# Kernel tuning notes

Measured on AMD Instinct MI355X. Metric: run time of the kernel, lower is better.

Reference implementation:

```python
"""One inference step (prompt group + sample group) of a 2-layer hybrid decoder trunk.

Each layer (pre-RMSNorm, adaLN shift/scale/gate from a per-sequence conditioning vector c):
  x = x + 0.5 * gate1 * SwiGLU_1(mod1(rmsnorm(x)))            # macaron half-step FFN
  x = x + gate2 * Mixer(mod2(rmsnorm(x)))                      # parallel token mixers
  x = x + 0.5 * gate3 * SwiGLU_2(mod3(rmsnorm(x)))            # macaron half-step FFN
Mixer: one combined input projection whose columns are partitioned among
  A) gated DeltaNet (8 heads, dk=dv=128, short causal conv on q|k|v, per-head decay, delta rule),
  B) GLA (4 heads, dk=128, dv=256, low-rank rank-16 data-dependent key-wise forget gate),
  C) Mamba-2 SSD (32 heads of dim 64, 4 B/C groups, state 128, causal conv on x|B|C, SiLU gate),
  plus three per-channel D_MODEL-wide sigmoid branch gates. Each branch is projected to D_MODEL,
  gated, summed, then passed through one output projection. Final RMSNorm.
All recurrences are exact per-token causal recurrences evaluated chunk by chunk with carried state.

Inputs: x_prompt (BATCH, SEQ, D_MODEL), x_sample (DEC_BATCH, DEC_SEQ, D_MODEL),
  state_gdn_conv (DEPTH, DEC_BATCH, CONV_WIDTH-1, GDN_CONV_DIM)
  state_gdn      (DEPTH, DEC_BATCH, GDN_HEADS, GDN_DK, GDN_DV)
  state_gla      (DEPTH, DEC_BATCH, GLA_HEADS, GLA_DK, GLA_DV)
  state_ssd_conv (DEPTH, DEC_BATCH, CONV_WIDTH-1, SSD_CONV_DIM)
  state_ssd      (DEPTH, DEC_BATCH, SSD_HEADS, SSD_HEADDIM, SSD_STATE)
  c_prompt (BATCH, D_MODEL), c_sample (DEC_BATCH, D_MODEL), then weights.
Output tuple:
  (y_prompt (BATCH, SEQ, D_MODEL), y_sample (DEC_BATCH, DEC_SEQ, D_MODEL),
   prompt states: gdn_conv (DEPTH, BATCH, CONV_WIDTH-1, GDN_CONV_DIM), gdn (DEPTH, BATCH, GDN_HEADS, GDN_DK, GDN_DV),
                  gla (DEPTH, BATCH, GLA_HEADS, GLA_DK, GLA_DV), ssd_conv (DEPTH, BATCH, CONV_WIDTH-1, SSD_CONV_DIM),
                  ssd (DEPTH, BATCH, SSD_HEADS, SSD_HEADDIM, SSD_STATE),
   sample states: the same five arrays with leading dims (DEPTH, DEC_BATCH, ...)).
"""
import math
import jax, jax.numpy as jnp
from jax import lax
import numpy as np

D_MODEL = 2048
BATCH = 4
SEQ = 2048
DEPTH = 2
DEC_BATCH = 128
DEC_SEQ = 1

GDN_HEADS = 8
GDN_DK = 128
GDN_DV = 128
GLA_HEADS = 4
GLA_DK = 128
GLA_DV = 256
GLA_RANK = 16
GLA_TAU = 16.0
SSD_HEADS = 32
SSD_HEADDIM = 64
SSD_GROUPS = 4
SSD_STATE = 128
SSD_INNER = SSD_HEADS * SSD_HEADDIM
SSD_NORM_GROUPS = SSD_GROUPS
CONV_WIDTH = 4
CHUNK = 64
D_FF = 5504
N_BRANCH = 3
N_MOD = 9
EPS = 1e-6

GDN_QK = GDN_HEADS * GDN_DK
GDN_V = GDN_HEADS * GDN_DV
GDN_CONV_DIM = 2 * GDN_QK + GDN_V
GLA_QK = GLA_HEADS * GLA_DK
GLA_V = GLA_HEADS * GLA_DV
SSD_BC = SSD_GROUPS * SSD_STATE
SSD_CONV_DIM = SSD_INNER + 2 * SSD_BC
IN_SPLITS = (GDN_CONV_DIM, GDN_V, GDN_HEADS, GDN_HEADS,
             GLA_QK, GLA_QK, GLA_V, GLA_RANK, GLA_V,
             SSD_INNER, SSD_CONV_DIM, SSD_HEADS,
             N_BRANCH * D_MODEL)
IN_TOTAL = sum(IN_SPLITS)


def split_cols(t, sizes):
    offs = [int(o) for o in np.cumsum(sizes)[:-1]]
    return jnp.split(t, offs, axis=-1)


def rms_norm(x, w):
    xf = x.astype(jnp.float32)
    y = xf * lax.rsqrt(jnp.mean(xf * xf, axis=-1, keepdims=True) + EPS)
    return (y * w.astype(jnp.float32)).astype(x.dtype)


def l2norm(x):
    return x * lax.rsqrt(jnp.sum(x * x, axis=-1, keepdims=True) + EPS)


def swiglu(h, wg, wu, wd):
    return (jax.nn.silu(h @ wg) * (h @ wu)) @ wd


def causal_conv(x, buf, w):
    """Depthwise causal conv. x (B,L,C), buf (B,W-1,C) previous inputs, w (W,C)."""
    L = x.shape[1]
    xp = jnp.concatenate([buf.astype(x.dtype), x], axis=1)
    y = xp[:, 0:L] * w[0]
    for j in range(1, CONV_WIDTH):
        y = y + xp[:, j:j + L] * w[j]
    return y, xp[:, xp.shape[1] - (CONV_WIDTH - 1):]


def to_chunks(t, chunk):
    b, l = t.shape[:2]
    return jnp.moveaxis(t.reshape((b, l // chunk, chunk) + t.shape[2:]), 1, 0)


def from_chunks(t):
    n, b, c = t.shape[:3]
    return jnp.moveaxis(t, 0, 1).reshape((b, n * c) + t.shape[3:])


def gated_delta_rule(q, k, v, beta, g, S0, chunk):
    """S_t = exp(g_t)(I - beta_t k_t k_t^T) S_{t-1} + beta_t k_t v_t^T ; o_t = q_t^T S_t.
    q,k (B,L,H,DK), v (B,L,H,DV), beta,g (B,L,H), S0 (B,H,DK,DV). WY form per chunk."""
    tri = jnp.tril(jnp.ones((chunk, chunk), bool))
    strict = jnp.tril(jnp.ones((chunk, chunk), bool), -1)
    eye = jnp.eye(chunk, dtype=jnp.float32)
    dv = v.shape[-1]

    def step(S, inp):
        qc, kc, vc, bc, gc = inp
        gcum = jnp.cumsum(gc, axis=1).transpose(0, 2, 1)
        decay = jnp.exp(jnp.where(tri, gcum[..., :, None] - gcum[..., None, :], -jnp.inf))
        bt = bc.transpose(0, 2, 1)
        kk = jnp.einsum('bthd,bshd->bhts', kc, kc)
        a_mat = eye + jnp.where(strict, bt[..., :, None] * decay * kk, 0.0)
        rhs = jnp.concatenate([jnp.einsum('bshv,bhs->bhsv', vc, bt),
                               jnp.einsum('bshd,bhs->bhsd', kc, bt * jnp.exp(gcum))], axis=-1)
        sol = lax.linalg.triangular_solve(a_mat, rhs, left_side=True, lower=True, unit_diagonal=True)
        w = sol[..., :dv] - jnp.einsum('bhsd,bhdv->bhsv', sol[..., dv:], S)
        qk = jnp.einsum('bthd,bshd->bhts', qc, kc) * decay
        o = (jnp.einsum('bthd,bhdv->bhtv', qc, S) * jnp.exp(gcum)[..., None]
             + jnp.einsum('bhts,bhsv->bhtv', qk, w))
        g_last = gcum[..., -1:]
        S = S * jnp.exp(g_last)[..., None] + jnp.einsum('bshd,bhs,bhsv->bhdv', kc, jnp.exp(g_last - gcum), w)
        return S, o.transpose(0, 2, 1, 3)

    S, o = lax.scan(step, S0, tuple(to_chunks(t, chunk) for t in (q, k, v, beta, g)))
    return from_chunks(o), S


def gla_recurrence(q, k, v, log_a, S0, chunk):
    """S_t = diag(exp(log_a_t)) S_{t-1} + k_t^T v_t ; o_t = q_t S_t.
    q,k,log_a (B,L,H,DK), v (B,L,H,DV), S0 (B,H,DK,DV)."""
    tri = jnp.tril(jnp.ones((chunk, chunk), bool))[None, :, :, None, None]

    def step(S, inp):
        qc, kc, vc, ac = inp
        b = jnp.cumsum(ac, axis=1)
        decay = jnp.exp(jnp.where(tri, b[:, :, None] - b[:, None, :], -jnp.inf))
        att = jnp.sum(qc[:, :, None] * kc[:, None, :] * decay, axis=-1)
        o = (jnp.einsum('btsh,bshv->bthv', att, vc)
             + jnp.einsum('bthd,bhdv->bthv', qc * jnp.exp(b), S))
        b_last = b[:, -1]
        S = S * jnp.exp(b_last)[..., None] + jnp.einsum('bshd,bshv->bhdv', kc * jnp.exp(b_last[:, None] - b), vc)
        return S, o

    S, o = lax.scan(step, S0, tuple(to_chunks(t, chunk) for t in (q, k, v, log_a)))
    return from_chunks(o), S


def ssd_recurrence(x, dt, A, Bm, Cm, h0, chunk):
    """h_t = exp(dt_t A) h_{t-1} + dt_t x_t B_t^T ; y_t = h_t C_t.
    x (B,L,H,P), dt (B,L,H), A (H,), Bm,Cm (B,L,G,N), h0 (B,H,P,N)."""
    tri = jnp.tril(jnp.ones((chunk, chunk), bool))
    rep = x.shape[2] // Bm.shape[2]

    def step(h, inp):
        xc, dtc, bc, cc = inp
        acum = jnp.cumsum(dtc * A, axis=1).transpose(0, 2, 1)
        decay = jnp.exp(jnp.where(tri, acum[..., :, None] - acum[..., None, :], -jnp.inf))
        cb = jnp.repeat(jnp.einsum('btgn,bsgn->bgts', cc, bc), rep, axis=1)
        xdt = xc * dtc[..., None]
        ch = jnp.repeat(cc, rep, axis=2)
        bh = jnp.repeat(bc, rep, axis=2)
        y = (jnp.einsum('bhts,bshp->bthp', cb * decay, xdt)
             + jnp.einsum('bthn,bhpn->bthp', ch, h) * jnp.exp(acum).transpose(0, 2, 1)[..., None])
        a_last = acum[..., -1:]
        h = h * jnp.exp(a_last)[..., None] + jnp.einsum('bshn,bhs,bshp->bhpn', bh, jnp.exp(a_last - acum), xdt)
        return h, y

    h, y = lax.scan(step, h0, tuple(to_chunks(t, chunk) for t in (x, dt, Bm, Cm)))
    return from_chunks(y), h


def token_mixer(xn, p, conv_a_buf, s_a, s_b, conv_c_buf, s_c):
    f32 = jnp.float32
    bsz, L, _ = xn.shape
    (qkv_a, z_a, beta_a, dec_a, q_b, k_b, v_b, lr_b, r_b,
     z_c, xbc_c, dt_c, gates) = split_cols(xn @ p['w_in'], IN_SPLITS)

    qkv_a, conv_a_new = causal_conv(qkv_a, conv_a_buf, p['gdn_conv_w'])
    q_a, k_a, v_a = split_cols(jax.nn.silu(qkv_a.astype(f32)), (GDN_QK, GDN_QK, GDN_V))
    q_a = l2norm(q_a.reshape(bsz, L, GDN_HEADS, GDN_DK)) * (GDN_DK ** -0.5)
    k_a = l2norm(k_a.reshape(bsz, L, GDN_HEADS, GDN_DK))
    v_a = v_a.reshape(bsz, L, GDN_HEADS, GDN_DV)
    beta_a = jax.nn.sigmoid(beta_a.astype(f32))
    g_a = -jnp.exp(p['gdn_a_log'].astype(f32)) * jax.nn.softplus(dec_a.astype(f32) + p['gdn_dt_bias'].astype(f32))

    q_b = q_b.astype(f32).reshape(bsz, L, GLA_HEADS, GLA_DK) * (GLA_DK ** -0.5)
    k_b = k_b.astype(f32).reshape(bsz, L, GLA_HEADS, GLA_DK)
    v_b = v_b.astype(f32).reshape(bsz, L, GLA_HEADS, GLA_DV)
    la_b = (jax.nn.log_sigmoid((lr_b @ p['gla_w_gate'] + p['gla_b_gate']).astype(f32)) / GLA_TAU
            ).reshape(bsz, L, GLA_HEADS, GLA_DK)

    xbc_c, conv_c_new = causal_conv(xbc_c, conv_c_buf, p['ssd_conv_w'])
    xbc_c = jax.nn.silu((xbc_c + p['ssd_conv_b']).astype(f32))
    x_c, b_c, c_c = split_cols(xbc_c, (SSD_INNER, SSD_BC, SSD_BC))
    x_c = x_c.reshape(bsz, L, SSD_HEADS, SSD_HEADDIM)
    b_c = b_c.reshape(bsz, L, SSD_GROUPS, SSD_STATE)
    c_c = c_c.reshape(bsz, L, SSD_GROUPS, SSD_STATE)
    dt = jax.nn.softplus(dt_c.astype(f32) + p['ssd_dt_bias'].astype(f32))
    A = -jnp.exp(p['ssd_a_log'].astype(f32))

    chunk = min(CHUNK, L)
    Lp = -(-L // chunk) * chunk

    def pad(t):
        return jnp.pad(t, [(0, 0), (0, Lp - L)] + [(0, 0)] * (t.ndim - 2))

    o_a, s_a_new = gated_delta_rule(pad(q_a), pad(k_a), pad(v_a), pad(beta_a), pad(g_a), s_a.astype(f32), chunk)
    o_b, s_b_new = gla_recurrence(pad(q_b), pad(k_b), pad(v_b), pad(la_b), s_b.astype(f32), chunk)
    y_c, s_c_new = ssd_recurrence(pad(x_c), pad(dt), A, pad(b_c), pad(c_c), s_c.astype(f32), chunk)

    o_a = (rms_norm(o_a[:, :L], p['gdn_norm_w'])
           * jax.nn.silu(z_a.astype(f32).reshape(bsz, L, GDN_HEADS, GDN_DV))).reshape(bsz, L, GDN_V)
    o_b = (rms_norm(o_b[:, :L], p['gla_norm_w'])
           * jax.nn.silu(r_b.astype(f32).reshape(bsz, L, GLA_HEADS, GLA_DV))).reshape(bsz, L, GLA_V)
    y_c = (y_c[:, :L] + p['ssd_d'].astype(f32)[:, None] * x_c).reshape(bsz, L, SSD_INNER)
    y_c = y_c * jax.nn.silu(z_c.astype(f32))
    y_c = rms_norm(y_c.reshape(bsz, L, SSD_NORM_GROUPS, SSD_INNER // SSD_NORM_GROUPS),
                   p['ssd_norm_w'].reshape(SSD_NORM_GROUPS, SSD_INNER // SSD_NORM_GROUPS)).reshape(bsz, L, SSD_INNER)

    g_a_br, g_b_br, g_c_br = jnp.split(jax.nn.sigmoid(gates.astype(f32)), N_BRANCH, axis=-1)
    merged = (g_a_br * (o_a @ p['w_branch_gdn']) + g_b_br * (o_b @ p['w_branch_gla'])
              + g_c_br * (y_c @ p['w_branch_ssd']))
    out = (merged @ p['w_out']).astype(xn.dtype)
    new_state = (conv_a_new.astype(conv_a_buf.dtype), s_a_new.astype(s_a.dtype), s_b_new.astype(s_b.dtype),
                 conv_c_new.astype(conv_c_buf.dtype), s_c_new.astype(s_c.dtype))
    return out, new_state


def decoder_layer(x, c, p, st):
    mod = jax.nn.silu(c) @ p['w_ada'] + p['b_ada']
    sh1, sc1, gt1, sh2, sc2, gt2, sh3, sc3, gt3 = jnp.split(mod[:, None, :], N_MOD, axis=-1)
    h = rms_norm(x, p['norm1']) * (1.0 + sc1) + sh1
    x = x + 0.5 * gt1 * swiglu(h, p['ffn1_wg'], p['ffn1_wu'], p['ffn1_wd'])
    h = rms_norm(x, p['norm2']) * (1.0 + sc2) + sh2
    m, st = token_mixer(h, p, *st)
    x = x + gt2 * m
    h = rms_norm(x, p['norm3']) * (1.0 + sc3) + sh3
    x = x + 0.5 * gt3 * swiglu(h, p['ffn2_wg'], p['ffn2_wu'], p['ffn2_wd'])
    return x, st


def run_trunk(x, c, states, layer_params, final_norm):
    per_layer = []
    for l in range(DEPTH):
        x, st = decoder_layer(x, c, layer_params[l], tuple(s[l] for s in states))
        per_layer.append(st)
    new_states = tuple(jnp.stack([st[i] for st in per_layer]) for i in range(len(states)))
    return rms_norm(x, final_norm), new_states


def setup_inputs(seed: int = 0) -> dict:
    key = jax.random.key(seed)
    ks = jax.random.split(key, 48)
    f32 = jnp.float32
    L, D = DEPTH, D_MODEL

    def nrm(k, shape, scale):
        return scale * jax.random.normal(k, shape, f32)

    def gain(k, shape):
        return 1.0 + nrm(k, shape, 0.02)

    def dt_bias(k, shape):
        dt = jnp.exp(jax.random.uniform(k, shape, f32, math.log(1e-3), math.log(1e-1)))
        return dt + jnp.log(-jnp.expm1(-dt))

    def a_log(k, shape):
        return jnp.log(jax.random.uniform(k, shape, f32, 1.0, 16.0))

    return {
        "x_prompt": nrm(ks[0], (BATCH, SEQ, D), 1.0),
        "x_sample": nrm(ks[1], (DEC_BATCH, DEC_SEQ, D), 1.0),
        "state_gdn_conv": nrm(ks[2], (L, DEC_BATCH, CONV_WIDTH - 1, GDN_CONV_DIM), 1.0),
        "state_gdn": nrm(ks[3], (L, DEC_BATCH, GDN_HEADS, GDN_DK, GDN_DV), 0.1),
        "state_gla": nrm(ks[4], (L, DEC_BATCH, GLA_HEADS, GLA_DK, GLA_DV), 0.1),
        "state_ssd_conv": nrm(ks[5], (L, DEC_BATCH, CONV_WIDTH - 1, SSD_CONV_DIM), 1.0),
        "state_ssd": nrm(ks[6], (L, DEC_BATCH, SSD_HEADS, SSD_HEADDIM, SSD_STATE), 0.1),
        "c_prompt": nrm(ks[7], (BATCH, D), 1.0),
        "c_sample": nrm(ks[8], (DEC_BATCH, D), 1.0),
        "w_ada": nrm(ks[9], (L, D, N_MOD * D), 0.5 * D ** -0.5),
        "b_ada": nrm(ks[10], (L, N_MOD * D), 0.02),
        "norm1": gain(ks[11], (L, D)),
        "norm2": gain(ks[12], (L, D)),
        "norm3": gain(ks[13], (L, D)),
        "ffn1_wg": nrm(ks[14], (L, D, D_FF), D ** -0.5),
        "ffn1_wu": nrm(ks[15], (L, D, D_FF), D ** -0.5),
        "ffn1_wd": nrm(ks[16], (L, D_FF, D), D_FF ** -0.5),
        "ffn2_wg": nrm(ks[17], (L, D, D_FF), D ** -0.5),
        "ffn2_wu": nrm(ks[18], (L, D, D_FF), D ** -0.5),
        "ffn2_wd": nrm(ks[19], (L, D_FF, D), D_FF ** -0.5),
        "w_in": nrm(ks[20], (L, D, IN_TOTAL), D ** -0.5),
        "gdn_conv_w": nrm(ks[21], (L, CONV_WIDTH, GDN_CONV_DIM), CONV_WIDTH ** -0.5),
        "gdn_a_log": a_log(ks[22], (L, GDN_HEADS)),
        "gdn_dt_bias": dt_bias(ks[23], (L, GDN_HEADS)),
        "gdn_norm_w": gain(ks[24], (L, GDN_DV)),
        "gla_w_gate": nrm(ks[25], (L, GLA_RANK, GLA_QK), GLA_RANK ** -0.5),
        "gla_b_gate": nrm(ks[26], (L, GLA_QK), 0.02),
        "gla_norm_w": gain(ks[27], (L, GLA_DV)),
        "ssd_conv_w": nrm(ks[28], (L, CONV_WIDTH, SSD_CONV_DIM), CONV_WIDTH ** -0.5),
        "ssd_conv_b": nrm(ks[29], (L, SSD_CONV_DIM), 0.02),
        "ssd_a_log": a_log(ks[30], (L, SSD_HEADS)),
        "ssd_dt_bias": dt_bias(ks[31], (L, SSD_HEADS)),
        "ssd_d": gain(ks[32], (L, SSD_HEADS)),
        "ssd_norm_w": gain(ks[33], (L, SSD_INNER)),
        "w_branch_gdn": nrm(ks[34], (L, GDN_V, D), GDN_V ** -0.5),
        "w_branch_gla": nrm(ks[35], (L, GLA_V, D), GLA_V ** -0.5),
        "w_branch_ssd": nrm(ks[36], (L, SSD_INNER, D), SSD_INNER ** -0.5),
        "w_out": nrm(ks[37], (L, D, D), D ** -0.5),
        "final_norm": gain(ks[38], (D,)),
    }


def reference(x_prompt, x_sample, state_gdn_conv, state_gdn, state_gla, state_ssd_conv, state_ssd,
              c_prompt, c_sample, w_ada, b_ada, norm1, norm2, norm3,
              ffn1_wg, ffn1_wu, ffn1_wd, ffn2_wg, ffn2_wu, ffn2_wd,
              w_in, gdn_conv_w, gdn_a_log, gdn_dt_bias, gdn_norm_w,
              gla_w_gate, gla_b_gate, gla_norm_w,
              ssd_conv_w, ssd_conv_b, ssd_a_log, ssd_dt_bias, ssd_d, ssd_norm_w,
              w_branch_gdn, w_branch_gla, w_branch_ssd, w_out, final_norm):
    layer_params = [dict(w_ada=w_ada[l], b_ada=b_ada[l], norm1=norm1[l], norm2=norm2[l], norm3=norm3[l],
                         ffn1_wg=ffn1_wg[l], ffn1_wu=ffn1_wu[l], ffn1_wd=ffn1_wd[l],
                         ffn2_wg=ffn2_wg[l], ffn2_wu=ffn2_wu[l], ffn2_wd=ffn2_wd[l],
                         w_in=w_in[l], gdn_conv_w=gdn_conv_w[l], gdn_a_log=gdn_a_log[l],
                         gdn_dt_bias=gdn_dt_bias[l], gdn_norm_w=gdn_norm_w[l],
                         gla_w_gate=gla_w_gate[l], gla_b_gate=gla_b_gate[l], gla_norm_w=gla_norm_w[l],
                         ssd_conv_w=ssd_conv_w[l], ssd_conv_b=ssd_conv_b[l], ssd_a_log=ssd_a_log[l],
                         ssd_dt_bias=ssd_dt_bias[l], ssd_d=ssd_d[l], ssd_norm_w=ssd_norm_w[l],
                         w_branch_gdn=w_branch_gdn[l], w_branch_gla=w_branch_gla[l],
                         w_branch_ssd=w_branch_ssd[l], w_out=w_out[l])
                    for l in range(DEPTH)]
    sample_states = (state_gdn_conv, state_gdn, state_gla, state_ssd_conv, state_ssd)
    nb = x_prompt.shape[0]
    prompt_states = tuple(jnp.zeros((s.shape[0], nb) + s.shape[2:], x_prompt.dtype) for s in sample_states)
    y_prompt, (p_gdn_conv, p_gdn, p_gla, p_ssd_conv, p_ssd) = run_trunk(
        x_prompt, c_prompt, prompt_states, layer_params, final_norm)
    y_sample, (s_gdn_conv, s_gdn, s_gla, s_ssd_conv, s_ssd) = run_trunk(
        x_sample, c_sample, sample_states, layer_params, final_norm)
    return (y_prompt, y_sample, p_gdn_conv, p_gdn, p_gla, p_ssd_conv, p_ssd,
            s_gdn_conv, s_gdn, s_gla, s_ssd_conv, s_ssd)
```

## Files before the change

### kernel.hip

```cpp
#define MK_N_LAUNCHES 1
#define REPMASK 0
#include <hip/hip_runtime.h>
#include <cstdio>
#include <cstdint>

#define LAS __attribute__((address_space(3)))
typedef unsigned short bf16_t;
typedef short bf16x8 __attribute__((ext_vector_type(8)));
typedef float f32x4 __attribute__((ext_vector_type(4)));
typedef float f32x2 __attribute__((ext_vector_type(2)));
typedef unsigned u32x4 __attribute__((ext_vector_type(4)));
typedef unsigned u32x2 __attribute__((ext_vector_type(2)));

constexpr int D = 2048, NB = 4, SEQ = 2048, NPT = NB * SEQ  , NS = 128  , MT = NPT + NS  , MP = 8448  ;
constexpr int NCR = NB + NS;
constexpr int FF = 5504, NMOD = 9 * D;
constexpr int NIN = 18496, PW = 18432  , NINP = 18688  , SW = 64  ;
constexpr int P_QKVA = 0, P_ZA = 3072, P_QB = 4096, P_KB = 4608, P_VB = 5120, P_RB = 6144, P_ZC = 7168, P_XBC = 9216, P_GATES = 12288;
constexpr int S_BETA = 0, S_DEC = 8, S_LR = 16, S_DT = 32;
constexpr int NCHUNK = 32, CH = 64;
constexpr float EPS = 1e-6f;

__device__ __forceinline__ unsigned f2bf(float f) { unsigned u = __builtin_bit_cast(unsigned, f); return (u + 0x7fffu + ((u >> 16) & 1u)) >> 16; }
__device__ __forceinline__ unsigned pk2(float lo, float hi) { return f2bf(lo) | (f2bf(hi) << 16); }
__device__ __forceinline__ float bf2f(unsigned short b) { return __builtin_bit_cast(float, ((unsigned)b) << 16); }
__device__ __forceinline__ float bflo(unsigned w) { return __builtin_bit_cast(float, w << 16); }
__device__ __forceinline__ float bfhi(unsigned w) { return __builtin_bit_cast(float, w & 0xffff0000u); }
__device__ __forceinline__ float fast_rcp(float x) { return __builtin_amdgcn_rcpf(x); }
__device__ __forceinline__ float sigmoidf_(float x) { return fast_rcp(1.f + __expf(-x)); }
__device__ __forceinline__ float siluf_(float x) { return x * sigmoidf_(x); }
__device__ __forceinline__ float softplusf_(float x) { return fmaxf(x, 0.f) + __logf(1.f + __expf(-fabsf(x))); }
__device__ __forceinline__ float logsigmoidf_(float x) { return fminf(x, 0.f) - __logf(1.f + __expf(-fabsf(x))); }
__device__ __forceinline__ float wave_sum(float v) {
#pragma unroll
    for (int o = 1; o < 64; o <<= 1) v += __shfl_xor(v, o);
    return v;
}
__device__ __forceinline__ int ltid() { int t = threadIdx.x; asm volatile("" : "+v"(t)); return t; }
#define LDS_WAIT() asm volatile("s_waitcnt lgkmcnt(0)" ::: "memory")
#define VM_WAIT() asm volatile("s_waitcnt vmcnt(0)" ::: "memory")

namespace pg8 {
constexpr int BM = 256, BK = 64, HALF = 128, HTB = HALF * BK * 2, STAGE_BYTES = 8 * HTB, NXCD = 8, WGM = 8;
__host__ __device__ __forceinline__ int lds_byte(int r, int c) { const int st = (r >> 4) * 2 + (c >> 5), rr = r & 15, cc = c & 31, ob = rr * 64 + cc * 2; return st * 1024 + (ob ^ (((ob >> 9) & 1) << 5)); }
__host__ __device__ __forceinline__ void stage_rc(int b, int& R, int& C) { const int st = b / 1024, sb = b % 1024, swz = sb ^ (((sb >> 9) & 1) << 5); R = (st >> 1) * 16 + swz / 64; C = (st & 1) * 32 + (swz % 64) / 2; }
__host__ __device__ __forceinline__ int perm32(int rho) { const int n = rho >> 4, i = rho & 15; return 8 * (i >> 2) + 4 * n + (i & 3); }

struct Unit { int pm, pn, k0, nt, seg; };
struct Gemm { const bf16_t* A; const bf16_t* Bt; int K; };

struct Sched {
    int nM, nN, nwg, G, c, nseg, nt;
    __device__ __forceinline__ void init(int nM_, int nN_, int G_, int c_, int K) { nM = nM_; nN = nN_; nwg = nM * nN; G = G_; c = c_; nseg = 1; nt = K / BK; }
    __device__ __forceinline__ bool next(int i, Unit& u) const {
        const int ui = (nseg == 1) ? i : i / 3, sg = (nseg == 1) ? 0 : i - 3 * ui;
        const long L = (long)ui * G + c; if (L >= nwg) return false;
        int wgid = (int)L; { const int q = nwg / NXCD, r = nwg % NXCD, xcd = wgid % NXCD, off = wgid / NXCD; wgid = (xcd < r ? xcd * (q + 1) : r * (q + 1) + (xcd - r) * q) + off; }
        const int nig = WGM * nN, gid = wgid / nig, fm = gid * WGM, gsz = (nM - fm) < WGM ? (nM - fm) : WGM;
        u.pm = fm + ((wgid % nig) % gsz); u.pn = (wgid % nig) / gsz;
        u.k0 = sg * 1024; u.nt = (nseg == 1) ? nt : (sg == 2 ? 32 : 16); u.seg = sg; return true;
    }
};
__device__ __forceinline__ unsigned cvt_pk_bf16(float lo, float hi) { unsigned r; asm volatile("v_cvt_pk_bf16_f32 %0, %1, %2" : "=v"(r) : "v"(lo), "v"(hi)); return r; }

template <class Epi>
__device__ __forceinline__ void gemm_phase(LAS unsigned char* lds, const Gemm g, const Sched& S, const Epi& E) {
    const int tid = ltid(), wid = __builtin_amdgcn_readfirstlane(tid >> 6), lane = tid & 63, wr = wid >> 2, wc = wid & 3, fr = lane & 15, fq = lane >> 4;
    const int K = g.K;
    unsigned voffA[2], voffB[2];
#pragma unroll
    for (int i = 0; i < 2; ++i) { int R, C; stage_rc(tid * 16 + i * 8192, R, C); const int Rb = Epi::PERM ? ((R & ~31) + perm32(R & 31)) : R;
        voffA[i] = (unsigned)(R * K + C) * 2u; voffB[i] = (unsigned)(Rb * K + C) * 2u; }
    const size_t kstep = (size_t)(BK * 2);
    const size_t hstep = (size_t)HALF * K * 2;
    const size_t tstep = 2 * hstep;
    const unsigned ldsw = (unsigned)wid * 1024u;
    const int aoff = lds_byte(wr * 64 + fr, fq * 8), boff = lds_byte(wc * 32 + fr, fq * 8);
#define PG8_SA(b, h) (((b) * 2 + (h)) * HTB)
#define PG8_SB(b, h) ((4 + (b) * 2 + (h)) * HTB)
#define PG8_STAGE(bufoff, gbase, voff) do { _Pragma("unroll") for (int _i = 0; _i < 2; ++_i) \
        __builtin_amdgcn_global_load_lds((const unsigned*)((const char*)(gbase) + (voff)[_i]), (LAS unsigned*)(lds + (bufoff) + ldsw + _i * 8192), 16, 0, 0); } while (0)
#define PG8_LDA(dst, b, h) do { _Pragma("unroll") for (int m = 0; m < 4; ++m) _Pragma("unroll") for (int k = 0; k < 2; ++k) dst[m][k] = *(const LAS bf16x8*)(lds + PG8_SA(b, h) + aoff + m * 2048 + k * 1024); } while (0)
#define PG8_LDB(dst, b, h) do { _Pragma("unroll") for (int n = 0; n < 2; ++n) _Pragma("unroll") for (int k = 0; k < 2; ++k) dst[n][k] = *(const LAS bf16x8*)(lds + PG8_SB(b, h) + boff + n * 2048 + k * 1024); } while (0)
#define PG8_MMA(ai, bj, At, Bt) do { __builtin_amdgcn_s_setprio(1); _Pragma("unroll") for (int m = 0; m < 4; ++m) _Pragma("unroll") for (int n = 0; n < 2; ++n) _Pragma("unroll") for (int k = 0; k < 2; ++k) \
        acc[ai][bj][m][n] = __builtin_amdgcn_mfma_f32_16x16x32_bf16(Bt[n][k], At[m][k], acc[ai][bj][m][n], 0, 0, 0); __builtin_amdgcn_s_setprio(0); } while (0)
#define PG8_WAIT_V(n) asm volatile("s_waitcnt vmcnt(" #n ")" ::: "memory")
#define PG8_WAIT_L(n) asm volatile("s_waitcnt lgkmcnt(" #n ")" ::: "memory")
#define PG8_BAR __builtin_amdgcn_s_barrier()
#define PG8_SCHED __builtin_amdgcn_sched_barrier(0)
    Unit cur, nxt; int ui = 0;
    if (!S.next(0, cur)) return;
    f32x4 acc[2][2][4][2];
#pragma unroll
    for (int a = 0; a < 2; ++a)
#pragma unroll
        for (int b = 0; b < 2; ++b)
#pragma unroll
            for (int m = 0; m < 4; ++m)
#pragma unroll
                for (int n = 0; n < 2; ++n) acc[a][b][m][n] = (f32x4){0.f, 0.f, 0.f, 0.f};
    bf16x8 At[4][2], B0[2][2], B1[2][2];
    const char* cA = (const char*)g.A + (size_t)cur.pm * tstep + (size_t)cur.k0 * 2; const char* cB = (const char*)g.Bt + (size_t)cur.pn * tstep + (size_t)cur.k0 * 2;
    PG8_STAGE(PG8_SB(0, 0), cB, voffB); PG8_STAGE(PG8_SB(0, 1), cB + hstep, voffB); PG8_STAGE(PG8_SA(0, 0), cA, voffA); PG8_STAGE(PG8_SA(0, 1), cA + hstep, voffA);
    if (wr == 1) PG8_BAR;
    PG8_WAIT_V(2); PG8_BAR;
    PG8_STAGE(PG8_SB(1, 0), cB + kstep, voffB); PG8_STAGE(PG8_SA(1, 0), cA + kstep, voffA); PG8_STAGE(PG8_SB(1, 1), cB + hstep + kstep, voffB);
    PG8_WAIT_V(6); PG8_BAR;
    for (;;) {
        const bool has_next = S.next(ui + 1, nxt);
        const char* nA = has_next ? (const char*)g.A + (size_t)nxt.pm * tstep + (size_t)nxt.k0 * 2 : cA; const char* nB = has_next ? (const char*)g.Bt + (size_t)nxt.pn * tstep + (size_t)nxt.k0 * 2 : cB;
        const int nt = cur.nt;
        for (int t = 0; t < nt; t += 2) {
            const bool last = (t == nt - 2);
            const char* a1 = cA + (size_t)(t + 1) * kstep;
            const char* a2 = last ? nA : cA + (size_t)(t + 2) * kstep; const char* b2 = last ? nB : cB + (size_t)(t + 2) * kstep;
            const char* a3 = a2 + kstep; const char* b3 = b2 + kstep;
            PG8_LDB(B0, 0, 0); PG8_LDB(B1, 0, 1); PG8_SCHED; PG8_LDA(At, 0, 0); PG8_STAGE(PG8_SA(1, 1), a1 + hstep, voffA);
            PG8_WAIT_V(8); PG8_WAIT_L(0); PG8_BAR; PG8_MMA(0, 0, At, B0); PG8_MMA(0, 1, At, B1); PG8_BAR; PG8_SCHED;
            PG8_LDA(At, 0, 1); PG8_STAGE(PG8_SB(0, 0), b2, voffB); PG8_STAGE(PG8_SB(0, 1), b2 + hstep, voffB); PG8_STAGE(PG8_SA(0, 0), a2, voffA);
            PG8_WAIT_V(8); PG8_WAIT_L(0); PG8_BAR; PG8_MMA(1, 0, At, B0); PG8_MMA(1, 1, At, B1); PG8_BAR; PG8_SCHED;
            PG8_LDB(B0, 1, 0); PG8_LDB(B1, 1, 1); PG8_SCHED; PG8_LDA(At, 1, 0); PG8_STAGE(PG8_SA(0, 1), a2 + hstep, voffA);
            PG8_WAIT_V(8); PG8_WAIT_L(0); PG8_BAR; PG8_MMA(0, 0, At, B0); PG8_MMA(0, 1, At, B1); PG8_BAR; PG8_SCHED;
            PG8_LDA(At, 1, 1); PG8_STAGE(PG8_SB(1, 0), b3, voffB); PG8_STAGE(PG8_SB(1, 1), b3 + hstep, voffB); PG8_STAGE(PG8_SA(1, 0), a3, voffA);
            PG8_WAIT_V(8); PG8_WAIT_L(0); PG8_BAR; PG8_MMA(1, 0, At, B0); PG8_MMA(1, 1, At, B1); PG8_BAR; PG8_SCHED;
        }
        if (wr == 0) PG8_BAR;
        E(acc, cur, wr, wc, fr, fq);
        if (!has_next) break;
#pragma unroll
        for (int a = 0; a < 2; ++a)
#pragma unroll
            for (int b = 0; b < 2; ++b)
#pragma unroll
                for (int m = 0; m < 4; ++m)
#pragma unroll
                    for (int n = 0; n < 2; ++n) acc[a][b][m][n] = (f32x4){0.f, 0.f, 0.f, 0.f};
        cur = nxt; cA = nA; cB = nB; ++ui;
        if (wr == 1) PG8_BAR;
    }
    PG8_WAIT_V(0);
    PG8_BAR;
#undef PG8_SA
#undef PG8_SB
#undef PG8_STAGE
#undef PG8_LDA
#undef PG8_LDB
#undef PG8_MMA
#undef PG8_WAIT_V
#undef PG8_WAIT_L
#undef PG8_BAR
#undef PG8_SCHED
}
}

#define XB_TMO      128
#define XB_XCNT(j)  (256  + 64 * (j))
#define XB_XSUB(j)  (1280 + 64 * (j))
#define XB_XGEN(j)  (2304 + 64 * (j))
#define XB_TOP      3328
#define XB_TOPGEN   3392
#define XCD_BAR_WORDS 3456
#define XB_SPIN_CAP (1u << 18)
__device__ __forceinline__ unsigned xb_ld(unsigned* p)              { return __hip_atomic_load(p, __ATOMIC_RELAXED, __HIP_MEMORY_SCOPE_AGENT); }
__device__ __forceinline__ unsigned xb_add(unsigned* p, unsigned v) { return __hip_atomic_fetch_add(p, v, __ATOMIC_RELAXED, __HIP_MEMORY_SCOPE_AGENT); }
__device__ __forceinline__ unsigned xb_xcc_id() { return (unsigned)__builtin_amdgcn_s_getreg((3 << 11) | 20) & 0xFu; }
#define XB_SPIN(cond, bar) do { unsigned _sp = 0; while (cond) { __builtin_amdgcn_s_sleep(1); \
    if ((++_sp & 255u) == 0u) { if (xb_ld(&(bar)[XB_TMO])) break; if (_sp > XB_SPIN_CAP) { atomicAdd(&(bar)[XB_TMO], 1u); break; } } } } while (0)
struct XcdBarrier { unsigned* bar; unsigned x; volatile LAS unsigned* st; };
__device__ __forceinline__ XcdBarrier xcd_barrier_post(unsigned* bar, volatile LAS unsigned* st) {
    XcdBarrier b; b.bar = bar; b.x = xb_xcc_id(); b.st = st;
    if (threadIdx.x == 0) (void)xb_add(&bar[XB_XCNT(b.x)], 1u);
    return b;
}
__device__ __forceinline__ void xcd_barrier_complete(unsigned* bar, unsigned x, unsigned& nloc, unsigned& nx) {
    const unsigned G = gridDim.x * gridDim.y * gridDim.z;
    unsigned sum, cnt, mine, sp = 0u;
    for (;;) {
        sum = 0u; cnt = 0u; mine = 0u;
#pragma unroll
        for (unsigned j = 0; j < 16; ++j) { const unsigned c = xb_ld(&bar[XB_XCNT(j)]); sum += c; cnt += (c > 0u) ? 1u : 0u; mine = (j == x) ? c : mine; }
        if (sum == G) break;
        __builtin_amdgcn_s_sleep(1);
        if ((++sp & 255u) == 0u) { if (xb_ld(&bar[XB_TMO])) break; if (sp > XB_SPIN_CAP) { atomicAdd(&bar[XB_TMO], 1u); break; } }
    }
    nloc = mine > 0u ? mine : 1u; nx = cnt > 0u ? cnt : 1u;
}
__device__ __forceinline__ void xcd_barrier(const XcdBarrier& b) {
    asm volatile("s_waitcnt vmcnt(0)" ::: "memory");
    __syncthreads();
    if (threadIdx.x == 0) {
        unsigned* bar = b.bar;
        __builtin_amdgcn_s_waitcnt(0);
        unsigned nloc = b.st[0], nx = b.st[1];
        if (nloc == 0u) { xcd_barrier_complete(bar, b.x, nloc, nx); b.st[0] = nloc; b.st[1] = nx; }
        const unsigned old = xb_add(&bar[XB_XSUB(b.x)], 1u);
        const unsigned gen = old / nloc;
        if (old + 1u == (gen + 1u) * nloc) {
            __builtin_amdgcn_fence(__ATOMIC_RELEASE, "agent");
            asm volatile("s_waitcnt vmcnt(0)" ::: "memory");
            const unsigned og = xb_add(&bar[XB_TOP], 1u);
            const unsigned tg = og / nx;
            if (og + 1u == (tg + 1u) * nx) xb_add(&bar[XB_TOPGEN], 1u);
            else XB_SPIN(xb_ld(&bar[XB_TOPGEN]) == tg, bar);
            __builtin_amdgcn_fence(__ATOMIC_ACQUIRE, "agent");
            xb_add(&bar[XB_XGEN(b.x)], 1u);
            asm volatile("s_waitcnt vmcnt(0)" ::: "memory");
        } else {
            XB_SPIN(xb_ld(&bar[XB_XGEN(b.x)]) == gen, bar);
            __builtin_amdgcn_fence(__ATOMIC_ACQUIRE, "agent");
            asm volatile("s_waitcnt vmcnt(0)" ::: "memory");
        }
    }
    __syncthreads();
}

constexpr size_t al(size_t x) { return (x + 0xFFFFFull) & ~(size_t)0xFFFFFull; }
constexpr size_t WS_CTL = 0, CTL_BYTES = 1u << 20;
constexpr size_t SZ_WGU = (size_t)2 * FF * D * 2, SZ_WD = (size_t)D * FF * 2, SZ_WIN = (size_t)NINP * D * 2, SZ_WBR = (size_t)D * 4096 * 2, SZ_WOUT = (size_t)D * D * 2;
constexpr size_t LW_GU1 = 0, LW_D1 = LW_GU1 + al(SZ_WGU), LW_GU2 = LW_D1 + al(SZ_WD), LW_D2 = LW_GU2 + al(SZ_WGU), LW_IN = LW_D2 + al(SZ_WD), LW_BR = LW_IN + al(SZ_WIN), LW_OUT = LW_BR + al(SZ_WBR), LW_SIZE = LW_OUT + al(SZ_WOUT);
constexpr size_t WS_W = WS_CTL + CTL_BYTES;
constexpr size_t WS_MOD = WS_W + 2 * LW_SIZE;
constexpr size_t WS_SC = WS_MOD + al((size_t)2 * NCR * NMOD * 4);
constexpr size_t WS_X = WS_SC + al((size_t)144 * D * 2);
constexpr size_t WS_H = WS_X + al((size_t)MP * D * 4);
constexpr size_t WS_ACT = WS_H + al((size_t)MP * D * 2);
constexpr size_t WS_PROJ = WS_ACT + al((size_t)MP * FF * 2);
constexpr size_t WS_SMALL = WS_PROJ + al((size_t)MP * PW * 2);
constexpr size_t WS_BR = WS_SMALL + al((size_t)MP * SW * 4);
constexpr size_t WS_MRG = WS_BR + al((size_t)MP * 4096 * 2);
constexpr size_t WS_MRGB = WS_MRG + al((size_t)MP * D * 4);
constexpr size_t WS_MIX = WS_MRGB + al((size_t)MP * D * 2);

constexpr int RING_BYTES = 131072, LDS_BYTES = 147456, LDSCTL_OFF = LDS_BYTES - 64;
constexpr int NWAVES = 8, NTHR = 512;

struct Args { const float* in[39]; float* out; unsigned char* ws; int ph_lo, ph_hi; };

__device__ __forceinline__ int map_row(int mode, int n) {
    if (mode == 0) return n;
    if (mode == 1) return ((n >> 7) << 8) + (n & 127);
    if (mode == 2) return ((n >> 7) << 8) + 128 + (n & 127);
    if (n < 4096) return n;
    if (n < 4104) return PW + S_BETA + (n - 4096);
    if (n < 4112) return PW + S_DEC + (n - 4104);
    if (n < 4624) return P_QB + (n - 4112);
    if (n < 5136) return P_KB + (n - 4624);
    if (n < 6160) return P_VB + (n - 5136);
    if (n < 6176) return PW + S_LR + (n - 6160);
    if (n < 7200) return P_RB + (n - 6176);
    if (n < 9248) return P_ZC + (n - 7200);
    if (n < 12320) return P_XBC + (n - 9248);
    if (n < 12352) return PW + S_DT + (n - 12320);
    return P_GATES + (n - 12352);
}
__device__ __forceinline__ void transpose_item(const float* __restrict__ W, int N, bf16_t* __restrict__ WT, int KP, int koff, int mode, LAS float* scr, int kb, int nb, int lane) {
    const int k0 = 64 * kb, n0 = 32 * nb;
#pragma unroll 8
    for (int i = 0; i < 32; ++i) { const int kk = 2 * i + (lane >> 5); scr[kk * 33 + (lane & 31)] = W[(size_t)(k0 + kk) * N + n0 + (lane & 31)]; }
    LDS_WAIT(); asm volatile("" ::: "memory");
    const int c = lane & 7;
#pragma unroll
    for (int j = 0; j < 4; ++j) { const int n = (lane >> 3) + 8 * j; const LAS float* s = scr + (8 * c) * 33 + n;
        u32x4 o; o.x = pk2(s[0 * 33], s[1 * 33]); o.y = pk2(s[2 * 33], s[3 * 33]); o.z = pk2(s[4 * 33], s[5 * 33]); o.w = pk2(s[6 * 33], s[7 * 33]);
        *(u32x4*)(WT + (size_t)map_row(mode, n0 + n) * KP + koff + k0 + 8 * c) = o; }
    LDS_WAIT(); asm volatile("" ::: "memory");
}
struct CvtJob { const float* W; bf16_t* WT; int K, N, KP, koff, mode; };
__device__ __forceinline__ CvtJob cvt_job(const Args& a, int l, int j) {
    unsigned char* lw = a.ws + WS_W + (size_t)l * LW_SIZE;
    CvtJob r;
    switch (j) {
    case 0: r = CvtJob{a.in[14] + (size_t)l * D * FF, (bf16_t*)(lw + LW_GU1), D, FF, D, 0, 1}; break;
    case 1: r = CvtJob{a.in[15] + (size_t)l * D * FF, (bf16_t*)(lw + LW_GU1), D, FF, D, 0, 2}; break;
    case 2: r = CvtJob{a.in[16] + (size_t)l * FF * D, (bf16_t*)(lw + LW_D1), FF, D, FF, 0, 0}; break;
    case 3: r = CvtJob{a.in[17] + (size_t)l * D * FF, (bf16_t*)(lw + LW_GU2), D, FF, D, 0, 1}; break;
    case 4: r = CvtJob{a.in[18] + (size_t)l * D * FF, (bf16_t*)(lw + LW_GU2), D, FF, D, 0, 2}; break;
    case 5: r = CvtJob{a.in[19] + (size_t)l * FF * D, (bf16_t*)(lw + LW_D2), FF, D, FF, 0, 0}; break;
    case 6: r = CvtJob{a.in[20] + (size_t)l * D * NIN, (bf16_t*)(lw + LW_IN), D, NIN, D, 0, 3}; break;
    case 7: r = CvtJob{a.in[34] + (size_t)l * 1024 * D, (bf16_t*)(lw + LW_BR), 1024, D, 4096, 0, 0}; break;
    case 8: r = CvtJob{a.in[35] + (size_t)l * 1024 * D, (bf16_t*)(lw + LW_BR), 1024, D, 4096, 1024, 0}; break;
    case 9: r = CvtJob{a.in[36] + (size_t)l * 2048 * D, (bf16_t*)(lw + LW_BR), 2048, D, 4096, 2048, 0}; break;
    default: r = CvtJob{a.in[37] + (size_t)l * D * D, (bf16_t*)(lw + LW_OUT), D, D, D, 0, 0}; break;
    }
    return r;
}
__device__ __forceinline__ void p0_convert(const Args& a, LAS unsigned char* lds, int vcu, int G) {
    const int tid = ltid(), lane = tid & 63, wave = __builtin_amdgcn_readfirstlane(tid >> 6);
    LAS float* scr = (LAS float*)(lds + wave * 16384);
    const int gw = vcu * NWAVES + wave, NGW = G * NWAVES;
    for (int l = 0; l < 2; ++l)
        for (int j = 0; j < 11; ++j) {
            const CvtJob jb = cvt_job(a, l, j);
            const int nblk = jb.N / 32, nit = (jb.K / 64) * nblk;
            for (int it = gw; it < nit; it += NGW) transpose_item(jb.W, jb.N, jb.WT, jb.KP, jb.koff, jb.mode, scr, it / nblk, it % nblk, lane);
        }
    for (int l = 0; l < 2; ++l) {
        u32x4* p = (u32x4*)(a.ws + WS_W + (size_t)l * LW_SIZE + LW_IN + (size_t)NIN * D * 2);
        const int n16 = (NINP - NIN) * D * 2 / 16;
        for (int i = (vcu * NTHR + tid); i < n16; i += G * NTHR) p[i] = (u32x4){0u, 0u, 0u, 0u};
    }
    {
        const float* cp = a.in[7]; const float* cs = a.in[8]; unsigned* sc = (unsigned*)(a.ws + WS_SC);
        for (int i = vcu * NTHR + tid; i < 144 * D / 2; i += G * NTHR) {
            const int r = i / (D / 2), c2 = (i % (D / 2)) * 2; float v0 = 0.f, v1 = 0.f;
            if (r < NCR) { const float* src = r < NB ? cp + (size_t)r * D : cs + (size_t)(r - NB) * D; v0 = siluf_(src[c2]); v1 = siluf_(src[c2 + 1]); }
            sc[i] = pk2(v0, v1);
        }
    }
}

__device__ __forceinline__ void p1_mod(const Args& a, LAS unsigned char* lds, int vcu, int G) {
    const int tid = ltid(), lane = tid & 63, wave = __builtin_amdgcn_readfirstlane(tid >> 6), c16 = lane & 15, kq = lane >> 4;
    constexpr int BP = 1040, BSZ = 32 * BP, ASZ = 144 * 64, SLOT = BSZ + ASZ;
    const bf16_t* SC = (const bf16_t*)(a.ws + WS_SC);
    const int nunits = 2 * (NMOD / 256);
    for (int u = vcu; u < nunits; u += G) {
        const int l = u / (NMOD / 256), n0 = (u % (NMOD / 256)) * 256;
        const float* W = a.in[9] + (size_t)l * D * NMOD + n0;
        auto issue = [&](int ks) {
            LAS unsigned char* S = lds + (ks % 3) * SLOT;
            const float* wrow = W + (size_t)(ks * 32 + 4 * wave) * NMOD + 4 * lane;
#pragma unroll
            for (int i = 0; i < 4; ++i) __builtin_amdgcn_global_load_lds((const unsigned*)(wrow + (size_t)i * NMOD), (LAS unsigned*)(S + (4 * wave + i) * BP), 16, 0, 0);
            __builtin_amdgcn_global_load_lds((const unsigned*)(SC + (size_t)(16 * wave + (lane >> 2)) * D + ks * 32 + 8 * (lane & 3)), (LAS unsigned*)(S + BSZ + wave * 1024), 16, 0, 0);
            if (wave == 0) __builtin_amdgcn_global_load_lds((const unsigned*)(SC + (size_t)(128 + (lane >> 2)) * D + ks * 32 + 8 * (lane & 3)), (LAS unsigned*)(S + BSZ + 8 * 1024), 16, 0, 0);
        };
        f32x4 acc[9][2];
#pragma unroll
        for (int t = 0; t < 9; ++t) { acc[t][0] = (f32x4){0.f, 0.f, 0.f, 0.f}; acc[t][1] = (f32x4){0.f, 0.f, 0.f, 0.f}; }
        __syncthreads();
        issue(0); issue(1);
#pragma unroll 1
        for (int ks = 0; ks < 64; ++ks) {
            if (ks + 1 < 64) { if (wave == 0) asm volatile("s_waitcnt vmcnt(6)" ::: "memory"); else asm volatile("s_waitcnt vmcnt(5)" ::: "memory"); }
            else asm volatile("s_waitcnt vmcnt(0)" ::: "memory");
            __builtin_amdgcn_s_barrier(); asm volatile("" ::: "memory");
            if (ks + 2 < 64) issue(ks + 2);
            const LAS unsigned char* S = lds + (ks % 3) * SLOT;
            bf16x8 bfr[2];
#pragma unroll
            for (int g = 0; g < 2; ++g) {
                const LAS float* bp = (const LAS float*)(S + (8 * kq) * BP) + 32 * wave + 16 * g + c16;
                float w[8];
#pragma unroll
                for (int j = 0; j < 8; ++j) w[j] = bp[j * (BP / 4)];
                u32x4 p; p.x = pk2(w[0], w[1]); p.y = pk2(w[2], w[3]); p.z = pk2(w[4], w[5]); p.w = pk2(w[6], w[7]);
                bfr[g] = __builtin_bit_cast(bf16x8, p);
            }
#pragma unroll
            for (int t = 0; t < 9; ++t) {
                const bf16x8 af = *(const LAS bf16x8*)(S + BSZ + (16 * t + c16) * 64 + kq * 16);
                acc[t][0] = __builtin_amdgcn_mfma_f32_16x16x32_bf16(af, bfr[0], acc[t][0], 0, 0, 0);
                acc[t][1] = __builtin_amdgcn_mfma_f32_16x16x32_bf16(af, bfr[1], acc[t][1], 0, 0, 0);
            }
        }
        const float* bias = a.in[10] + (size_t)l * NMOD + n0 + 32 * wave;
        float* mod = (float*)(a.ws + WS_MOD) + (size_t)l * NCR * NMOD + n0 + 32 * wave;
        const float b0 = bias[c16], b1 = bias[16 + c16];
#pragma unroll
        for (int t = 0; t < 9; ++t)
#pragma unroll
            for (int j = 0; j < 4; ++j) { const int r = 16 * t + 4 * kq + j;
                if (r < NCR) { mod[(size_t)r * NMOD + c16] = acc[t][0][j] + b0; mod[(size_t)r * NMOD + 16 + c16] = acc[t][1][j] + b1; } }
    }
    __syncthreads();
}

__device__ __forceinline__ int cond_row(int m) { return m < NPT ? (m >> 11) : NB + (m - NPT); }
__device__ __forceinline__ void norm_mod_phase(const Args& a, int vcu, int G, int layer, int which  , bool first) {
    const int tid = ltid(), lane = tid & 63, wave = __builtin_amdgcn_readfirstlane(tid >> 6);
    const int gw = vcu * NWAVES + wave, NGW = G * NWAVES;
    float* X = (float*)(a.ws + WS_X); bf16_t* H = (bf16_t*)(a.ws + WS_H);
    const float* nw = a.in[11 + which] + (size_t)layer * D;
    const float* modl = (const float*)(a.ws + WS_MOD) + (size_t)layer * NCR * NMOD;
    for (int m = gw; m < MP; m += NGW) {
        u32x4* hrow = (u32x4*)(H + (size_t)m * D);
        if (m >= MT) {
#pragma unroll
            for (int j = 0; j < 4; ++j) hrow[64 * j + lane] = (u32x4){0u, 0u, 0u, 0u};
            continue;
        }
        const float* xr = first ? (m < NPT ? a.in[0] + (size_t)m * D : a.in[1] + (size_t)(m - NPT) * D) : X + (size_t)m * D;
        f32x4 v[8]; float s = 0.f;
#pragma unroll
        for (int j = 0; j < 4; ++j) {
            v[2 * j] = *(const f32x4*)(xr + 512 * j + 8 * lane); v[2 * j + 1] = *(const f32x4*)(xr + 512 * j + 8 * lane + 4);
            s += (v[2 * j].x * v[2 * j].x + v[2 * j].y * v[2 * j].y) + (v[2 * j].z * v[2 * j].z + v[2 * j].w * v[2 * j].w);
            s += (v[2 * j + 1].x * v[2 * j + 1].x + v[2 * j + 1].y * v[2 * j + 1].y) + (v[2 * j + 1].z * v[2 * j + 1].z + v[2 * j + 1].w * v[2 * j + 1].w);
        }
        if (first) {
            float* xo = X + (size_t)m * D;
#pragma unroll
            for (int j = 0; j < 4; ++j) { *(f32x4*)(xo + 512 * j + 8 * lane) = v[2 * j]; *(f32x4*)(xo + 512 * j + 8 * lane + 4) = v[2 * j + 1]; }
        }
        const float rstd = 1.0f / sqrtf(wave_sum(s) * (1.f / D) + EPS);
        const float* mr = modl + (size_t)cond_row(m) * NMOD + (size_t)(3 * which) * D;
#pragma unroll
        for (int j = 0; j < 4; ++j) {
            const int c = 512 * j + 8 * lane;
            const f32x4 w0 = *(const f32x4*)(nw + c), w1 = *(const f32x4*)(nw + c + 4);
            const f32x4 sh0 = *(const f32x4*)(mr + c), sh1 = *(const f32x4*)(mr + c + 4);
            const f32x4 sc0 = *(const f32x4*)(mr + D + c), sc1 = *(const f32x4*)(mr + D + c + 4);
            const f32x4 y0 = v[2 * j] * rstd * w0 * (sc0 + 1.0f) + sh0, y1 = v[2 * j + 1] * rstd * w1 * (sc1 + 1.0f) + sh1;
            u32x4 o; o.x = pk2(y0.x, y0.y); o.y = pk2(y0.z, y0.w); o.z = pk2(y1.x, y1.y); o.w = pk2(y1.z, y1.w);
            hrow[64 * j + lane] = o;
        }
    }
}
__device__ __forceinline__ void final_norm_phase(const Args& a, int vcu, int G) {
    const int tid = ltid(), lane = tid & 63, wave = __builtin_amdgcn_readfirstlane(tid >> 6);
    const int gw = vcu * NWAVES + wave, NGW = G * NWAVES;
    const float* X = (const float*)(a.ws + WS_X); const float* nw = a.in[38];
    for (int m = gw; m < MT; m += NGW) {
        const float* xr = X + (size_t)m * D; float* yo = a.out + (size_t)m * D;
        f32x4 v[8]; float s = 0.f;
#pragma unroll
        for (int j = 0; j < 8; ++j) { v[j] = *(const f32x4*)(xr + 256 * j + 4 * lane); s += (v[j].x * v[j].x + v[j].y * v[j].y) + (v[j].z * v[j].z + v[j].w * v[j].w); }
        const float rstd = 1.0f / sqrtf(wave_sum(s) * (1.f / D) + EPS);
#pragma unroll
        for (int j = 0; j < 8; ++j) { const f32x4 w = *(const f32x4*)(nw + 256 * j + 4 * lane); *(f32x4*)(yo + 256 * j + 4 * lane) = v[j] * rstd * w; }
    }
}

using pg8::Unit;
struct EpiSwiglu {
    static constexpr bool PERM = true;
    bf16_t* ACT;
    __device__ __forceinline__ void operator()(const f32x4 (&acc)[2][2][4][2], const Unit& u, int wr, int wc, int fr, int fq) const {
        const int row0 = u.pm * 256 + wr * 64 + fr, f0 = u.pn * 128 + wc * 32 + 8 * fq;
#pragma unroll
        for (int ai = 0; ai < 2; ++ai)
#pragma unroll
            for (int m = 0; m < 4; ++m) {
                const f32x4 g0 = acc[ai][0][m][0], g1 = acc[ai][0][m][1], u0 = acc[ai][1][m][0], u1 = acc[ai][1][m][1];
                float o[8];
#pragma unroll
                for (int j = 0; j < 4; ++j) { o[j] = siluf_(g0[j]) * u0[j]; o[4 + j] = siluf_(g1[j]) * u1[j]; }
                u32x4 w; w.x = pg8::cvt_pk_bf16(o[0], o[1]); w.y = pg8::cvt_pk_bf16(o[2], o[3]); w.z = pg8::cvt_pk_bf16(o[4], o[5]); w.w = pg8::cvt_pk_bf16(o[6], o[7]);
                *(u32x4*)(ACT + (size_t)(row0 + ai * 128 + m * 16) * FF + f0) = w;
            }
    }
};
struct EpiResid {
    static constexpr bool PERM = false;
    float* X; const float* gate; float scale;
    __device__ __forceinline__ void operator()(const f32x4 (&acc)[2][2][4][2], const Unit& u, int wr, int wc, int fr, int fq) const {
        const int row0 = u.pm * 256 + wr * 64 + fr, col0 = u.pn * 256 + wc * 32 + 4 * fq;
        const float* gr = gate + (size_t)(u.pm >> 3) * NMOD + col0;
        f32x4 gv[2][2];
#pragma unroll
        for (int bj = 0; bj < 2; ++bj)
#pragma unroll
            for (int n = 0; n < 2; ++n) gv[bj][n] = *(const f32x4*)(gr + bj * 128 + n * 16) * scale;
#pragma unroll
        for (int ai = 0; ai < 2; ++ai)
#pragma unroll
            for (int m = 0; m < 4; ++m) { float* rowp = X + (size_t)(row0 + ai * 128 + m * 16) * D + col0;
#pragma unroll
                for (int bj = 0; bj < 2; ++bj)
#pragma unroll
                    for (int n = 0; n < 2; ++n) { f32x4* p = (f32x4*)(rowp + bj * 128 + n * 16); *p = *p + gv[bj][n] * acc[ai][bj][m][n]; } }
    }
};
struct EpiWin {
    static constexpr bool PERM = true;
    bf16_t* PROJ; float* SMALL;
    __device__ __forceinline__ void operator()(const f32x4 (&acc)[2][2][4][2], const Unit& u, int wr, int wc, int fr, int fq) const {
        const int row0 = u.pm * 256 + wr * 64 + fr;
        if (u.pn < PW / 256) {
            const int col0 = u.pn * 256 + wc * 32 + 8 * fq;
#pragma unroll
            for (int ai = 0; ai < 2; ++ai)
#pragma unroll
                for (int m = 0; m < 4; ++m) { bf16_t* rowp = PROJ + (size_t)(row0 + ai * 128 + m * 16) * PW + col0;
#pragma unroll
                    for (int bj = 0; bj < 2; ++bj) { const f32x4 v0 = acc[ai][bj][m][0], v1 = acc[ai][bj][m][1];
                        u32x4 w; w.x = pg8::cvt_pk_bf16(v0[0], v0[1]); w.y = pg8::cvt_pk_bf16(v0[2], v0[3]); w.z = pg8::cvt_pk_bf16(v1[0], v1[1]); w.w = pg8::cvt_pk_bf16(v1[2], v1[3]);
                        *(u32x4*)(rowp + bj * 128) = w; } }
        } else if (wc < 2) {
            const int col0 = wc * 32 + 8 * fq;
#pragma unroll
            for (int ai = 0; ai < 2; ++ai)
#pragma unroll
                for (int m = 0; m < 4; ++m) { float* rowp = SMALL + (size_t)(row0 + ai * 128 + m * 16) * SW + col0;
                    *(f32x4*)(rowp) = acc[ai][0][m][0]; *(f32x4*)(rowp + 4) = acc[ai][0][m][1]; }
        }
    }
};
struct EpiBranch {
    static constexpr bool PERM = false;
    float* MRG; bf16_t* MRGB; const bf16_t* PROJ;
    __device__ __forceinline__ void operator()(const f32x4 (&acc)[2][2][4][2], const Unit& u, int wr, int wc, int fr, int fq) const {
        const int row0 = u.pm * 256 + wr * 64 + fr, col0 = u.pn * 256 + wc * 32 + 4 * fq;
#pragma unroll
        for (int ai = 0; ai < 2; ++ai)
#pragma unroll
            for (int m = 0; m < 4; ++m) { const size_t r = (size_t)(row0 + ai * 128 + m * 16);
#pragma unroll
                for (int bj = 0; bj < 2; ++bj)
#pragma unroll
                    for (int n = 0; n < 2; ++n) { const int c = col0 + bj * 128 + n * 16;
                        const u32x2 gw = *(const u32x2*)(PROJ + r * PW + P_GATES + u.seg * D + c);
                        f32x4 gv; gv.x = sigmoidf_(bflo(gw.x)); gv.y = sigmoidf_(bfhi(gw.x)); gv.z = sigmoidf_(bflo(gw.y)); gv.w = sigmoidf_(bfhi(gw.y));
                        f32x4 v = gv * acc[ai][bj][m][n];
                        f32x4* mp = (f32x4*)(MRG + r * D + c);
                        if (u.seg > 0) v = v + *mp;
                        if (u.seg < 2) *mp = v;
                        else { u32x2 w; w.x = pg8::cvt_pk_bf16(v.x, v.y); w.y = pg8::cvt_pk_bf16(v.z, v.w); *(u32x2*)(MRGB + r * D + c) = w; } }
                asm volatile("" ::: "memory"); }
    }
};

__device__ __forceinline__ void skinny_gemm(const Args& a, LAS unsigned char* lds, int vcu, int G, const bf16_t* A, int lda, const bf16_t* Bt, int ldb, int nseg, int klen0, int klen1, int klen2,
                                            int mode, float* X, const float* gate, float scale, bf16_t* MRGB, const bf16_t* PROJ) {
    const int tid = ltid(), lane = tid & 63, wave = __builtin_amdgcn_readfirstlane(tid >> 6), c16 = lane & 15, kq = lane >> 4;
    LAS float* red = (LAS float*)lds;
    for (int w = vcu; w < 256; w += G) {
        const int n0 = 16 * (w >> 1), r0 = NPT + 64 * (w & 1);
        float gsum[4] = {0.f, 0.f, 0.f, 0.f};
        int kbase = 0;
        for (int sg = 0; sg < nseg; ++sg) {
            const int klen = sg == 0 ? klen0 : (sg == 1 ? klen1 : klen2);
            f32x4 acc[4];
#pragma unroll
            for (int t = 0; t < 4; ++t) acc[t] = (f32x4){0.f, 0.f, 0.f, 0.f};
            const int nks = klen / 32;
            const bf16_t* bp = Bt + (size_t)(n0 + c16) * ldb + kbase + 8 * kq;
            const bf16_t* ap = A + (size_t)(r0 + c16) * lda + kbase + 8 * kq;
#pragma unroll 1
            for (int ks = wave; ks < nks; ks += 2 * NWAVES) {
                const int k0 = ks * 32, k1 = (ks + NWAVES) * 32; const bool two = (ks + NWAVES) < nks;
                bf16x8 b0 = *(const bf16x8*)(bp + k0), a0[4], b1, a1[4];
#pragma unroll
                for (int t = 0; t < 4; ++t) a0[t] = *(const bf16x8*)(ap + (size_t)(16 * t) * lda + k0);
                if (two) {
                    b1 = *(const bf16x8*)(bp + k1);
#pragma unroll
                    for (int t = 0; t < 4; ++t) a1[t] = *(const bf16x8*)(ap + (size_t)(16 * t) * lda + k1);
                }
#pragma unroll
                for (int t = 0; t < 4; ++t) acc[t] = __builtin_amdgcn_mfma_f32_16x16x32_bf16(b0, a0[t], acc[t], 0, 0, 0);
                if (two) {
#pragma unroll
                    for (int t = 0; t < 4; ++t) acc[t] = __builtin_amdgcn_mfma_f32_16x16x32_bf16(b1, a1[t], acc[t], 0, 0, 0);
                }
            }
#pragma unroll
            for (int t = 0; t < 4; ++t) *(LAS f32x4*)(red + ((wave * 64 + 16 * t + c16) * 16 + 4 * kq)) = acc[t];
            __syncthreads();
            if (tid < 256) {
                const int r = tid >> 2, c4 = (tid & 3) * 4;
                f32x4 s = (f32x4){0.f, 0.f, 0.f, 0.f};
#pragma unroll
                for (int wv = 0; wv < 8; ++wv) s = s + *(const LAS f32x4*)(red + ((wv * 64 + r) * 16 + c4));
                if (mode == 1) {
                    const u32x2 gw = *(const u32x2*)(PROJ + (size_t)(r0 + r) * PW + P_GATES + sg * D + n0 + c4);
                    gsum[0] += sigmoidf_(bflo(gw.x)) * s.x; gsum[1] += sigmoidf_(bfhi(gw.x)) * s.y; gsum[2] += sigmoidf_(bflo(gw.y)) * s.z; gsum[3] += sigmoidf_(bfhi(gw.y)) * s.w;
                } else { gsum[0] += s.x; gsum[1] += s.y; gsum[2] += s.z; gsum[3] += s.w; }
            }
            __syncthreads();
            kbase += klen;
        }
        if (tid < 256) {
            const int r = r0 + (tid >> 2), c = n0 + (tid & 3) * 4;
            if (mode == 0) {
                const f32x4 gv = *(const f32x4*)(gate + (size_t)cond_row(r) * NMOD + c) * scale;
                f32x4* p = (f32x4*)(X + (size_t)r * D + c);
                *p = *p + gv * (f32x4){gsum[0], gsum[1], gsum[2], gsum[3]};
            } else {
                u32x2 o; o.x = pk2(gsum[0], gsum[1]); o.y = pk2(gsum[2], gsum[3]); *(u32x2*)(MRGB + (size_t)r * D + c) = o;
            }
        }
    }
}

constexpr size_t WS_GQKV = WS_MIX;
constexpr size_t WS_GB = WS_GQKV + al((size_t)MP * 3072 * 2);
constexpr size_t WS_LA = WS_GB + al((size_t)MP * 16 * 4);
constexpr size_t WS_XBC = WS_LA + al((size_t)MP * 512 * 4);
constexpr size_t WS_DT = WS_XBC + al((size_t)MP * 3072 * 2);
constexpr int NGU = NB * NCHUNK * 8, NLU = NB * NCHUNK * 4, NSU = NB * NCHUNK * 32, NSG = NB * NCHUNK * 4;
constexpr size_t WS_G_WK = WS_DT + al((size_t)MP * 32 * 4);
constexpr size_t WS_G_QD = WS_G_WK + al((size_t)NGU * 8192 * 2);
constexpr size_t WS_G_KDT = WS_G_QD + al((size_t)NGU * 8192 * 2);
constexpr size_t WS_G_QKD = WS_G_KDT + al((size_t)NGU * 8192 * 2);
constexpr size_t WS_G_UT = WS_G_QKD + al((size_t)NGU * 4096 * 2);
constexpr size_t WS_G_EGL = WS_G_UT + al((size_t)NGU * 8192 * 4);
constexpr size_t WS_L_QB = WS_G_EGL + al((size_t)NGU * 4);
constexpr size_t WS_L_ATT = WS_L_QB + al((size_t)NLU * 8192 * 2);
constexpr size_t WS_L_KDT = WS_L_ATT + al((size_t)NLU * 4096 * 2);
constexpr size_t WS_L_VT = WS_L_KDT + al((size_t)NLU * 8192 * 2);
constexpr size_t WS_L_EBL = WS_L_VT + al((size_t)NLU * 16384 * 2);
constexpr size_t WS_S_MH = WS_L_EBL + al((size_t)NLU * 128 * 4);
constexpr size_t WS_S_XDTT = WS_S_MH + al((size_t)NSU * 4096 * 2);
constexpr size_t WS_S_XDT2T = WS_S_XDTT + al((size_t)NSU * 4096 * 2);
constexpr size_t WS_S_EA = WS_S_XDT2T + al((size_t)NSU * 4096 * 2);
constexpr size_t WS_S_EAL = WS_S_EA + al((size_t)NSU * 64 * 4);
constexpr size_t WS_S_BT = WS_S_EAL + al((size_t)NSU * 4);
constexpr size_t WS_OA = WS_S_BT + al((size_t)NSG * 8192 * 2);
constexpr size_t WS_OB = WS_OA + al((size_t)MP * 1024 * 2);
constexpr size_t WS_YC = WS_OB + al((size_t)MP * 1024 * 2);
constexpr size_t WS_END = WS_YC + al((size_t)MP * 2048 * 2);

constexpr size_t O_YP = 0, O_YS = O_YP + (size_t)NPT * D, O_PGC = O_YS + (size_t)NS * D, O_PG = O_PGC + (size_t)2 * NB * 3 * 3072, O_PL = O_PG + (size_t)2 * NB * 8 * 16384,
                 O_PSC = O_PL + (size_t)2 * NB * 4 * 32768, O_PS = O_PSC + (size_t)2 * NB * 3 * 3072, O_SGC = O_PS + (size_t)2 * NB * 32 * 8192, O_SG = O_SGC + (size_t)2 * NS * 3 * 3072,
                 O_SL = O_SG + (size_t)2 * NS * 8 * 16384, O_SSC = O_SL + (size_t)2 * NS * 4 * 32768, O_SS = O_SSC + (size_t)2 * NS * 3 * 3072, O_END = O_SS + (size_t)2 * NS * 32 * 8192;

__device__ __forceinline__ void unpack8(const u32x4 w, float (&f)[8]) { f[0] = bflo(w.x); f[1] = bfhi(w.x); f[2] = bflo(w.y); f[3] = bfhi(w.y); f[4] = bflo(w.z); f[5] = bfhi(w.z); f[6] = bflo(w.w); f[7] = bfhi(w.w); }
__device__ __forceinline__ u32x4 pack8(const float (&f)[8]) { u32x4 w; w.x = pk2(f[0], f[1]); w.y = pk2(f[2], f[3]); w.z = pk2(f[4], f[5]); w.w = pk2(f[6], f[7]); return w; }

__device__ __forceinline__ void store8f(float* p, const float (&f)[8]) { *(f32x4*)p = (f32x4){f[0], f[1], f[2], f[3]}; *(f32x4*)(p + 4) = (f32x4){f[4], f[5], f[6], f[7]}; }
__device__ __forceinline__ void load8f(const float* p, float (&f)[8]) { const f32x4 a = *(const f32x4*)p, b = *(const f32x4*)(p + 4); f[0] = a.x; f[1] = a.y; f[2] = a.z; f[3] = a.w; f[4] = b.x; f[5] = b.y; f[6] = b.z; f[7] = b.w; }
template <int KIND  >
__device__ __forceinline__ u32x4 conv_out(const float (&w)[4][8], const float (&bias)[8], const float (&p3)[8], const float (&p2)[8], const float (&p1)[8], const float (&raw)[8]) {
    float y[8]; float ss = 0.f;
#pragma unroll
    for (int i = 0; i < 8; ++i) { float v = p3[i] * w[0][i] + p2[i] * w[1][i] + p1[i] * w[2][i] + raw[i] * w[3][i]; if (KIND == 3) v += bias[i]; v = siluf_(v); y[i] = v; ss += v * v; }
    if (KIND < 2) {
        ss += __shfl_xor(ss, 1); ss += __shfl_xor(ss, 2); ss += __shfl_xor(ss, 4); ss += __shfl_xor(ss, 8);
        const float r = (1.0f / sqrtf(ss + EPS)) * (KIND == 0 ? 0.08838834764831845f : 1.0f);
#pragma unroll
        for (int i = 0; i < 8; ++i) y[i] *= r;
    }
    return pack8(y);
}
constexpr int M1_T = 32;
template <int KIND>
__device__ __forceinline__ void m1_strip(const Args& a, int layer, int slab  , int strip, int lane) {
    constexpr bool SSD = (KIND == 3);
    const bf16_t* PROJ = (const bf16_t*)(a.ws + WS_PROJ) + (SSD ? P_XBC : P_QKVA);
    bf16_t* OUT = (bf16_t*)(a.ws + (SSD ? WS_XBC : WS_GQKV));
    const float* cw = (SSD ? a.in[28] : a.in[21]) + (size_t)layer * 4 * 3072;
    const int ch = slab * 512 + lane * 8;
    float w[4][8], bias[8];
#pragma unroll
    for (int j = 0; j < 4; ++j) load8f(cw + j * 3072 + ch, w[j]);
    if (SSD) load8f(a.in[29] + (size_t)layer * 3072 + ch, bias); else { for (int i = 0; i < 8; ++i) bias[i] = 0.f; }
    const int m0 = strip * M1_T, t0 = m0 & (SEQ - 1), b = m0 >> 11;
    float p1[8], p2[8], p3[8], raw[8];
    if (t0 == 0) { for (int i = 0; i < 8; ++i) { p1[i] = 0.f; p2[i] = 0.f; p3[i] = 0.f; } }
    else { unpack8(*(const u32x4*)(PROJ + (size_t)(m0 - 1) * PW + ch), p1); unpack8(*(const u32x4*)(PROJ + (size_t)(m0 - 2) * PW + ch), p2); unpack8(*(const u32x4*)(PROJ + (size_t)(m0 - 3) * PW + ch), p3); }
    float* cso = a.out + (SSD ? O_PSC : O_PGC) + ((size_t)layer * NB + b) * 3 * 3072 + ch;
#pragma unroll 1
    for (int tg = 0; tg < M1_T; tg += 8) {
        u32x4 rw[8];
#pragma unroll
        for (int j = 0; j < 8; ++j) rw[j] = *(const u32x4*)(PROJ + (size_t)(m0 + tg + j) * PW + ch);
#pragma unroll
        for (int j = 0; j < 8; ++j) {
            const int t = tg + j, m = m0 + t;
            unpack8(rw[j], raw);
            *(u32x4*)(OUT + (size_t)m * 3072 + ch) = conv_out<KIND>(w, bias, p3, p2, p1, raw);
            if (t0 + t >= SEQ - 3) store8f(cso + (size_t)(t0 + t - (SEQ - 3)) * 3072, raw);
#pragma unroll
            for (int i = 0; i < 8; ++i) { p3[i] = p2[i]; p2[i] = p1[i]; p1[i] = raw[i]; }
        }
    }
}
template <int KIND>
__device__ __forceinline__ void m1_samp(const Args& a, int layer, int slab, int grp, int lane) {
    constexpr bool SSD = (KIND == 3);
    const bf16_t* PROJ = (const bf16_t*)(a.ws + WS_PROJ) + (SSD ? P_XBC : P_QKVA);
    bf16_t* OUT = (bf16_t*)(a.ws + (SSD ? WS_XBC : WS_GQKV));
    const float* cw = (SSD ? a.in[28] : a.in[21]) + (size_t)layer * 4 * 3072;
    const int ch = slab * 512 + lane * 8;
    float w[4][8], bias[8];
#pragma unroll
    for (int j = 0; j < 4; ++j) load8f(cw + j * 3072 + ch, w[j]);
    if (SSD) load8f(a.in[29] + (size_t)layer * 3072 + ch, bias); else { for (int i = 0; i < 8; ++i) bias[i] = 0.f; }
#pragma unroll 1
    for (int q0 = 0; q0 < 16; q0 += 2) {
        float p1[2][8], p2[2][8], p3[2][8]; u32x4 rw[2];
#pragma unroll
        for (int q = 0; q < 2; ++q) {
            const int s = grp * 16 + q0 + q;
            const float* st = (SSD ? a.in[5] : a.in[2]) + ((size_t)layer * NS + s) * 3 * 3072 + ch;
            load8f(st, p3[q]); load8f(st + 3072, p2[q]); load8f(st + 6144, p1[q]);
            rw[q] = *(const u32x4*)(PROJ + (size_t)(NPT + s) * PW + ch);
        }
#pragma unroll
        for (int q = 0; q < 2; ++q) {
            const int s = grp * 16 + q0 + q, m = NPT + s;
            float* so = a.out + (SSD ? O_SSC : O_SGC) + ((size_t)layer * NS + s) * 3 * 3072 + ch;
            float raw[8]; unpack8(rw[q], raw);
            *(u32x4*)(OUT + (size_t)m * 3072 + ch) = conv_out<KIND>(w, bias, p3[q], p2[q], p1[q], raw);
            store8f(so, p2[q]); store8f(so + 3072, p1[q]); store8f(so + 6144, raw);
        }
    }
}
__device__ __forceinline__ void m1_phase(const Args& a, int vcu, int G, int layer) {
    const int tid = ltid(), lane = tid & 63, wave = __builtin_amdgcn_readfirstlane(tid >> 6);
    const int gw = vcu * NWAVES + wave, NGW = G * NWAVES;
    constexpr int NSTRIP = NPT / M1_T, NT_P = 12 * NSTRIP, NT_S = 12 * (NS / 16);
#pragma unroll 1
    for (int task = gw; task < NT_P + NT_S; task += NGW) {
        const bool samp = task >= NT_P; const int tk = samp ? task - NT_P : task;
        const int slab12 = tk % 12, idx = tk / 12, slab = slab12 % 6;
#ifndef M1_NO_STRIP
        if (!samp) {
            if (slab12 >= 6) m1_strip<3>(a, layer, slab, idx, lane);
            else if (slab < 2) m1_strip<0>(a, layer, slab, idx, lane);
            else if (slab < 4) m1_strip<1>(a, layer, slab, idx, lane);
            else m1_strip<2>(a, layer, slab, idx, lane);
        }
#endif
#ifndef M1_NO_SAMP
        if (samp) {
            if (slab12 >= 6) m1_samp<3>(a, layer, slab, idx, lane);
            else if (slab < 2) m1_samp<0>(a, layer, slab, idx, lane);
            else if (slab < 4) m1_samp<1>(a, layer, slab, idx, lane);
            else m1_samp<2>(a, layer, slab, idx, lane);
        }
#endif
    }
#ifndef M1_NO_SCALAR
    const float* SMALL = (const float*)(a.ws + WS_SMALL); float* GB = (float*)(a.ws + WS_GB); float* LA = (float*)(a.ws + WS_LA); float* DT = (float*)(a.ws + WS_DT);
    const float* Wg = a.in[25] + (size_t)layer * 16 * 512; const float* bg = a.in[26] + (size_t)layer * 512;
#pragma unroll 1
    for (int task = gw; task < MT / 2; task += NGW) {
        float bgv[8];
        load8f(bg + lane * 8, bgv);
        const float alog = lane < 8 ? -__expf(a.in[22][layer * 8 + lane]) : 0.f, dtb = lane < 8 ? a.in[23][layer * 8 + lane] : 0.f, sdb = lane < 32 ? a.in[31][layer * 32 + lane] : 0.f;
        f32x4 lrv[2][4]; float sb[2], sd[2], sdt[2];
#pragma unroll
        for (int q = 0; q < 2; ++q) {
            const float* sm = SMALL + (size_t)(task * 2 + q) * SW;
#pragma unroll
            for (int i = 0; i < 4; ++i) lrv[q][i] = *(const f32x4*)(sm + S_LR + 4 * i);
            sb[q] = sm[S_BETA + (lane & 7)]; sd[q] = sm[S_DEC + (lane & 7)]; sdt[q] = sm[S_DT + (lane & 31)];
        }
        float acc[2][8];
#pragma unroll
        for (int q = 0; q < 2; ++q)
#pragma unroll
            for (int i = 0; i < 8; ++i) acc[q][i] = bgv[i];
#pragma unroll
        for (int r4 = 0; r4 < 4; ++r4) {
            float wg[4][8];
#pragma unroll
            for (int rr = 0; rr < 4; ++rr) load8f(Wg + (4 * r4 + rr) * 512 + lane * 8, wg[rr]);
#pragma unroll
            for (int rr = 0; rr < 4; ++rr)
#pragma unroll
                for (int q = 0; q < 2; ++q) { const float lr = lrv[q][r4][rr];
#pragma unroll
                    for (int i = 0; i < 8; ++i) acc[q][i] += lr * wg[rr][i]; }
            asm volatile("" ::: "memory");
        }
#pragma unroll
        for (int q = 0; q < 2; ++q) {
            const int m = task * 2 + q;
            if (lane < 8) { GB[(size_t)m * 16 + lane] = sigmoidf_(sb[q]); GB[(size_t)m * 16 + 8 + lane] = alog * softplusf_(sd[q] + dtb); }
            if (lane < 32) DT[(size_t)m * 32 + lane] = softplusf_(sdt[q] + sdb);
#pragma unroll
            for (int i = 0; i < 8; ++i) acc[q][i] = logsigmoidf_(acc[q][i]) * (1.0f / 16.0f);
            store8f(LA + (size_t)m * 512 + lane * 8, acc[q]);
            asm volatile("" ::: "memory");
        }
    }
#endif
}

__device__ __forceinline__ void tile_g2l(const bf16_t* g, size_t gp, LAS bf16_t* l, int lp, int R, int C, int tid) {
    const int cpr = C / 8, n = R * cpr;
    for (int i = tid; i < n; i += NTHR) { const int r = i / cpr, c = (i % cpr) * 8; *(LAS u32x4*)(l + r * lp + c) = *(const u32x4*)(g + (size_t)r * gp + c); }
}
__device__ __forceinline__ bf16x8 frag(const LAS bf16_t* l, int lp, int r0, int k0, int lane) { return *(const LAS bf16x8*)(l + (r0 + (lane & 15)) * lp + k0 + 8 * (lane >> 4)); }
#define MFMA16(a, b, c) __builtin_amdgcn_mfma_f32_16x16x32_bf16((a), (b), (c), 0, 0, 0)
template <bool TO_LDS, bool TO_GLB>
__device__ __forceinline__ void transpose_scale(const LAS bf16_t* src, int sp, int C, const LAS float* sc, LAS bf16_t* dl, int dp, bf16_t* dg, int tid) {
    const int npass = C / 128;
    const int spair = tid & 31, cg = tid >> 5;
    const float s0 = sc ? sc[2 * spair] : 1.f, s1 = sc ? sc[2 * spair + 1] : 1.f;
    for (int p = 0; p < npass; ++p) {
        const int c0 = p * 128 + cg * 8;
        float a[8], b[8];
        unpack8(*(const LAS u32x4*)(src + (2 * spair) * sp + c0), a); unpack8(*(const LAS u32x4*)(src + (2 * spair + 1) * sp + c0), b);
#pragma unroll
        for (int i = 0; i < 8; ++i) {
            const unsigned w = pk2(a[i] * s0, b[i] * s1);
            if (TO_LDS) *(LAS unsigned*)(dl + (c0 + i) * dp + 2 * spair) = w;
            if (TO_GLB) *(unsigned*)(dg + (size_t)(c0 + i) * 64 + 2 * spair) = w;
        }
    }
}

__device__ __forceinline__ void m2_gdn_unit(const Args& a, LAS unsigned char* lds, int uid) {
    const int tid = ltid(), lane = tid & 63, wave = __builtin_amdgcn_readfirstlane(tid >> 6), c16 = lane & 15, kq = lane >> 4;
    const int h = uid & 7, bc = uid >> 3, m0 = bc * 64;
    LAS bf16_t* Kt = (LAS bf16_t*)(lds);
    LAS bf16_t* Qt = (LAS bf16_t*)(lds + 17408);
    LAS bf16_t* Vt = (LAS bf16_t*)(lds + 34816);
    LAS float* Lm = (LAS float*)(lds + 52224);
    LAS float* Tm = (LAS float*)(lds + 69632);
    LAS bf16_t* VBT = (LAS bf16_t*)(lds + 87040);
    LAS bf16_t* KBT = (LAS bf16_t*)(lds + 105472);
    LAS float* sm = (LAS float*)(lds + 123904);
    LAS float* s_gc = sm, *s_beta = sm + 64, *s_eg = sm + 128, *s_egl = sm + 192, *s_bk = sm + 256;
    LAS bf16_t* Tb = Qt; LAS float* Ys = (LAS float*)Vt;
    const bf16_t* GQKV = (const bf16_t*)(a.ws + WS_GQKV); const float* GB = (const float*)(a.ws + WS_GB);
    bf16_t* G_WK = (bf16_t*)(a.ws + WS_G_WK) + (size_t)uid * 8192; bf16_t* G_QD = (bf16_t*)(a.ws + WS_G_QD) + (size_t)uid * 8192; bf16_t* G_KDT = (bf16_t*)(a.ws + WS_G_KDT) + (size_t)uid * 8192;
    bf16_t* G_QKD = (bf16_t*)(a.ws + WS_G_QKD) + (size_t)uid * 4096; float* G_UT = (float*)(a.ws + WS_G_UT) + (size_t)uid * 8192; float* G_EGL = (float*)(a.ws + WS_G_EGL);
    tile_g2l(GQKV + (size_t)m0 * 3072 + h * 128, 3072, Qt, 136, 64, 128, tid);
    tile_g2l(GQKV + (size_t)m0 * 3072 + 1024 + h * 128, 3072, Kt, 136, 64, 128, tid);
    tile_g2l(GQKV + (size_t)m0 * 3072 + 2048 + h * 128, 3072, Vt, 136, 64, 128, tid);
    if (wave == 0) {
        const float beta = GB[(size_t)(m0 + lane) * 16 + h], g = GB[(size_t)(m0 + lane) * 16 + 8 + h];
        float gc = g;
#pragma unroll
        for (int o = 1; o < 64; o <<= 1) { const float v = __shfl_up(gc, o); if (lane >= o) gc += v; }
        const float gl = __shfl(gc, 63);
        s_gc[lane] = gc; s_beta[lane] = beta; s_eg[lane] = __expf(gc); s_egl[lane] = __expf(gl - gc); s_bk[lane] = beta * __expf(gc);
        if (lane == 0) G_EGL[uid] = __expf(gl);
    }
    __syncthreads();
    for (int i = tid; i < 1024; i += NTHR) { const int r = i >> 4, c = (i & 15) * 8; float f[8]; unpack8(*(const LAS u32x4*)(Qt + r * 136 + c), f); const float e = s_eg[r];
#pragma unroll
        for (int j = 0; j < 8; ++j) f[j] *= e;
        *(u32x4*)(G_QD + r * 128 + c) = pack8(f); }
    transpose_scale<true, false>(Vt, 136, 128, s_beta, VBT, 72, nullptr, tid);
    transpose_scale<true, false>(Kt, 136, 128, s_bk, KBT, 72, nullptr, tid);
    transpose_scale<false, true>(Kt, 136, 128, s_egl, nullptr, 0, G_KDT, tid);
    {
        const int ti = wave >> 1;
#pragma unroll
        for (int jj = 0; jj < 2; ++jj) {
            const int tj = (wave & 1) * 2 + jj;
            f32x4 akk = (f32x4){0.f, 0.f, 0.f, 0.f}, aqk = (f32x4){0.f, 0.f, 0.f, 0.f};
            if (tj <= ti) {
#pragma unroll
                for (int ks = 0; ks < 4; ++ks) {
                    const bf16x8 bk = frag(Kt, 136, 16 * tj, 32 * ks, lane);
                    akk = MFMA16(frag(Kt, 136, 16 * ti, 32 * ks, lane), bk, akk);
                    aqk = MFMA16(frag(Qt, 136, 16 * ti, 32 * ks, lane), bk, aqk);
                }
            }
            const int s = 16 * tj + c16; const float gcs = s_gc[s];
#pragma unroll
            for (int j = 0; j < 4; ++j) {
                const int t = 16 * ti + 4 * kq + j; const float dec = __expf(fminf(s_gc[t] - gcs, 0.f));
                Lm[t * 68 + s] = (s < t) ? s_beta[t] * dec * akk[j] : 0.f;
                G_QKD[t * 64 + s] = (bf16_t)f2bf((s <= t) ? aqk[j] * dec : 0.f);
            }
        }
    }
    __syncthreads();
    if (wave < 4 && lane < 16) {
        float Tc[16]; const int o = 16 * wave;
#pragma unroll
        for (int t = 0; t < 16; ++t) {
            float acc = (t == lane) ? 1.f : 0.f;
#pragma unroll
            for (int s = 0; s < t; ++s) acc -= Lm[(o + t) * 68 + o + s] * Tc[s];
            Tc[t] = acc; Tm[(o + t) * 68 + o + lane] = acc;
        }
    }
    __syncthreads();
    for (int d = 1; d < 4; ++d) {
        const int np = 4 - d;
        for (int o = tid; o < np * 256; o += NTHR) {
            const int p = o >> 8, r = (o >> 4) & 15, c = o & 15, i = d + p, j = p;
            float acc = 0.f;
            for (int mm = 16 * j; mm < 16 * i; ++mm) acc += Lm[(16 * i + r) * 68 + mm] * Tm[mm * 68 + 16 * j + c];
            Ys[p * 272 + r * 17 + c] = acc;
        }
        __syncthreads();
        for (int o = tid; o < np * 256; o += NTHR) {
            const int p = o >> 8, r = (o >> 4) & 15, c = o & 15, i = d + p, j = p;
            float acc = 0.f;
#pragma unroll
            for (int mm = 0; mm < 16; ++mm) acc += Tm[(16 * i + r) * 68 + 16 * i + mm] * Ys[p * 272 + mm * 17 + c];
            Tm[(16 * i + r) * 68 + 16 * j + c] = -acc;
        }
        __syncthreads();
    }
    for (int i = tid; i < 2048; i += NTHR) { const int r = i >> 5, c = (i & 31) * 2;
        const float v0 = (c <= r) ? Tm[r * 68 + c] : 0.f, v1 = (c + 1 <= r) ? Tm[r * 68 + c + 1] : 0.f;
        *(LAS unsigned*)(Tb + r * 72 + c) = pk2(v0, v1); }
    __syncthreads();
    {
#pragma unroll
        for (int ti = 0; ti < 4; ++ti) {
            f32x4 acc = (f32x4){0.f, 0.f, 0.f, 0.f};
#pragma unroll
            for (int ks = 0; ks < 2; ++ks) acc = MFMA16(frag(Tb, 72, 16 * ti, 32 * ks, lane), frag(VBT, 72, 16 * wave, 32 * ks, lane), acc);
            *(f32x4*)(G_UT + (size_t)(16 * wave + c16) * 64 + 16 * ti + 4 * kq) = acc;
        }
#pragma unroll
        for (int tt = 0; tt < 4; ++tt) {
            f32x4 acc = (f32x4){0.f, 0.f, 0.f, 0.f};
#pragma unroll
            for (int ks = 0; ks < 2; ++ks) acc = MFMA16(frag(KBT, 72, 16 * wave, 32 * ks, lane), frag(Tb, 72, 16 * tt, 32 * ks, lane), acc);
            u32x2 w; w.x = pk2(acc[0], acc[1]); w.y = pk2(acc[2], acc[3]);
            *(u32x2*)(G_WK + (size_t)(16 * tt + c16) * 128 + 16 * wave + 4 * kq) = w;
        }
    }
    __syncthreads();
}

__device__ __forceinline__ void m2_gla_unit(const Args& a, LAS unsigned char* lds, int uid) {
    const int tid = ltid(), lane = tid & 63, wave = __builtin_amdgcn_readfirstlane(tid >> 6), c16 = lane & 15, kq = lane >> 4;
    const int h = uid & 3, bc = uid >> 2, m0 = bc * 64;
    LAS bf16_t* Qt = (LAS bf16_t*)(lds);
    LAS bf16_t* Kt = (LAS bf16_t*)(lds + 17408);
    LAS bf16_t* Vt = (LAS bf16_t*)(lds + 34816);
    LAS float* Bm = (LAS float*)(lds + 68608);
    LAS float* tot = (LAS float*)(lds + 102400);
    LAS float* s_sc = (LAS float*)(lds + 104448);
    const bf16_t* PROJ = (const bf16_t*)(a.ws + WS_PROJ); const float* LA = (const float*)(a.ws + WS_LA);
    bf16_t* L_QB = (bf16_t*)(a.ws + WS_L_QB) + (size_t)uid * 8192; bf16_t* L_ATT = (bf16_t*)(a.ws + WS_L_ATT) + (size_t)uid * 4096; bf16_t* L_KDT = (bf16_t*)(a.ws + WS_L_KDT) + (size_t)uid * 8192;
    bf16_t* L_VT = (bf16_t*)(a.ws + WS_L_VT) + (size_t)uid * 16384; float* L_EBL = (float*)(a.ws + WS_L_EBL) + (size_t)uid * 128;
    tile_g2l(PROJ + (size_t)m0 * PW + P_QB + h * 128, PW, Qt, 136, 64, 128, tid);
    tile_g2l(PROJ + (size_t)m0 * PW + P_KB + h * 128, PW, Kt, 136, 64, 128, tid);
    tile_g2l(PROJ + (size_t)m0 * PW + P_VB + h * 256, PW, Vt, 264, 64, 256, tid);
    const int d = tid & 127, seg = tid >> 7;
    float bl[16];
    {
        float run = 0.f;
#pragma unroll
        for (int i = 0; i < 16; ++i) { run += LA[(size_t)(m0 + 16 * seg + i) * 512 + h * 128 + d]; bl[i] = run; }
        tot[seg * 128 + d] = run;
    }
    if (tid < 64) s_sc[tid] = 1.f;
    __syncthreads();
    {
        float off = 0.f;
        for (int s2 = 0; s2 < seg; ++s2) off += tot[s2 * 128 + d];
#pragma unroll
        for (int i = 0; i < 16; ++i) Bm[(16 * seg + i) * 132 + d] = bl[i] + off;
    }
    __syncthreads();
    transpose_scale<false, true>(Vt, 264, 256, nullptr, nullptr, 0, L_VT, tid);
    {
        const int spair = tid & 31, cg = tid >> 5, c0 = cg * 8;
        float k0[8], k1[8];
        unpack8(*(const LAS u32x4*)(Kt + (2 * spair) * 136 + c0), k0); unpack8(*(const LAS u32x4*)(Kt + (2 * spair + 1) * 136 + c0), k1);
#pragma unroll
        for (int i = 0; i < 8; ++i) {
            const float bL = Bm[63 * 132 + c0 + i];
            const unsigned w = pk2(k0[i] * __expf(bL - Bm[(2 * spair) * 132 + c0 + i]), k1[i] * __expf(bL - Bm[(2 * spair + 1) * 132 + c0 + i]));
            *(unsigned*)(L_KDT + (size_t)(c0 + i) * 64 + 2 * spair) = w;
        }
        if (tid < 128) L_EBL[tid] = __expf(Bm[63 * 132 + tid]);
    }
    __syncthreads();
    for (int i = tid; i < 1024; i += NTHR) { const int r = i >> 4, c = (i & 15) * 8; float q[8], k[8];
        unpack8(*(const LAS u32x4*)(Qt + r * 136 + c), q); unpack8(*(const LAS u32x4*)(Kt + r * 136 + c), k);
#pragma unroll
        for (int j = 0; j < 8; ++j) { const float bb = Bm[r * 132 + c + j]; q[j] *= 0.08838834764831845f * __expf(bb); k[j] *= __expf(-bb); }
        const u32x4 qw = pack8(q); *(LAS u32x4*)(Qt + r * 136 + c) = qw; *(u32x4*)(L_QB + r * 128 + c) = qw; *(LAS u32x4*)(Kt + r * 136 + c) = pack8(k); }
    __syncthreads();
    {
        const int ti = wave >> 1;
#pragma unroll
        for (int jj = 0; jj < 2; ++jj) {
            const int tj = (wave & 1) * 2 + jj;
            f32x4 acc = (f32x4){0.f, 0.f, 0.f, 0.f};
            if (tj <= ti) {
#pragma unroll
                for (int ks = 0; ks < 4; ++ks) acc = MFMA16(frag(Qt, 136, 16 * ti, 32 * ks, lane), frag(Kt, 136, 16 * tj, 32 * ks, lane), acc);
            }
            const int s = 16 * tj + c16;
#pragma unroll
            for (int j = 0; j < 4; ++j) { const int t = 16 * ti + 4 * kq + j; L_ATT[t * 64 + s] = (bf16_t)f2bf((s <= t) ? acc[j] : 0.f); }
        }
    }
    __syncthreads();
}

__device__ __forceinline__ void m2_ssd_unit(const Args& a, LAS unsigned char* lds, int uid, int layer) {
    const int tid = ltid(), lane = tid & 63, wave = __builtin_amdgcn_readfirstlane(tid >> 6), c16 = lane & 15, kq = lane >> 4;
    const int g = uid & 3, bc = uid >> 2, m0 = bc * 64;
    LAS bf16_t* Bt_ = (LAS bf16_t*)(lds);
    LAS bf16_t* Ct_ = (LAS bf16_t*)(lds + 17408);
    LAS bf16_t* Xt = (LAS bf16_t*)(lds + 34816);
    LAS float* CB = (LAS float*)(lds + 101376);
    LAS float* s_dt = (LAS float*)(lds + 118784);
    LAS float* s_ac = s_dt + 512;
    LAS float* s_e2 = s_ac + 512;
    const bf16_t* XBC = (const bf16_t*)(a.ws + WS_XBC); const float* DT = (const float*)(a.ws + WS_DT);
    tile_g2l(XBC + (size_t)m0 * 3072 + 2048 + g * 128, 3072, Bt_, 136, 64, 128, tid);
    tile_g2l(XBC + (size_t)m0 * 3072 + 2560 + g * 128, 3072, Ct_, 136, 64, 128, tid);
    tile_g2l(XBC + (size_t)m0 * 3072 + g * 512, 3072, Xt, 520, 64, 512, tid);
    {
        const int hh = wave, hd = g * 8 + hh, su = (bc * 32 + hd);
        const float dt = DT[(size_t)(m0 + lane) * 32 + hd], A = -__expf(a.in[30][layer * 32 + hd]);
        float ac = dt * A;
#pragma unroll
        for (int o = 1; o < 64; o <<= 1) { const float v = __shfl_up(ac, o); if (lane >= o) ac += v; }
        const float al_ = __shfl(ac, 63);
        s_dt[hh * 64 + lane] = dt; s_ac[hh * 64 + lane] = ac; s_e2[hh * 64 + lane] = __expf(al_ - ac);
        ((float*)(a.ws + WS_S_EA))[(size_t)su * 64 + lane] = __expf(ac);
        if (lane == 0) ((float*)(a.ws + WS_S_EAL))[su] = __expf(al_);
    }
    __syncthreads();
    {
        const int ti = wave >> 1;
#pragma unroll
        for (int jj = 0; jj < 2; ++jj) {
            const int tj = (wave & 1) * 2 + jj;
            f32x4 acc = (f32x4){0.f, 0.f, 0.f, 0.f};
            if (tj <= ti) {
#pragma unroll
                for (int ks = 0; ks < 4; ++ks) acc = MFMA16(frag(Ct_, 136, 16 * ti, 32 * ks, lane), frag(Bt_, 136, 16 * tj, 32 * ks, lane), acc);
            }
#pragma unroll
            for (int j = 0; j < 4; ++j) CB[(16 * ti + 4 * kq + j) * 68 + 16 * tj + c16] = acc[j];
        }
    }
    transpose_scale<false, true>(Bt_, 136, 128, nullptr, nullptr, 0, (bf16_t*)(a.ws + WS_S_BT) + (size_t)uid * 8192, tid);
    {
        const int spair = tid & 31, cg = tid >> 5;
        for (int p = 0; p < 4; ++p) {
            const int c0 = p * 128 + cg * 8, hh = c0 >> 6, pp = c0 & 63; const size_t su = (size_t)(bc * 32 + g * 8 + hh);
            float x0[8], x1[8];
            unpack8(*(const LAS u32x4*)(Xt + (2 * spair) * 520 + c0), x0); unpack8(*(const LAS u32x4*)(Xt + (2 * spair + 1) * 520 + c0), x1);
            const float d0 = s_dt[hh * 64 + 2 * spair], d1 = s_dt[hh * 64 + 2 * spair + 1], e0 = s_e2[hh * 64 + 2 * spair], e1 = s_e2[hh * 64 + 2 * spair + 1];
            bf16_t* o1 = (bf16_t*)(a.ws + WS_S_XDTT) + su * 4096; bf16_t* o2 = (bf16_t*)(a.ws + WS_S_XDT2T) + su * 4096;
#pragma unroll
            for (int i = 0; i < 8; ++i) {
                const float v0 = x0[i] * d0, v1 = x1[i] * d1;
                *(unsigned*)(o1 + (pp + i) * 64 + 2 * spair) = pk2(v0, v1);
                *(unsigned*)(o2 + (pp + i) * 64 + 2 * spair) = pk2(v0 * e0, v1 * e1);
            }
        }
    }
    __syncthreads();
    for (int i = tid; i < 8 * 2048; i += NTHR) {
        const int hh = i >> 11, r = (i >> 5) & 63, c = (i & 31) * 2; const size_t su = (size_t)(bc * 32 + g * 8 + hh);
        const float at = s_ac[hh * 64 + r];
        const float v0 = (c <= r) ? CB[r * 68 + c] * __expf(fminf(at - s_ac[hh * 64 + c], 0.f)) : 0.f;
        const float v1 = (c + 1 <= r) ? CB[r * 68 + c + 1] * __expf(fminf(at - s_ac[hh * 64 + c + 1], 0.f)) : 0.f;
        *(unsigned*)((bf16_t*)(a.ws + WS_S_MH) + su * 4096 + r * 64 + c) = pk2(v0, v1);
    }
    __syncthreads();
}
__device__ __forceinline__ void m2_phase(const Args& a, LAS unsigned char* lds, int vcu, int G, int layer) {
    for (int u = vcu; u < NGU + NLU + NSG; u += G) {
        if (u < NGU) m2_gdn_unit(a, lds, u);
        else if (u < NGU + NLU) m2_gla_unit(a, lds, u - NGU);
        else m2_ssd_unit(a, lds, u - NGU - NLU, layer);
    }
}

#define LD16(p) (*(const u32x4*)(p))

__device__ __forceinline__ void scan_gdn_unit(const Args& a, LAS unsigned char* lds, int unit, int layer) {
    const int tid = ltid(), lane = tid & 63, wave = __builtin_amdgcn_readfirstlane(tid >> 6), c16 = lane & 15, kq = lane >> 4;
    const int j = unit & 3, h = (unit >> 2) & 7, b = unit >> 5;
    constexpr int OFF_P = 0, OFF_KDT = 34816, OFF_QKD = 53248, BUFSZ = 62464;
    LAS bf16_t* St = (LAS bf16_t*)(lds + 2 * BUFSZ);
    LAS bf16_t* wT = (LAS bf16_t*)(lds + 2 * BUFSZ + 8704);
    const bf16_t* G_WK = (const bf16_t*)(a.ws + WS_G_WK); const bf16_t* G_QD = (const bf16_t*)(a.ws + WS_G_QD); const bf16_t* G_KDT = (const bf16_t*)(a.ws + WS_G_KDT);
    const bf16_t* G_QKD = (const bf16_t*)(a.ws + WS_G_QKD); const float* G_UT = (const float*)(a.ws + WS_G_UT); const float* G_EGL = (const float*)(a.ws + WS_G_EGL);
    bf16_t* OA = (bf16_t*)(a.ws + WS_OA);
    u32x4 r[7]; f32x4 ru[2]; float regl;
    auto issue = [&](int c) {
        const size_t uid = (size_t)((b * 32 + c) * 8 + h);
        const bf16_t* wk = G_WK + uid * 8192; const bf16_t* qd = G_QD + uid * 8192; const bf16_t* kdt = G_KDT + uid * 8192; const bf16_t* qkd = G_QKD + uid * 4096;
        r[0] = LD16(wk + (size_t)tid * 8); r[1] = LD16(wk + (size_t)(tid + 512) * 8);
        r[2] = LD16(qd + (size_t)tid * 8); r[3] = LD16(qd + (size_t)(tid + 512) * 8);
        r[4] = LD16(kdt + (size_t)tid * 8); r[5] = LD16(kdt + (size_t)(tid + 512) * 8);
        r[6] = LD16(qkd + (size_t)tid * 8);
        if (wave < 4) {
#pragma unroll
            for (int tj = 0; tj < 2; ++tj) ru[tj] = *(const f32x4*)(G_UT + uid * 8192 + (size_t)(32 * j + 16 * tj + c16) * 64 + 16 * wave + 4 * kq);
        }
        regl = G_EGL[uid];
    };
    auto commit = [&](int buf) {
        LAS unsigned char* B = lds + buf * BUFSZ;
        *(LAS u32x4*)(B + OFF_P + ((tid >> 4) * 136 + (tid & 15) * 8) * 2) = r[0]; *(LAS u32x4*)(B + OFF_P + (((tid + 512) >> 4) * 136 + (tid & 15) * 8) * 2) = r[1];
        *(LAS u32x4*)(B + OFF_P + ((64 + (tid >> 4)) * 136 + (tid & 15) * 8) * 2) = r[2]; *(LAS u32x4*)(B + OFF_P + ((64 + ((tid + 512) >> 4)) * 136 + (tid & 15) * 8) * 2) = r[3];
        *(LAS u32x4*)(B + OFF_KDT + ((tid >> 3) * 72 + (tid & 7) * 8) * 2) = r[4]; *(LAS u32x4*)(B + OFF_KDT + (((tid + 512) >> 3) * 72 + (tid & 7) * 8) * 2) = r[5];
        *(LAS u32x4*)(B + OFF_QKD + ((tid >> 3) * 72 + (tid & 7) * 8) * 2) = r[6];
    };
    f32x4 Sreg[2] = {(f32x4){0.f, 0.f, 0.f, 0.f}, (f32x4){0.f, 0.f, 0.f, 0.f}};
#pragma unroll
    for (int tj = 0; tj < 2; ++tj) *(LAS u32x2*)(St + (16 * tj + c16) * 136 + 16 * wave + 4 * kq) = (u32x2){0u, 0u};
    issue(0); commit(0);
    f32x4 cu[2] = {ru[0], ru[1]}; float cegl = regl;
    issue(1);
#pragma unroll 1
    for (int c = 0; c < NCHUNK; ++c) {
        __syncthreads();
        const LAS unsigned char* B = lds + (c & 1) * BUFSZ;
        const LAS bf16_t* P = (const LAS bf16_t*)(B + OFF_P); const LAS bf16_t* KDT = (const LAS bf16_t*)(B + OFF_KDT); const LAS bf16_t* QKD = (const LAS bf16_t*)(B + OFF_QKD);
        f32x4 p[2] = {(f32x4){0.f, 0.f, 0.f, 0.f}, (f32x4){0.f, 0.f, 0.f, 0.f}};
#pragma unroll
        for (int ks = 0; ks < 4; ++ks) {
            const bf16x8 af = frag(P, 136, 16 * wave, 32 * ks, lane);
#pragma unroll
            for (int tj = 0; tj < 2; ++tj) p[tj] = MFMA16(af, frag(St, 136, 16 * tj, 32 * ks, lane), p[tj]);
        }
        if (wave < 4) {
#pragma unroll
            for (int tj = 0; tj < 2; ++tj) { const f32x4 w = cu[tj] - p[tj]; u32x2 o; o.x = pk2(w[0], w[1]); o.y = pk2(w[2], w[3]); *(LAS u32x2*)(wT + (16 * tj + c16) * 72 + 16 * wave + 4 * kq) = o; }
        }
        __syncthreads();
        if (wave >= 4) {
            const int ti = wave - 4;
#pragma unroll
            for (int ks = 0; ks < 2; ++ks) {
                const bf16x8 af = frag(QKD, 72, 16 * ti, 32 * ks, lane);
#pragma unroll
                for (int tj = 0; tj < 2; ++tj) p[tj] = MFMA16(af, frag(wT, 72, 16 * tj, 32 * ks, lane), p[tj]);
            }
            const size_t m0 = (size_t)b * SEQ + c * 64 + 16 * ti + 4 * kq;
#pragma unroll
            for (int tj = 0; tj < 2; ++tj)
#pragma unroll
                for (int i = 0; i < 4; ++i) OA[(m0 + i) * 1024 + h * 128 + 32 * j + 16 * tj + c16] = (bf16_t)f2bf(p[tj][i]);
        }
#pragma unroll
        for (int tj = 0; tj < 2; ++tj) Sreg[tj] = Sreg[tj] * cegl;
#pragma unroll
        for (int ks = 0; ks < 2; ++ks) {
            const bf16x8 af = frag(KDT, 72, 16 * wave, 32 * ks, lane);
#pragma unroll
            for (int tj = 0; tj < 2; ++tj) Sreg[tj] = MFMA16(af, frag(wT, 72, 16 * tj, 32 * ks, lane), Sreg[tj]);
        }
#pragma unroll
        for (int tj = 0; tj < 2; ++tj) { u32x2 o; o.x = pk2(Sreg[tj][0], Sreg[tj][1]); o.y = pk2(Sreg[tj][2], Sreg[tj][3]); *(LAS u32x2*)(St + (16 * tj + c16) * 136 + 16 * wave + 4 * kq) = o; }
        if (c + 1 < NCHUNK) { commit((c + 1) & 1); cu[0] = ru[0]; cu[1] = ru[1]; cegl = regl; if (c + 2 < NCHUNK) issue(c + 2); }
    }
    float* so = a.out + O_PG + (((size_t)layer * NB + b) * 8 + h) * 16384;
#pragma unroll
    for (int tj = 0; tj < 2; ++tj)
#pragma unroll
        for (int i = 0; i < 4; ++i) so[(size_t)(16 * wave + 4 * kq + i) * 128 + 32 * j + 16 * tj + c16] = Sreg[tj][i];
    __syncthreads();
}

__device__ __forceinline__ void scan_gla_unit(const Args& a, LAS unsigned char* lds, int unit, int layer) {
    const int tid = ltid(), lane = tid & 63, wave = __builtin_amdgcn_readfirstlane(tid >> 6), c16 = lane & 15, kq = lane >> 4;
    const int j = unit & 7, h = (unit >> 3) & 3, b = unit >> 5;
    constexpr int OFF_ATT = 0, OFF_QB = 9216, OFF_KDT = 26624, OFF_VT = 45056, OFF_EBL = 49664, BUFSZ = 50176;
    LAS bf16_t* St0 = (LAS bf16_t*)(lds + 2 * BUFSZ);
    const bf16_t* L_QB = (const bf16_t*)(a.ws + WS_L_QB); const bf16_t* L_ATT = (const bf16_t*)(a.ws + WS_L_ATT); const bf16_t* L_KDT = (const bf16_t*)(a.ws + WS_L_KDT);
    const bf16_t* L_VT = (const bf16_t*)(a.ws + WS_L_VT); const float* L_EBL = (const float*)(a.ws + WS_L_EBL);
    bf16_t* OB = (bf16_t*)(a.ws + WS_OB);
    u32x4 r[7];
    auto issue = [&](int c) {
        const size_t uid = (size_t)((b * 32 + c) * 4 + h);
        const bf16_t* att = L_ATT + uid * 4096; const bf16_t* qb = L_QB + uid * 8192; const bf16_t* kdt = L_KDT + uid * 8192; const bf16_t* vt = L_VT + uid * 16384 + (size_t)(32 * j) * 64;
        r[0] = LD16(att + (size_t)tid * 8);
        r[1] = LD16(qb + (size_t)tid * 8); r[2] = LD16(qb + (size_t)(tid + 512) * 8);
        r[3] = LD16(kdt + (size_t)tid * 8); r[4] = LD16(kdt + (size_t)(tid + 512) * 8);
        if (tid < 256) r[5] = LD16(vt + (size_t)tid * 8);
        if (tid < 32) r[6] = LD16((const bf16_t*)(L_EBL + uid * 128) + (size_t)tid * 8);
    };
    auto commit = [&](int buf) {
        LAS unsigned char* B = lds + buf * BUFSZ;
        *(LAS u32x4*)(B + OFF_ATT + ((tid >> 3) * 72 + (tid & 7) * 8) * 2) = r[0];
        *(LAS u32x4*)(B + OFF_QB + ((tid >> 4) * 136 + (tid & 15) * 8) * 2) = r[1]; *(LAS u32x4*)(B + OFF_QB + (((tid + 512) >> 4) * 136 + (tid & 15) * 8) * 2) = r[2];
        *(LAS u32x4*)(B + OFF_KDT + ((tid >> 3) * 72 + (tid & 7) * 8) * 2) = r[3]; *(LAS u32x4*)(B + OFF_KDT + (((tid + 512) >> 3) * 72 + (tid & 7) * 8) * 2) = r[4];
        if (tid < 256) *(LAS u32x4*)(B + OFF_VT + ((tid >> 3) * 72 + (tid & 7) * 8) * 2) = r[5];
        if (tid < 32) *(LAS u32x4*)(B + OFF_EBL + tid * 16) = r[6];
    };
    f32x4 Sreg[2] = {(f32x4){0.f, 0.f, 0.f, 0.f}, (f32x4){0.f, 0.f, 0.f, 0.f}};
#pragma unroll
    for (int tj = 0; tj < 2; ++tj) *(LAS u32x2*)(St0 + (16 * tj + c16) * 136 + 16 * wave + 4 * kq) = (u32x2){0u, 0u};
    issue(0); commit(0); issue(1);
#pragma unroll 1
    for (int c = 0; c < NCHUNK; ++c) {
        __syncthreads();
        const LAS unsigned char* B = lds + (c & 1) * BUFSZ;
        const LAS bf16_t* ATT = (const LAS bf16_t*)(B + OFF_ATT); const LAS bf16_t* QB = (const LAS bf16_t*)(B + OFF_QB); const LAS bf16_t* KDT = (const LAS bf16_t*)(B + OFF_KDT);
        const LAS bf16_t* VT = (const LAS bf16_t*)(B + OFF_VT); const LAS float* EBL = (const LAS float*)(B + OFF_EBL);
        const LAS bf16_t* Sc = St0 + (c & 1) * (32 * 136); LAS bf16_t* Sn = St0 + ((c + 1) & 1) * (32 * 136);
        {
            const int ti = wave >> 1, tj = wave & 1;
            f32x4 o = (f32x4){0.f, 0.f, 0.f, 0.f};
#pragma unroll
            for (int ks = 0; ks < 2; ++ks) o = MFMA16(frag(ATT, 72, 16 * ti, 32 * ks, lane), frag(VT, 72, 16 * tj, 32 * ks, lane), o);
#pragma unroll
            for (int ks = 0; ks < 4; ++ks) o = MFMA16(frag(QB, 136, 16 * ti, 32 * ks, lane), frag(Sc, 136, 16 * tj, 32 * ks, lane), o);
            const size_t m0 = (size_t)b * SEQ + c * 64 + 16 * ti + 4 * kq;
#pragma unroll
            for (int i = 0; i < 4; ++i) OB[(m0 + i) * 1024 + h * 256 + 32 * j + 16 * tj + c16] = (bf16_t)f2bf(o[i]);
        }
        {
            const f32x4 e = *(const LAS f32x4*)(EBL + 16 * wave + 4 * kq);
#pragma unroll
            for (int tj = 0; tj < 2; ++tj) Sreg[tj] = Sreg[tj] * e;
#pragma unroll
            for (int ks = 0; ks < 2; ++ks) {
                const bf16x8 af = frag(KDT, 72, 16 * wave, 32 * ks, lane);
#pragma unroll
                for (int tj = 0; tj < 2; ++tj) Sreg[tj] = MFMA16(af, frag(VT, 72, 16 * tj, 32 * ks, lane), Sreg[tj]);
            }
#pragma unroll
            for (int tj = 0; tj < 2; ++tj) { u32x2 o; o.x = pk2(Sreg[tj][0], Sreg[tj][1]); o.y = pk2(Sreg[tj][2], Sreg[tj][3]); *(LAS u32x2*)(Sn + (16 * tj + c16) * 136 + 16 * wave + 4 * kq) = o; }
        }
        if (c + 1 < NCHUNK) { commit((c + 1) & 1); if (c + 2 < NCHUNK) issue(c + 2); }
    }
    float* so = a.out + O_PL + (((size_t)layer * NB + b) * 4 + h) * 32768;
#pragma unroll
    for (int tj = 0; tj < 2; ++tj)
#pragma unroll
        for (int i = 0; i < 4; ++i) so[(size_t)(16 * wave + 4 * kq + i) * 256 + 32 * j + 16 * tj + c16] = Sreg[tj][i];
    __syncthreads();
}

__device__ __forceinline__ void scan_ssd_unit(const Args& a, LAS unsigned char* lds, int unit, int layer) {
    const int tid = ltid(), lane = tid & 63, wave = __builtin_amdgcn_readfirstlane(tid >> 6), c16 = lane & 15, kq = lane >> 4;
    const int h = unit & 31, b = unit >> 5, g = h >> 3;
    constexpr int OFF_MH = 0, OFF_X1 = 9216, OFF_X2 = 18432, OFF_BT = 27648, OFF_EA = 46080, BUFSZ = 46336;
    LAS bf16_t* Hs0 = (LAS bf16_t*)(lds + 2 * BUFSZ);
    const bf16_t* S_MH = (const bf16_t*)(a.ws + WS_S_MH); const bf16_t* S_X1 = (const bf16_t*)(a.ws + WS_S_XDTT); const bf16_t* S_X2 = (const bf16_t*)(a.ws + WS_S_XDT2T);
    const bf16_t* S_BT = (const bf16_t*)(a.ws + WS_S_BT); const float* S_EA = (const float*)(a.ws + WS_S_EA); const float* S_EAL = (const float*)(a.ws + WS_S_EAL);
    const bf16_t* XBC = (const bf16_t*)(a.ws + WS_XBC); bf16_t* YC = (bf16_t*)(a.ws + WS_YC);
    u32x4 r[6]; bf16x8 rc[4]; float real;
    const int ti = wave >> 1;
    auto issue = [&](int c) {
        const size_t su = (size_t)((b * 32 + c) * 32 + h), sg = (size_t)((b * 32 + c) * 4 + g);
        r[0] = LD16(S_MH + su * 4096 + (size_t)tid * 8); r[1] = LD16(S_X1 + su * 4096 + (size_t)tid * 8); r[2] = LD16(S_X2 + su * 4096 + (size_t)tid * 8);
        r[3] = LD16(S_BT + sg * 8192 + (size_t)tid * 8); r[4] = LD16(S_BT + sg * 8192 + (size_t)(tid + 512) * 8);
        if (tid < 16) r[5] = LD16((const bf16_t*)(S_EA + su * 64) + (size_t)tid * 8);
        const bf16_t* cr = XBC + ((size_t)b * SEQ + c * 64 + 16 * ti + c16) * 3072 + 2560 + g * 128 + 8 * kq;
#pragma unroll
        for (int ks = 0; ks < 4; ++ks) rc[ks] = *(const bf16x8*)(cr + 32 * ks);
        real = S_EAL[su];
    };
    auto commit = [&](int buf) {
        LAS unsigned char* B = lds + buf * BUFSZ;
        const int o = ((tid >> 3) * 72 + (tid & 7) * 8) * 2;
        *(LAS u32x4*)(B + OFF_MH + o) = r[0]; *(LAS u32x4*)(B + OFF_X1 + o) = r[1]; *(LAS u32x4*)(B + OFF_X2 + o) = r[2];
        *(LAS u32x4*)(B + OFF_BT + o) = r[3]; *(LAS u32x4*)(B + OFF_BT + (((tid + 512) >> 3) * 72 + (tid & 7) * 8) * 2) = r[4];
        if (tid < 16) *(LAS u32x4*)(B + OFF_EA + tid * 16) = r[5];
    };
    f32x4 Hreg[4];
#pragma unroll
    for (int tp = 0; tp < 4; ++tp) { Hreg[tp] = (f32x4){0.f, 0.f, 0.f, 0.f}; *(LAS u32x2*)(Hs0 + (16 * tp + c16) * 136 + 16 * wave + 4 * kq) = (u32x2){0u, 0u}; }
    issue(0); commit(0);
    bf16x8 cc[4] = {rc[0], rc[1], rc[2], rc[3]}; float ceal = real;
    issue(1);
#pragma unroll 1
    for (int c = 0; c < NCHUNK; ++c) {
        __syncthreads();
        const LAS unsigned char* B = lds + (c & 1) * BUFSZ;
        const LAS bf16_t* MH = (const LAS bf16_t*)(B + OFF_MH); const LAS bf16_t* X1 = (const LAS bf16_t*)(B + OFF_X1); const LAS bf16_t* X2 = (const LAS bf16_t*)(B + OFF_X2);
        const LAS bf16_t* BT = (const LAS bf16_t*)(B + OFF_BT); const LAS float* EA = (const LAS float*)(B + OFF_EA);
        const LAS bf16_t* Hc = Hs0 + (c & 1) * (64 * 136); LAS bf16_t* Hn = Hs0 + ((c + 1) & 1) * (64 * 136);
        {
            const f32x4 ea = *(const LAS f32x4*)(EA + 16 * ti + 4 * kq);
            const size_t m0 = (size_t)b * SEQ + c * 64 + 16 * ti + 4 * kq;
#pragma unroll
            for (int q = 0; q < 2; ++q) {
                const int tp = 2 * (wave & 1) + q;
                f32x4 y1 = (f32x4){0.f, 0.f, 0.f, 0.f}, y2 = (f32x4){0.f, 0.f, 0.f, 0.f};
#pragma unroll
                for (int ks = 0; ks < 2; ++ks) y1 = MFMA16(frag(MH, 72, 16 * ti, 32 * ks, lane), frag(X1, 72, 16 * tp, 32 * ks, lane), y1);
#pragma unroll
                for (int ks = 0; ks < 4; ++ks) y2 = MFMA16(cc[ks], frag(Hc, 136, 16 * tp, 32 * ks, lane), y2);
                const f32x4 y = y1 + ea * y2;
#pragma unroll
                for (int i = 0; i < 4; ++i) YC[(m0 + i) * 2048 + h * 64 + 16 * tp + c16] = (bf16_t)f2bf(y[i]);
            }
        }
#pragma unroll
        for (int tp = 0; tp < 4; ++tp) Hreg[tp] = Hreg[tp] * ceal;
#pragma unroll
        for (int ks = 0; ks < 2; ++ks) {
            const bf16x8 af = frag(BT, 72, 16 * wave, 32 * ks, lane);
#pragma unroll
            for (int tp = 0; tp < 4; ++tp) Hreg[tp] = MFMA16(af, frag(X2, 72, 16 * tp, 32 * ks, lane), Hreg[tp]);
        }
#pragma unroll
        for (int tp = 0; tp < 4; ++tp) { u32x2 o; o.x = pk2(Hreg[tp][0], Hreg[tp][1]); o.y = pk2(Hreg[tp][2], Hreg[tp][3]); *(LAS u32x2*)(Hn + (16 * tp + c16) * 136 + 16 * wave + 4 * kq) = o; }
        if (c + 1 < NCHUNK) { commit((c + 1) & 1); cc[0] = rc[0]; cc[1] = rc[1]; cc[2] = rc[2]; cc[3] = rc[3]; ceal = real; if (c + 2 < NCHUNK) issue(c + 2); }
    }
    float* so = a.out + O_PS + (((size_t)layer * NB + b) * 32 + h) * 8192;
#pragma unroll
    for (int tp = 0; tp < 4; ++tp) *(f32x4*)(so + (size_t)(16 * tp + c16) * 128 + 16 * wave + 4 * kq) = Hreg[tp];
    __syncthreads();
}

__device__ __forceinline__ void samp_gdn_unit(const Args& a, LAS unsigned char* lds, int unit, int layer) {
    const int tid = ltid(), h = unit & 7, s = unit >> 3, m = NPT + s;
    LAS float* sk = (LAS float*)lds, *sq = sk + 128, *sv = sk + 256, *sw = sk + 384, *red = sk + 512;
    const bf16_t* GQKV = (const bf16_t*)(a.ws + WS_GQKV) + (size_t)m * 3072; const float* GB = (const float*)(a.ws + WS_GB) + (size_t)m * 16;
    const float* Sin = a.in[3] + (((size_t)layer * NS + s) * 8 + h) * 16384; float* Sout = a.out + O_SG + (((size_t)layer * NS + s) * 8 + h) * 16384;
    const int dv = 4 * (tid & 31), dkb = tid >> 5;
    f32x4 S[8];
#pragma unroll
    for (int i = 0; i < 8; ++i) S[i] = *(const f32x4*)(Sin + (size_t)(8 * dkb + i) * 128 + dv);
    if (tid < 128) { sq[tid] = bf2f(GQKV[h * 128 + tid]); sk[tid] = bf2f(GQKV[1024 + h * 128 + tid]); sv[tid] = bf2f(GQKV[2048 + h * 128 + tid]); }
    const float beta = GB[h], eg = __expf(GB[8 + h]);
    __syncthreads();
    f32x4 part = (f32x4){0.f, 0.f, 0.f, 0.f};
#pragma unroll
    for (int i = 0; i < 8; ++i) part = part + S[i] * sk[8 * dkb + i];
    *(LAS f32x4*)(red + dkb * 128 + dv) = part;
    __syncthreads();
    if (tid < 128) { float ks = 0.f;
#pragma unroll
        for (int i = 0; i < 16; ++i) ks += red[i * 128 + tid];
        sw[tid] = beta * (sv[tid] - eg * ks); }
    __syncthreads();
    const f32x4 w = *(const LAS f32x4*)(sw + dv);
    part = (f32x4){0.f, 0.f, 0.f, 0.f};
#pragma unroll
    for (int i = 0; i < 8; ++i) { S[i] = S[i] * eg + w * sk[8 * dkb + i]; *(f32x4*)(Sout + (size_t)(8 * dkb + i) * 128 + dv) = S[i]; part = part + S[i] * sq[8 * dkb + i]; }
    *(LAS f32x4*)(red + dkb * 128 + dv) = part;
    __syncthreads();
    if (tid < 128) { float o = 0.f;
#pragma unroll
        for (int i = 0; i < 16; ++i) o += red[i * 128 + tid];
        ((bf16_t*)(a.ws + WS_OA))[(size_t)m * 1024 + h * 128 + tid] = (bf16_t)f2bf(o); }
    __syncthreads();
}
__device__ __forceinline__ void samp_gla_unit(const Args& a, LAS unsigned char* lds, int unit, int layer) {
    const int tid = ltid(), h = unit & 3, s = unit >> 2, m = NPT + s;
    LAS float* sk = (LAS float*)lds, *sq = sk + 128, *se = sk + 256, *sv = sk + 384, *red = sk + 640;
    const bf16_t* PR = (const bf16_t*)(a.ws + WS_PROJ) + (size_t)m * PW; const float* LA = (const float*)(a.ws + WS_LA) + (size_t)m * 512;
    const float* Sin = a.in[4] + (((size_t)layer * NS + s) * 4 + h) * 32768; float* Sout = a.out + O_SL + (((size_t)layer * NS + s) * 4 + h) * 32768;
    const int dv = 4 * (tid & 63), dkb = tid >> 6;
    f32x4 S[16];
#pragma unroll
    for (int i = 0; i < 16; ++i) S[i] = *(const f32x4*)(Sin + (size_t)(16 * dkb + i) * 256 + dv);
    if (tid < 128) { sq[tid] = bf2f(PR[P_QB + h * 128 + tid]) * 0.08838834764831845f; sk[tid] = bf2f(PR[P_KB + h * 128 + tid]); se[tid] = __expf(LA[h * 128 + tid]); }
    if (tid < 256) sv[tid] = bf2f(PR[P_VB + h * 256 + tid]);
    __syncthreads();
    const f32x4 v = *(const LAS f32x4*)(sv + dv);
    f32x4 part = (f32x4){0.f, 0.f, 0.f, 0.f};
#pragma unroll
    for (int i = 0; i < 16; ++i) { const int dk = 16 * dkb + i; S[i] = S[i] * se[dk] + v * sk[dk]; *(f32x4*)(Sout + (size_t)dk * 256 + dv) = S[i]; part = part + S[i] * sq[dk]; }
    *(LAS f32x4*)(red + dkb * 256 + dv) = part;
    __syncthreads();
    if (tid < 256) { float o = 0.f;
#pragma unroll
        for (int i = 0; i < 8; ++i) o += red[i * 256 + tid];
        ((bf16_t*)(a.ws + WS_OB))[(size_t)m * 1024 + h * 256 + tid] = (bf16_t)f2bf(o); }
    __syncthreads();
}
__device__ __forceinline__ void samp_ssd_unit(const Args& a, LAS unsigned char* lds, int unit, int layer) {
    const int tid = ltid(), lane = tid & 63, wave = __builtin_amdgcn_readfirstlane(tid >> 6);
    const int g = unit & 3, s = unit >> 2, m = NPT + s, h = g * 8 + wave;
    const bf16_t* XB = (const bf16_t*)(a.ws + WS_XBC) + (size_t)m * 3072; const float dt = ((const float*)(a.ws + WS_DT))[(size_t)m * 32 + h];
    const float dA = __expf(dt * -__expf(a.in[30][layer * 32 + h]));
    const float* Hin = a.in[6] + (((size_t)layer * NS + s) * 32 + h) * 8192; float* Hout = a.out + O_SS + (((size_t)layer * NS + s) * 32 + h) * 8192;
    const int n = 4 * (lane & 31), pb = 32 * (lane >> 5);
    const u32x2 bw = *(const u32x2*)(XB + 2048 + g * 128 + n), cw = *(const u32x2*)(XB + 2560 + g * 128 + n);
    const f32x4 Bv = (f32x4){bflo(bw.x), bfhi(bw.x), bflo(bw.y), bfhi(bw.y)} * dt, Cv = (f32x4){bflo(cw.x), bfhi(cw.x), bflo(cw.y), bfhi(cw.y)};
    bf16_t* YC = (bf16_t*)(a.ws + WS_YC) + (size_t)m * 2048 + h * 64;
    for (int i0 = 0; i0 < 32; i0 += 8) {
        f32x4 hv[8];
#pragma unroll
        for (int i = 0; i < 8; ++i) hv[i] = *(const f32x4*)(Hin + (size_t)(pb + i0 + i) * 128 + n);
#pragma unroll
        for (int i = 0; i < 8; ++i) {
            const int p = pb + i0 + i; const float x = bf2f(XB[h * 64 + p]);
            const f32x4 hn = hv[i] * dA + Bv * x; *(f32x4*)(Hout + (size_t)p * 128 + n) = hn;
            float y = (hn.x * Cv.x + hn.y * Cv.y) + (hn.z * Cv.z + hn.w * Cv.w);
            y += __shfl_xor(y, 1); y += __shfl_xor(y, 2); y += __shfl_xor(y, 4); y += __shfl_xor(y, 8); y += __shfl_xor(y, 16);
            if ((lane & 31) == 0) YC[p] = (bf16_t)f2bf(y);
        }
    }
}
__device__ __forceinline__ void m3_phase(const Args& a, LAS unsigned char* lds, int vcu, int G, int layer) {
    for (int u = vcu; u < 512; u += G) {
        if (u < 128) scan_gdn_unit(a, lds, u, layer);
        else if (u < 256) scan_gla_unit(a, lds, u - 128, layer);
        else if (u >= 384) scan_ssd_unit(a, lds, u - 384, layer);
    }
    for (int u = vcu; u < 1024 + 512 + 512; u += G) {
        if (u < 1024) samp_gdn_unit(a, lds, u, layer);
        else if (u < 1536) samp_gla_unit(a, lds, u - 1024, layer);
        else samp_ssd_unit(a, lds, u - 1536, layer);
    }
}

__device__ __forceinline__ void m4_phase(const Args& a, int vcu, int G, int layer) {
    const int tid = ltid(), lane = tid & 63, wave = __builtin_amdgcn_readfirstlane(tid >> 6);
    const int gw = vcu * NWAVES + wave, NGW = G * NWAVES;
    const bf16_t* PROJ = (const bf16_t*)(a.ws + WS_PROJ); const bf16_t* OA = (const bf16_t*)(a.ws + WS_OA); const bf16_t* OB = (const bf16_t*)(a.ws + WS_OB); const bf16_t* YC = (const bf16_t*)(a.ws + WS_YC);
    const bf16_t* XBC = (const bf16_t*)(a.ws + WS_XBC); bf16_t* BR = (bf16_t*)(a.ws + WS_BR);
    const float* gnw = a.in[24] + (size_t)layer * 128; const float* lnw = a.in[27] + (size_t)layer * 256; const float* snw = a.in[33] + (size_t)layer * 2048; const float* sd = a.in[32] + (size_t)layer * 32;
    for (int m = gw; m < MT; m += NGW) {
        const bf16_t* pr = PROJ + (size_t)m * PW;
        for (int it = 0; it < 2; ++it) {
            const int ch = it * 512 + lane * 8; float o[8], z[8];
            unpack8(*(const u32x4*)(OA + (size_t)m * 1024 + ch), o); unpack8(*(const u32x4*)(pr + P_ZA + ch), z);
            float ss = 0.f;
#pragma unroll
            for (int i = 0; i < 8; ++i) ss += o[i] * o[i];
            ss += __shfl_xor(ss, 1); ss += __shfl_xor(ss, 2); ss += __shfl_xor(ss, 4); ss += __shfl_xor(ss, 8);
            const float r = 1.0f / sqrtf(ss * (1.f / 128.f) + EPS);
            const f32x4 w0 = *(const f32x4*)(gnw + (ch & 127)), w1 = *(const f32x4*)(gnw + (ch & 127) + 4);
#pragma unroll
            for (int i = 0; i < 4; ++i) { o[i] = o[i] * r * w0[i] * siluf_(z[i]); o[4 + i] = o[4 + i] * r * w1[i] * siluf_(z[4 + i]); }
            *(u32x4*)(BR + (size_t)m * 4096 + ch) = pack8(o);
        }
        for (int it = 0; it < 2; ++it) {
            const int ch = it * 512 + lane * 8; float o[8], z[8];
            unpack8(*(const u32x4*)(OB + (size_t)m * 1024 + ch), o); unpack8(*(const u32x4*)(pr + P_RB + ch), z);
            float ss = 0.f;
#pragma unroll
            for (int i = 0; i < 8; ++i) ss += o[i] * o[i];
            ss += __shfl_xor(ss, 1); ss += __shfl_xor(ss, 2); ss += __shfl_xor(ss, 4); ss += __shfl_xor(ss, 8); ss += __shfl_xor(ss, 16);
            const float r = 1.0f / sqrtf(ss * (1.f / 256.f) + EPS);
            const f32x4 w0 = *(const f32x4*)(lnw + (ch & 255)), w1 = *(const f32x4*)(lnw + (ch & 255) + 4);
#pragma unroll
            for (int i = 0; i < 4; ++i) { o[i] = o[i] * r * w0[i] * siluf_(z[i]); o[4 + i] = o[4 + i] * r * w1[i] * siluf_(z[4 + i]); }
            *(u32x4*)(BR + (size_t)m * 4096 + 1024 + ch) = pack8(o);
        }
        for (int it = 0; it < 4; ++it) {
            const int ch = it * 512 + lane * 8; float y[8], x[8], z[8];
            unpack8(*(const u32x4*)(YC + (size_t)m * 2048 + ch), y); unpack8(*(const u32x4*)(XBC + (size_t)m * 3072 + ch), x); unpack8(*(const u32x4*)(pr + P_ZC + ch), z);
            const float dd = sd[ch >> 6]; float ss = 0.f;
#pragma unroll
            for (int i = 0; i < 8; ++i) { y[i] = (y[i] + dd * x[i]) * siluf_(z[i]); ss += y[i] * y[i]; }
            ss = wave_sum(ss);
            const float r = 1.0f / sqrtf(ss * (1.f / 512.f) + EPS);
            const f32x4 w0 = *(const f32x4*)(snw + ch), w1 = *(const f32x4*)(snw + ch + 4);
#pragma unroll
            for (int i = 0; i < 4; ++i) { y[i] = y[i] * r * w0[i]; y[4 + i] = y[4 + i] * r * w1[i]; }
            *(u32x4*)(BR + (size_t)m * 4096 + 2048 + ch) = pack8(y);
        }
    }
}

#ifndef MK_N_LAUNCHES
#define MK_N_LAUNCHES 1
#endif
constexpr int PH_PER_LAYER = 14, N_PHASES = 2 + 2 * PH_PER_LAYER + 1;
constexpr int CW_BAR = 4096;

#define AS4 __attribute__((address_space(4)))
__device__ __forceinline__ Args load_args() {
    Args r;
#if defined(__HIP_DEVICE_COMPILE__)
    const AS4 Args* ap = (const AS4 Args*)__builtin_amdgcn_kernarg_segment_ptr(); asm volatile("" : "+s"(ap));
    for (int i = 0; i < 39; ++i) r.in[i] = ap->in[i]; r.out = ap->out; r.ws = ap->ws; r.ph_lo = ap->ph_lo; r.ph_hi = ap->ph_hi;
#else
    r = Args{};
#endif
    return r;
}
#define LAYER_PTRS unsigned char* lw = a.ws + WS_W + (size_t)layer * LW_SIZE; const float* modl = (const float*)(a.ws + WS_MOD) + (size_t)layer * NCR * NMOD; \
    float* X = (float*)(a.ws + WS_X); const bf16_t* H = (const bf16_t*)(a.ws + WS_H); bf16_t* ACT = (bf16_t*)(a.ws + WS_ACT); bf16_t* PROJ = (bf16_t*)(a.ws + WS_PROJ); float* SMALL = (float*)(a.ws + WS_SMALL); \
    bf16_t* BR = (bf16_t*)(a.ws + WS_BR); float* MRG = (float*)(a.ws + WS_MRG); bf16_t* MRGB = (bf16_t*)(a.ws + WS_MRGB); (void)lw; (void)modl; (void)X; (void)H; (void)ACT; (void)PROJ; (void)SMALL; (void)BR; (void)MRG; (void)MRGB;
#define PHASE_FN __device__ __forceinline__ void
PHASE_FN ph_gateup(LAS unsigned char* lds, int G, int bx, int layer, int which) {
    const Args a = load_args(); LAYER_PTRS
    pg8::Gemm g{H, (const bf16_t*)(lw + (which ? LW_GU2 : LW_GU1)), D}; pg8::Sched S; S.init(MP / 256, 2 * FF / 256, G, bx, D);
    EpiSwiglu E{ACT}; pg8::gemm_phase<EpiSwiglu>(lds, g, S, E);
}
PHASE_FN ph_down(LAS unsigned char* lds, int vcu, int G, int bx, int layer, int which) {
    const Args a = load_args(); LAYER_PTRS
    const bf16_t* W = (const bf16_t*)(lw + (which ? LW_D2 : LW_D1)); const float* gate = modl + (which ? 8 : 2) * D;
    pg8::Gemm g{ACT, W, FF}; pg8::Sched S; S.init(NPT / 256, D / 256, G, bx, FF);
    EpiResid E{X, gate, 0.5f}; pg8::gemm_phase<EpiResid>(lds, g, S, E);
    skinny_gemm(a, lds, vcu, G, ACT, FF, W, FF, 1, FF, 0, 0, 0, X, gate, 0.5f, nullptr, nullptr);
}
PHASE_FN ph_win(LAS unsigned char* lds, int G, int bx, int layer) {
    const Args a = load_args(); LAYER_PTRS
    pg8::Gemm g{H, (const bf16_t*)(lw + LW_IN), D}; pg8::Sched S; S.init(MP / 256, NINP / 256, G, bx, D);
    EpiWin E{PROJ, SMALL}; pg8::gemm_phase<EpiWin>(lds, g, S, E);
}
PHASE_FN ph_branch(LAS unsigned char* lds, int vcu, int G, int bx, int layer) {
    const Args a = load_args(); LAYER_PTRS
    pg8::Gemm g{BR, (const bf16_t*)(lw + LW_BR), 4096}; pg8::Sched S; S.init(NPT / 256, D / 256, G, bx, 4096);
    S.nseg = 3;
    EpiBranch E{MRG, MRGB, PROJ}; pg8::gemm_phase<EpiBranch>(lds, g, S, E);
    skinny_gemm(a, lds, vcu, G, BR, 4096, (const bf16_t*)(lw + LW_BR), 4096, 3, 1024, 1024, 2048, 1, nullptr, nullptr, 0.f, MRGB, PROJ);
}
PHASE_FN ph_out(LAS unsigned char* lds, int vcu, int G, int bx, int layer) {
    const Args a = load_args(); LAYER_PTRS
    pg8::Gemm g{MRGB, (const bf16_t*)(lw + LW_OUT), D}; pg8::Sched S; S.init(NPT / 256, D / 256, G, bx, D);
    EpiResid E{X, modl + 5 * D, 1.0f}; pg8::gemm_phase<EpiResid>(lds, g, S, E);
    skinny_gemm(a, lds, vcu, G, MRGB, D, (const bf16_t*)(lw + LW_OUT), D, 1, D, 0, 0, 0, X, modl + 5 * D, 1.0f, nullptr, nullptr);
}

__global__ void __launch_bounds__(NTHR, 2) mk_fwd(Args a0) {
    extern __shared__ __attribute__((aligned(16))) unsigned char lds_raw[];
    LAS unsigned char* lds = (LAS unsigned char*)lds_raw;
    const int G = gridDim.x, bx = blockIdx.x, vcu = (G % 8 == 0) ? (bx % 8) * (G / 8) + bx / 8 : bx;
    const int lo = a0.ph_lo, hi = a0.ph_hi;
    if (threadIdx.x < 16) ((LAS unsigned*)(lds + LDSCTL_OFF))[threadIdx.x] = 0u;
    __syncthreads();
    XcdBarrier bar; bar.bar = (unsigned*)(a0.ws + WS_CTL) + CW_BAR; bar.x = 0; bar.st = (volatile LAS unsigned*)(lds + LDSCTL_OFF);
    if (hi - lo > 1) bar = xcd_barrier_post((unsigned*)(a0.ws + WS_CTL) + CW_BAR, (volatile LAS unsigned*)(lds + LDSCTL_OFF));
#ifndef ONLY_PH
#define ONLY_PH -1
#endif
#define IN(k) ((ONLY_PH < 0 || ONLY_PH == (((k) < 2 || (k) == N_PHASES - 1) ? (k) : 2 + ((k) - 2) % PH_PER_LAYER)) && lo <= (k) && (k) < hi)
#ifndef REPMASK
#define REPMASK 0
#endif
#define REP(j) if ((REPMASK >> (j)) & 1)
#define SEAM(k) do { if (IN(k) && IN((k) + 1)) xcd_barrier(bar); } while (0)
    if (IN(0)) { const Args a = load_args(); p0_convert(a, lds, vcu, G); REP(14) p0_convert(a, lds, vcu, G); } SEAM(0);
    if (IN(1)) { const Args a = load_args(); p1_mod(a, lds, vcu, G); REP(15) p1_mod(a, lds, vcu, G); } SEAM(1);
    for (int layer = 0; layer < 2; ++layer) {
        const int pb = 2 + layer * PH_PER_LAYER;
        if (IN(pb + 0)) { const Args a = load_args(); norm_mod_phase(a, vcu, G, layer, 0, layer == 0); REP(0) norm_mod_phase(a, vcu, G, layer, 0, layer == 0); } SEAM(pb + 0);
        if (IN(pb + 1)) { ph_gateup(lds, G, bx, layer, 0); REP(1) ph_gateup(lds, G, bx, layer, 0); } SEAM(pb + 1);
        if (IN(pb + 2)) ph_down(lds, vcu, G, bx, layer, 0); SEAM(pb + 2);
        if (IN(pb + 3)) { const Args a = load_args(); norm_mod_phase(a, vcu, G, layer, 1, false); REP(3) norm_mod_phase(a, vcu, G, layer, 1, false); } SEAM(pb + 3);
        if (IN(pb + 4)) { ph_win(lds, G, bx, layer); REP(4) ph_win(lds, G, bx, layer); } SEAM(pb + 4);
        if (IN(pb + 5)) { const Args a = load_args(); m1_phase(a, vcu, G, layer); REP(5) m1_phase(a, vcu, G, layer); } SEAM(pb + 5);
        if (IN(pb + 6)) { const Args a = load_args(); m2_phase(a, lds, vcu, G, layer); REP(6) m2_phase(a, lds, vcu, G, layer); } SEAM(pb + 6);
        if (IN(pb + 7)) { const Args a = load_args(); m3_phase(a, lds, vcu, G, layer); REP(7) m3_phase(a, lds, vcu, G, layer); } SEAM(pb + 7);
        if (IN(pb + 8)) { const Args a = load_args(); m4_phase(a, vcu, G, layer); REP(8) m4_phase(a, vcu, G, layer); } SEAM(pb + 8);
        if (IN(pb + 9)) { ph_branch(lds, vcu, G, bx, layer); REP(9) ph_branch(lds, vcu, G, bx, layer); } SEAM(pb + 9);
        if (IN(pb + 10)) ph_out(lds, vcu, G, bx, layer); SEAM(pb + 10);
        if (IN(pb + 11)) { const Args a = load_args(); norm_mod_phase(a, vcu, G, layer, 2, false); REP(11) norm_mod_phase(a, vcu, G, layer, 2, false); } SEAM(pb + 11);
        if (IN(pb + 12)) ph_gateup(lds, G, bx, layer, 1); SEAM(pb + 12);
        if (IN(pb + 13)) ph_down(lds, vcu, G, bx, layer, 1); SEAM(pb + 13);
    }
    if (IN(N_PHASES - 1)) { const Args a = load_args(); final_norm_phase(a, vcu, G); }
#undef IN
#undef SEAM
}

extern "C" void kernel_launch(void* const* d_in, const int* in_sizes, int n_in, void* d_out, int out_size, void* d_ws, size_t ws_size, hipStream_t stream) {
    static int grid = 0;
    if (grid == 0) {
        if (n_in != 39 || (size_t)out_size != O_END || ws_size < WS_END) {
            fprintf(stderr, "kernel_launch: built for 39 inputs, %zu outputs, >= %zu bytes of workspace; got n_in %d, out %d, ws %zu; nothing launched\n", (size_t)O_END, (size_t)WS_END, n_in, out_size, ws_size);
            grid = -1; return; }
        int dev = 0, cus = 0, per_cu = 0;
        if (hipGetDevice(&dev) != hipSuccess || hipDeviceGetAttribute(&cus, hipDeviceAttributeMultiprocessorCount, dev) != hipSuccess) { grid = -1; return; }
        if (hipFuncSetAttribute((const void*)mk_fwd, hipFuncAttributeMaxDynamicSharedMemorySize, LDS_BYTES) != hipSuccess) { fprintf(stderr, "kernel_launch: hipFuncSetAttribute failed\n"); grid = -1; return; }
        if (hipOccupancyMaxActiveBlocksPerMultiprocessor(&per_cu, (const void*)mk_fwd, NTHR, LDS_BYTES) != hipSuccess || per_cu < 1)
            fprintf(stderr, "kernel_launch: note: occupancy query reports %d workgroups per CU\n", per_cu);
        (void)hipGetLastError();
        grid = cus;
    }
    if (grid < 0) return;
    if (hipMemsetAsync((char*)d_ws + WS_CTL, 0, CTL_BYTES, stream) != hipSuccess) { fprintf(stderr, "kernel_launch: memset failed\n"); return; }
    Args a{};
    for (int i = 0; i < 39; ++i) a.in[i] = (const float*)d_in[i];
    a.out = (float*)d_out; a.ws = (unsigned char*)d_ws;
#if MK_N_LAUNCHES == 1
    a.ph_lo = 0; a.ph_hi = N_PHASES;
    hipLaunchKernelGGL(mk_fwd, dim3(grid), dim3(NTHR), LDS_BYTES, stream, a);
#else
    for (int p = 0; p < N_PHASES; ++p) { a.ph_lo = p; a.ph_hi = p + 1; hipLaunchKernelGGL(mk_fwd, dim3(grid), dim3(NTHR), LDS_BYTES, stream, a); }
#endif
    const hipError_t le = hipPeekAtLastError();
    if (le != hipSuccess) fprintf(stderr, "kernel_launch: launch failed: %s\n", hipGetErrorName(le));
}
```

Before: 5.360 ms.

## Pad LDS strides, lighten barriers, and pipeline sample recurrence loops

Changes the LDS row pitch for the Q/K/V tiles from 136 to 144 and from 72 to 80 elements, and moves every buffer offset to match, to alter the bank-access pattern. Replaces __syncthreads with a barrier that waits only on LDS counters. Restructures the phase-3 scan and sample units: GDN and GLA scans are fused per unit, and the sample updates become persistent loops that prefetch the next unit's state into registers while the current one is processed. State outputs are written with nontemporal stores. It also adds REPMASK-driven repeat and probe hooks and a templated SSD scan, which raise register pressure and leave behind debug scaffolding.

```diff
diff --git a/kernel.hip b/kernel.hip
--- a/kernel.hip
+++ b/kernel.hip
@@ -37,6 +37,16 @@
     return v;
 }
 __device__ __forceinline__ int ltid() { int t = threadIdx.x; asm volatile("" : "+v"(t)); return t; }
+#define LBAR() do { asm volatile("s_waitcnt lgkmcnt(0)" ::: "memory"); __builtin_amdgcn_s_barrier(); asm volatile("" ::: "memory"); } while (0)
+__device__ __forceinline__ float vload_f32(const float* p) { asm volatile("" : "+v"(p)); return *p; }
+__device__ __forceinline__ void st16_asm(bf16_t* p, unsigned v) { asm volatile("global_store_short %0, %1, off" :: "v"(p), "v"(v) : "memory"); }
+__device__ __forceinline__ u32x4 ld16_asm(const void* p) { u32x4 r; asm volatile("global_load_dwordx4 %0, %1, off" : "=v"(r) : "v"(p) : "memory"); return r; }
+__device__ __forceinline__ float ld4_asm(const void* p) { float r; asm volatile("global_load_dword %0, %1, off" : "=v"(r) : "v"(p) : "memory"); return r; }
+#define VMW_CASE(n) case n: asm volatile("s_waitcnt vmcnt(" #n ")" ::: "memory"); break;
+__device__ __forceinline__ void wait_vm(int n) {
+    switch (n) { VMW_CASE(0) VMW_CASE(4) VMW_CASE(7) VMW_CASE(8) VMW_CASE(9) VMW_CASE(11) VMW_CASE(12) VMW_CASE(14) VMW_CASE(15) VMW_CASE(16) VMW_CASE(17) VMW_CASE(18) VMW_CASE(19) VMW_CASE(20) VMW_CASE(22) VMW_CASE(23) VMW_CASE(24) VMW_CASE(25) VMW_CASE(26) VMW_CASE(27) VMW_CASE(28) VMW_CASE(30) VMW_CASE(33) VMW_CASE(34) VMW_CASE(36) VMW_CASE(42)
+      default: asm volatile("s_waitcnt vmcnt(0)" ::: "memory"); break; }
+}
 #define LDS_WAIT() asm volatile("s_waitcnt lgkmcnt(0)" ::: "memory")
 #define VM_WAIT() asm volatile("s_waitcnt vmcnt(0)" ::: "memory")
 
@@ -789,21 +799,21 @@
     const int tid = ltid(), lane = tid & 63, wave = __builtin_amdgcn_readfirstlane(tid >> 6), c16 = lane & 15, kq = lane >> 4;
     const int h = uid & 7, bc = uid >> 3, m0 = bc * 64;
     LAS bf16_t* Kt = (LAS bf16_t*)(lds);
-    LAS bf16_t* Qt = (LAS bf16_t*)(lds + 17408);
-    LAS bf16_t* Vt = (LAS bf16_t*)(lds + 34816);
-    LAS float* Lm = (LAS float*)(lds + 52224);
-    LAS float* Tm = (LAS float*)(lds + 69632);
-    LAS bf16_t* VBT = (LAS bf16_t*)(lds + 87040);
-    LAS bf16_t* KBT = (LAS bf16_t*)(lds + 105472);
-    LAS float* sm = (LAS float*)(lds + 123904);
+    LAS bf16_t* Qt = (LAS bf16_t*)(lds + 18432);
+    LAS bf16_t* Vt = (LAS bf16_t*)(lds + 36864);
+    LAS float* Lm = (LAS float*)(lds + 55296);
+    LAS float* Tm = (LAS float*)(lds + 72704);
+    LAS bf16_t* VBT = (LAS bf16_t*)(lds + 90112);
+    LAS bf16_t* KBT = (LAS bf16_t*)(lds + 110592);
+    LAS float* sm = (LAS float*)(lds + 131072);
     LAS float* s_gc = sm, *s_beta = sm + 64, *s_eg = sm + 128, *s_egl = sm + 192, *s_bk = sm + 256;
     LAS bf16_t* Tb = Qt; LAS float* Ys = (LAS float*)Vt;
     const bf16_t* GQKV = (const bf16_t*)(a.ws + WS_GQKV); const float* GB = (const float*)(a.ws + WS_GB);
     bf16_t* G_WK = (bf16_t*)(a.ws + WS_G_WK) + (size_t)uid * 8192; bf16_t* G_QD = (bf16_t*)(a.ws + WS_G_QD) + (size_t)uid * 8192; bf16_t* G_KDT = (bf16_t*)(a.ws + WS_G_KDT) + (size_t)uid * 8192;
     bf16_t* G_QKD = (bf16_t*)(a.ws + WS_G_QKD) + (size_t)uid * 4096; float* G_UT = (float*)(a.ws + WS_G_UT) + (size_t)uid * 8192; float* G_EGL = (float*)(a.ws + WS_G_EGL);
-    tile_g2l(GQKV + (size_t)m0 * 3072 + h * 128, 3072, Qt, 136, 64, 128, tid);
-    tile_g2l(GQKV + (size_t)m0 * 3072 + 1024 + h * 128, 3072, Kt, 136, 64, 128, tid);
-    tile_g2l(GQKV + (size_t)m0 * 3072 + 2048 + h * 128, 3072, Vt, 136, 64, 128, tid);
+    tile_g2l(GQKV + (size_t)m0 * 3072 + h * 128, 3072, Qt, 144, 64, 128, tid);
+    tile_g2l(GQKV + (size_t)m0 * 3072 + 1024 + h * 128, 3072, Kt, 144, 64, 128, tid);
+    tile_g2l(GQKV + (size_t)m0 * 3072 + 2048 + h * 128, 3072, Vt, 144, 64, 128, tid);
     if (wave == 0) {
         const float beta = GB[(size_t)(m0 + lane) * 16 + h], g = GB[(size_t)(m0 + lane) * 16 + 8 + h];
         float gc = g;
@@ -811,16 +821,16 @@
         for (int o = 1; o < 64; o <<= 1) { const float v = __shfl_up(gc, o); if (lane >= o) gc += v; }
         const float gl = __shfl(gc, 63);
         s_gc[lane] = gc; s_beta[lane] = beta; s_eg[lane] = __expf(gc); s_egl[lane] = __expf(gl - gc); s_bk[lane] = beta * __expf(gc);
-        if (lane == 0) G_EGL[uid] = __expf(gl);
-    }
-    __syncthreads();
-    for (int i = tid; i < 1024; i += NTHR) { const int r = i >> 4, c = (i & 15) * 8; float f[8]; unpack8(*(const LAS u32x4*)(Qt + r * 136 + c), f); const float e = s_eg[r];
+        G_EGL[(size_t)uid * 64 + lane] = __expf(gl);
+    }
+    LBAR();
+    for (int i = tid; i < 1024; i += NTHR) { const int r = i >> 4, c = (i & 15) * 8; float f[8]; unpack8(*(const LAS u32x4*)(Qt + r * 144 + c), f); const float e = s_eg[r];
 #pragma unroll
         for (int j = 0; j < 8; ++j) f[j] *= e;
         *(u32x4*)(G_QD + r * 128 + c) = pack8(f); }
-    transpose_scale<true, false>(Vt, 136, 128, s_beta, VBT, 72, nullptr, tid);
-    transpose_scale<true, false>(Kt, 136, 128, s_bk, KBT, 72, nullptr, tid);
-    transpose_scale<false, true>(Kt, 136, 128, s_egl, nullptr, 0, G_KDT, tid);
+    transpose_scale<true, false>(Vt, 144, 128, s_beta, VBT, 80, nullptr, tid);
+    transpose_scale<true, false>(Kt, 144, 128, s_bk, KBT, 80, nullptr, tid);
+    transpose_scale<false, true>(Kt, 144, 128, s_egl, nullptr, 0, G_KDT, tid);
     {
         const int ti = wave >> 1;
 #pragma unroll
@@ -830,9 +840,9 @@
             if (tj <= ti) {
 #pragma unroll
                 for (int ks = 0; ks < 4; ++ks) {
-                    const bf16x8 bk = frag(Kt, 136, 16 * tj, 32 * ks, lane);
-                    akk = MFMA16(frag(Kt, 136, 16 * ti, 32 * ks, lane), bk, akk);
-                    aqk = MFMA16(frag(Qt, 136, 16 * ti, 32 * ks, lane), bk, aqk);
+                    const bf16x8 bk = frag(Kt, 144, 16 * tj, 32 * ks, lane);
+                    akk = MFMA16(frag(Kt, 144, 16 * ti, 32 * ks, lane), bk, akk);
+                    aqk = MFMA16(frag(Qt, 144, 16 * ti, 32 * ks, lane), bk, aqk);
                 }
             }
             const int s = 16 * tj + c16; const float gcs = s_gc[s];
@@ -844,7 +854,7 @@
             }
         }
     }
-    __syncthreads();
+    LBAR();
     if (wave < 4 && lane < 16) {
         float Tc[16]; const int o = 16 * wave;
 #pragma unroll
@@ -855,7 +865,7 @@
             Tc[t] = acc; Tm[(o + t) * 68 + o + lane] = acc;
         }
     }
-    __syncthreads();
+    LBAR();
     for (int d = 1; d < 4; ++d) {
         const int np = 4 - d;
         for (int o = tid; o < np * 256; o += NTHR) {
@@ -864,7 +874,7 @@
             for (int mm = 16 * j; mm < 16 * i; ++mm) acc += Lm[(16 * i + r) * 68 + mm] * Tm[mm * 68 + 16 * j + c];
             Ys[p * 272 + r * 17 + c] = acc;
         }
-        __syncthreads();
+        LBAR();
         for (int o = tid; o < np * 256; o += NTHR) {
             const int p = o >> 8, r = (o >> 4) & 15, c = o & 15, i = d + p, j = p;
             float acc = 0.f;
@@ -872,46 +882,45 @@
             for (int mm = 0; mm < 16; ++mm) acc += Tm[(16 * i + r) * 68 + 16 * i + mm] * Ys[p * 272 + mm * 17 + c];
             Tm[(16 * i + r) * 68 + 16 * j + c] = -acc;
         }
-        __syncthreads();
+        LBAR();
     }
     for (int i = tid; i < 2048; i += NTHR) { const int r = i >> 5, c = (i & 31) * 2;
         const float v0 = (c <= r) ? Tm[r * 68 + c] : 0.f, v1 = (c + 1 <= r) ? Tm[r * 68 + c + 1] : 0.f;
-        *(LAS unsigned*)(Tb + r * 72 + c) = pk2(v0, v1); }
-    __syncthreads();
+        *(LAS unsigned*)(Tb + r * 80 + c) = pk2(v0, v1); }
+    LBAR();
     {
 #pragma unroll
         for (int ti = 0; ti < 4; ++ti) {
             f32x4 acc = (f32x4){0.f, 0.f, 0.f, 0.f};
 #pragma unroll
-            for (int ks = 0; ks < 2; ++ks) acc = MFMA16(frag(Tb, 72, 16 * ti, 32 * ks, lane), frag(VBT, 72, 16 * wave, 32 * ks, lane), acc);
+            for (int ks = 0; ks < 2; ++ks) acc = MFMA16(frag(Tb, 80, 16 * ti, 32 * ks, lane), frag(VBT, 80, 16 * wave, 32 * ks, lane), acc);
             *(f32x4*)(G_UT + (size_t)(16 * wave + c16) * 64 + 16 * ti + 4 * kq) = acc;
         }
 #pragma unroll
         for (int tt = 0; tt < 4; ++tt) {
             f32x4 acc = (f32x4){0.f, 0.f, 0.f, 0.f};
 #pragma unroll
-            for (int ks = 0; ks < 2; ++ks) acc = MFMA16(frag(KBT, 72, 16 * wave, 32 * ks, lane), frag(Tb, 72, 16 * tt, 32 * ks, lane), acc);
+            for (int ks = 0; ks < 2; ++ks) acc = MFMA16(frag(KBT, 80, 16 * wave, 32 * ks, lane), frag(Tb, 80, 16 * tt, 32 * ks, lane), acc);
             u32x2 w; w.x = pk2(acc[0], acc[1]); w.y = pk2(acc[2], acc[3]);
             *(u32x2*)(G_WK + (size_t)(16 * tt + c16) * 128 + 16 * wave + 4 * kq) = w;
         }
     }
-    __syncthreads();
+    LBAR();
 }
 
 __device__ __forceinline__ void m2_gla_unit(const Args& a, LAS unsigned char* lds, int uid) {
     const int tid = ltid(), lane = tid & 63, wave = __builtin_amdgcn_readfirstlane(tid >> 6), c16 = lane & 15, kq = lane >> 4;
     const int h = uid & 3, bc = uid >> 2, m0 = bc * 64;
     LAS bf16_t* Qt = (LAS bf16_t*)(lds);
-    LAS bf16_t* Kt = (LAS bf16_t*)(lds + 17408);
-    LAS bf16_t* Vt = (LAS bf16_t*)(lds + 34816);
-    LAS float* Bm = (LAS float*)(lds + 68608);
-    LAS float* tot = (LAS float*)(lds + 102400);
-    LAS float* s_sc = (LAS float*)(lds + 104448);
+    LAS bf16_t* Kt = (LAS bf16_t*)(lds + 18432);
+    LAS bf16_t* Vt = (LAS bf16_t*)(lds + 36864);
+    LAS float* Bm = (LAS float*)(lds + 70656);
+    LAS float* tot = (LAS float*)(lds + 104448);
     const bf16_t* PROJ = (const bf16_t*)(a.ws + WS_PROJ); const float* LA = (const float*)(a.ws + WS_LA);
     bf16_t* L_QB = (bf16_t*)(a.ws + WS_L_QB) + (size_t)uid * 8192; bf16_t* L_ATT = (bf16_t*)(a.ws + WS_L_ATT) + (size_t)uid * 4096; bf16_t* L_KDT = (bf16_t*)(a.ws + WS_L_KDT) + (size_t)uid * 8192;
     bf16_t* L_VT = (bf16_t*)(a.ws + WS_L_VT) + (size_t)uid * 16384; float* L_EBL = (float*)(a.ws + WS_L_EBL) + (size_t)uid * 128;
-    tile_g2l(PROJ + (size_t)m0 * PW + P_QB + h * 128, PW, Qt, 136, 64, 128, tid);
-    tile_g2l(PROJ + (size_t)m0 * PW + P_KB + h * 128, PW, Kt, 136, 64, 128, tid);
+    tile_g2l(PROJ + (size_t)m0 * PW + P_QB + h * 128, PW, Qt, 144, 64, 128, tid);
+    tile_g2l(PROJ + (size_t)m0 * PW + P_KB + h * 128, PW, Kt, 144, 64, 128, tid);
     tile_g2l(PROJ + (size_t)m0 * PW + P_VB + h * 256, PW, Vt, 264, 64, 256, tid);
     const int d = tid & 127, seg = tid >> 7;
     float bl[16];
@@ -921,20 +930,19 @@
         for (int i = 0; i < 16; ++i) { run += LA[(size_t)(m0 + 16 * seg + i) * 512 + h * 128 + d]; bl[i] = run; }
         tot[seg * 128 + d] = run;
     }
-    if (tid < 64) s_sc[tid] = 1.f;
-    __syncthreads();
+    LBAR();
     {
         float off = 0.f;
         for (int s2 = 0; s2 < seg; ++s2) off += tot[s2 * 128 + d];
 #pragma unroll
         for (int i = 0; i < 16; ++i) Bm[(16 * seg + i) * 132 + d] = bl[i] + off;
     }
-    __syncthreads();
+    LBAR();
     transpose_scale<false, true>(Vt, 264, 256, nullptr, nullptr, 0, L_VT, tid);
     {
         const int spair = tid & 31, cg = tid >> 5, c0 = cg * 8;
         float k0[8], k1[8];
-        unpack8(*(const LAS u32x4*)(Kt + (2 * spair) * 136 + c0), k0); unpack8(*(const LAS u32x4*)(Kt + (2 * spair + 1) * 136 + c0), k1);
+        unpack8(*(const LAS u32x4*)(Kt + (2 * spair) * 144 + c0), k0); unpack8(*(const LAS u32x4*)(Kt + (2 * spair + 1) * 144 + c0), k1);
 #pragma unroll
         for (int i = 0; i < 8; ++i) {
             const float bL = Bm[63 * 132 + c0 + i];
@@ -943,13 +951,13 @@
         }
         if (tid < 128) L_EBL[tid] = __expf(Bm[63 * 132 + tid]);
     }
-    __syncthreads();
+    LBAR();
     for (int i = tid; i < 1024; i += NTHR) { const int r = i >> 4, c = (i & 15) * 8; float q[8], k[8];
-        unpack8(*(const LAS u32x4*)(Qt + r * 136 + c), q); unpack8(*(const LAS u32x4*)(Kt + r * 136 + c), k);
+        unpack8(*(const LAS u32x4*)(Qt + r * 144 + c), q); unpack8(*(const LAS u32x4*)(Kt + r * 144 + c), k);
 #pragma unroll
         for (int j = 0; j < 8; ++j) { const float bb = Bm[r * 132 + c + j]; q[j] *= 0.08838834764831845f * __expf(bb); k[j] *= __expf(-bb); }
-        const u32x4 qw = pack8(q); *(LAS u32x4*)(Qt + r * 136 + c) = qw; *(u32x4*)(L_QB + r * 128 + c) = qw; *(LAS u32x4*)(Kt + r * 136 + c) = pack8(k); }
-    __syncthreads();
+        const u32x4 qw = pack8(q); *(LAS u32x4*)(Qt + r * 144 + c) = qw; *(u32x4*)(L_QB + r * 128 + c) = qw; *(LAS u32x4*)(Kt + r * 144 + c) = pack8(k); }
+    LBAR();
     {
         const int ti = wave >> 1;
 #pragma unroll
@@ -958,29 +966,29 @@
             f32x4 acc = (f32x4){0.f, 0.f, 0.f, 0.f};
             if (tj <= ti) {
 #pragma unroll
-                for (int ks = 0; ks < 4; ++ks) acc = MFMA16(frag(Qt, 136, 16 * ti, 32 * ks, lane), frag(Kt, 136, 16 * tj, 32 * ks, lane), acc);
+                for (int ks = 0; ks < 4; ++ks) acc = MFMA16(frag(Qt, 144, 16 * ti, 32 * ks, lane), frag(Kt, 144, 16 * tj, 32 * ks, lane), acc);
             }
             const int s = 16 * tj + c16;
 #pragma unroll
             for (int j = 0; j < 4; ++j) { const int t = 16 * ti + 4 * kq + j; L_ATT[t * 64 + s] = (bf16_t)f2bf((s <= t) ? acc[j] : 0.f); }
         }
     }
-    __syncthreads();
+    LBAR();
 }
 
 __device__ __forceinline__ void m2_ssd_unit(const Args& a, LAS unsigned char* lds, int uid, int layer) {
     const int tid = ltid(), lane = tid & 63, wave = __builtin_amdgcn_readfirstlane(tid >> 6), c16 = lane & 15, kq = lane >> 4;
     const int g = uid & 3, bc = uid >> 2, m0 = bc * 64;
     LAS bf16_t* Bt_ = (LAS bf16_t*)(lds);
-    LAS bf16_t* Ct_ = (LAS bf16_t*)(lds + 17408);
-    LAS bf16_t* Xt = (LAS bf16_t*)(lds + 34816);
-    LAS float* CB = (LAS float*)(lds + 101376);
-    LAS float* s_dt = (LAS float*)(lds + 118784);
+    LAS bf16_t* Ct_ = (LAS bf16_t*)(lds + 18432);
+    LAS bf16_t* Xt = (LAS bf16_t*)(lds + 36864);
+    LAS float* CB = (LAS float*)(lds + 103424);
+    LAS float* s_dt = (LAS float*)(lds + 120832);
     LAS float* s_ac = s_dt + 512;
     LAS float* s_e2 = s_ac + 512;
     const bf16_t* XBC = (const bf16_t*)(a.ws + WS_XBC); const float* DT = (const float*)(a.ws + WS_DT);
-    tile_g2l(XBC + (size_t)m0 * 3072 + 2048 + g * 128, 3072, Bt_, 136, 64, 128, tid);
-    tile_g2l(XBC + (size_t)m0 * 3072 + 2560 + g * 128, 3072, Ct_, 136, 64, 128, tid);
+    tile_g2l(XBC + (size_t)m0 * 3072 + 2048 + g * 128, 3072, Bt_, 144, 64, 128, tid);
+    tile_g2l(XBC + (size_t)m0 * 3072 + 2560 + g * 128, 3072, Ct_, 144, 64, 128, tid);
     tile_g2l(XBC + (size_t)m0 * 3072 + g * 512, 3072, Xt, 520, 64, 512, tid);
     {
         const int hh = wave, hd = g * 8 + hh, su = (bc * 32 + hd);
@@ -993,7 +1001,7 @@
         ((float*)(a.ws + WS_S_EA))[(size_t)su * 64 + lane] = __expf(ac);
         if (lane == 0) ((float*)(a.ws + WS_S_EAL))[su] = __expf(al_);
     }
-    __syncthreads();
+    LBAR();
     {
         const int ti = wave >> 1;
 #pragma unroll
@@ -1002,13 +1010,13 @@
             f32x4 acc = (f32x4){0.f, 0.f, 0.f, 0.f};
             if (tj <= ti) {
 #pragma unroll
-                for (int ks = 0; ks < 4; ++ks) acc = MFMA16(frag(Ct_, 136, 16 * ti, 32 * ks, lane), frag(Bt_, 136, 16 * tj, 32 * ks, lane), acc);
+                for (int ks = 0; ks < 4; ++ks) acc = MFMA16(frag(Ct_, 144, 16 * ti, 32 * ks, lane), frag(Bt_, 144, 16 * tj, 32 * ks, lane), acc);
             }
 #pragma unroll
             for (int j = 0; j < 4; ++j) CB[(16 * ti + 4 * kq + j) * 68 + 16 * tj + c16] = acc[j];
         }
     }
-    transpose_scale<false, true>(Bt_, 136, 128, nullptr, nullptr, 0, (bf16_t*)(a.ws + WS_S_BT) + (size_t)uid * 8192, tid);
+    transpose_scale<false, true>(Bt_, 144, 128, nullptr, nullptr, 0, (bf16_t*)(a.ws + WS_S_BT) + (size_t)uid * 8192, tid);
     {
         const int spair = tid & 31, cg = tid >> 5;
         for (int p = 0; p < 4; ++p) {
@@ -1025,7 +1033,7 @@
             }
         }
     }
-    __syncthreads();
+    LBAR();
     for (int i = tid; i < 8 * 2048; i += NTHR) {
         const int hh = i >> 11, r = (i >> 5) & 63, c = (i & 31) * 2; const size_t su = (size_t)(bc * 32 + g * 8 + hh);
         const float at = s_ac[hh * 64 + r];
@@ -1033,7 +1041,7 @@
         const float v1 = (c + 1 <= r) ? CB[r * 68 + c + 1] * __expf(fminf(at - s_ac[hh * 64 + c + 1], 0.f)) : 0.f;
         *(unsigned*)((bf16_t*)(a.ws + WS_S_MH) + su * 4096 + r * 64 + c) = pk2(v0, v1);
     }
-    __syncthreads();
+    LBAR();
 }
 __device__ __forceinline__ void m2_phase(const Args& a, LAS unsigned char* lds, int vcu, int G, int layer) {
     for (int u = vcu; u < NGU + NLU + NSG; u += G) {
@@ -1048,137 +1056,140 @@
 __device__ __forceinline__ void scan_gdn_unit(const Args& a, LAS unsigned char* lds, int unit, int layer) {
     const int tid = ltid(), lane = tid & 63, wave = __builtin_amdgcn_readfirstlane(tid >> 6), c16 = lane & 15, kq = lane >> 4;
     const int j = unit & 3, h = (unit >> 2) & 7, b = unit >> 5;
-    constexpr int OFF_P = 0, OFF_KDT = 34816, OFF_QKD = 53248, BUFSZ = 62464;
+    constexpr int OFF_P = 0, OFF_KDT = 36864, BUFSZ = 57344;
     LAS bf16_t* St = (LAS bf16_t*)(lds + 2 * BUFSZ);
-    LAS bf16_t* wT = (LAS bf16_t*)(lds + 2 * BUFSZ + 8704);
+    LAS bf16_t* wT = (LAS bf16_t*)(lds + 2 * BUFSZ + 9216);
     const bf16_t* G_WK = (const bf16_t*)(a.ws + WS_G_WK); const bf16_t* G_QD = (const bf16_t*)(a.ws + WS_G_QD); const bf16_t* G_KDT = (const bf16_t*)(a.ws + WS_G_KDT);
     const bf16_t* G_QKD = (const bf16_t*)(a.ws + WS_G_QKD); const float* G_UT = (const float*)(a.ws + WS_G_UT); const float* G_EGL = (const float*)(a.ws + WS_G_EGL);
     bf16_t* OA = (bf16_t*)(a.ws + WS_OA);
-    u32x4 r[7]; f32x4 ru[2]; float regl;
-    auto issue = [&](int c) {
+    struct Regs { u32x4 r[6]; u32x4 rx[2]; float egl; };
+    auto issue = [&](Regs& R, int c) {
         const size_t uid = (size_t)((b * 32 + c) * 8 + h);
         const bf16_t* wk = G_WK + uid * 8192; const bf16_t* qd = G_QD + uid * 8192; const bf16_t* kdt = G_KDT + uid * 8192; const bf16_t* qkd = G_QKD + uid * 4096;
-        r[0] = LD16(wk + (size_t)tid * 8); r[1] = LD16(wk + (size_t)(tid + 512) * 8);
-        r[2] = LD16(qd + (size_t)tid * 8); r[3] = LD16(qd + (size_t)(tid + 512) * 8);
-        r[4] = LD16(kdt + (size_t)tid * 8); r[5] = LD16(kdt + (size_t)(tid + 512) * 8);
-        r[6] = LD16(qkd + (size_t)tid * 8);
-        if (wave < 4) {
-#pragma unroll
-            for (int tj = 0; tj < 2; ++tj) ru[tj] = *(const f32x4*)(G_UT + uid * 8192 + (size_t)(32 * j + 16 * tj + c16) * 64 + 16 * wave + 4 * kq);
-        }
-        regl = G_EGL[uid];
+        R.r[0] = LD16(wk + (size_t)tid * 8); R.r[1] = LD16(wk + (size_t)(tid + 512) * 8);
+        R.r[2] = LD16(qd + (size_t)tid * 8); R.r[3] = LD16(qd + (size_t)(tid + 512) * 8);
+        R.r[4] = LD16(kdt + (size_t)tid * 8); R.r[5] = LD16(kdt + (size_t)(tid + 512) * 8);
+        {
+            const char* p0 = wave < 4 ? (const char*)(G_UT + uid * 8192 + (size_t)(32 * j + c16) * 64 + 16 * wave + 4 * kq) : (const char*)(qkd + (size_t)(16 * (wave - 4) + c16) * 64 + 8 * kq);
+            const size_t st = wave < 4 ? (size_t)16 * 64 * 4 : (size_t)32 * 2;
+            R.rx[0] = LD16(p0); R.rx[1] = LD16(p0 + st);
+        }
+        R.egl = G_EGL[uid * 64 + lane];
     };
-    auto commit = [&](int buf) {
+    auto commit = [&](const Regs& R, int buf) {
         LAS unsigned char* B = lds + buf * BUFSZ;
-        *(LAS u32x4*)(B + OFF_P + ((tid >> 4) * 136 + (tid & 15) * 8) * 2) = r[0]; *(LAS u32x4*)(B + OFF_P + (((tid + 512) >> 4) * 136 + (tid & 15) * 8) * 2) = r[1];
-        *(LAS u32x4*)(B + OFF_P + ((64 + (tid >> 4)) * 136 + (tid & 15) * 8) * 2) = r[2]; *(LAS u32x4*)(B + OFF_P + ((64 + ((tid + 512) >> 4)) * 136 + (tid & 15) * 8) * 2) = r[3];
-        *(LAS u32x4*)(B + OFF_KDT + ((tid >> 3) * 72 + (tid & 7) * 8) * 2) = r[4]; *(LAS u32x4*)(B + OFF_KDT + (((tid + 512) >> 3) * 72 + (tid & 7) * 8) * 2) = r[5];
-        *(LAS u32x4*)(B + OFF_QKD + ((tid >> 3) * 72 + (tid & 7) * 8) * 2) = r[6];
+        *(LAS u32x4*)(B + OFF_P + ((tid >> 4) * 144 + (tid & 15) * 8) * 2) = R.r[0]; *(LAS u32x4*)(B + OFF_P + (((tid + 512) >> 4) * 144 + (tid & 15) * 8) * 2) = R.r[1];
+        *(LAS u32x4*)(B + OFF_P + ((64 + (tid >> 4)) * 144 + (tid & 15) * 8) * 2) = R.r[2]; *(LAS u32x4*)(B + OFF_P + ((64 + ((tid + 512) >> 4)) * 144 + (tid & 15) * 8) * 2) = R.r[3];
+        *(LAS u32x4*)(B + OFF_KDT + ((tid >> 3) * 80 + (tid & 7) * 8) * 2) = R.r[4]; *(LAS u32x4*)(B + OFF_KDT + (((tid + 512) >> 3) * 80 + (tid & 7) * 8) * 2) = R.r[5];
     };
     f32x4 Sreg[2] = {(f32x4){0.f, 0.f, 0.f, 0.f}, (f32x4){0.f, 0.f, 0.f, 0.f}};
 #pragma unroll
-    for (int tj = 0; tj < 2; ++tj) *(LAS u32x2*)(St + (16 * tj + c16) * 136 + 16 * wave + 4 * kq) = (u32x2){0u, 0u};
-    issue(0); commit(0);
-    f32x4 cu[2] = {ru[0], ru[1]}; float cegl = regl;
-    issue(1);
-#pragma unroll 1
-    for (int c = 0; c < NCHUNK; ++c) {
-        __syncthreads();
+    for (int tj = 0; tj < 2; ++tj) *(LAS u32x2*)(St + (16 * tj + c16) * 144 + 16 * wave + 4 * kq) = (u32x2){0u, 0u};
+    Regs RA, RB, RC;
+    issue(RA, 0); commit(RA, 0);
+    u32x4 cx[2] = {RA.rx[0], RA.rx[1]}; float cegl = RA.egl;
+    issue(RB, 1); issue(RC, 2); issue(RA, 3);
+    auto step = [&](int c, Regs& Rn) {
+        LBAR();
         const LAS unsigned char* B = lds + (c & 1) * BUFSZ;
-        const LAS bf16_t* P = (const LAS bf16_t*)(B + OFF_P); const LAS bf16_t* KDT = (const LAS bf16_t*)(B + OFF_KDT); const LAS bf16_t* QKD = (const LAS bf16_t*)(B + OFF_QKD);
+        const LAS bf16_t* P = (const LAS bf16_t*)(B + OFF_P); const LAS bf16_t* KDT = (const LAS bf16_t*)(B + OFF_KDT);
         f32x4 p[2] = {(f32x4){0.f, 0.f, 0.f, 0.f}, (f32x4){0.f, 0.f, 0.f, 0.f}};
 #pragma unroll
         for (int ks = 0; ks < 4; ++ks) {
-            const bf16x8 af = frag(P, 136, 16 * wave, 32 * ks, lane);
-#pragma unroll
-            for (int tj = 0; tj < 2; ++tj) p[tj] = MFMA16(af, frag(St, 136, 16 * tj, 32 * ks, lane), p[tj]);
+            const bf16x8 af = frag(P, 144, 16 * wave, 32 * ks, lane);
+#pragma unroll
+            for (int tj = 0; tj < 2; ++tj) p[tj] = MFMA16(af, frag(St, 144, 16 * tj, 32 * ks, lane), p[tj]);
         }
         if (wave < 4) {
 #pragma unroll
-            for (int tj = 0; tj < 2; ++tj) { const f32x4 w = cu[tj] - p[tj]; u32x2 o; o.x = pk2(w[0], w[1]); o.y = pk2(w[2], w[3]); *(LAS u32x2*)(wT + (16 * tj + c16) * 72 + 16 * wave + 4 * kq) = o; }
-        }
-        __syncthreads();
+            for (int tj = 0; tj < 2; ++tj) { const f32x4 w = __builtin_bit_cast(f32x4, cx[tj]) - p[tj]; u32x2 o; o.x = pk2(w[0], w[1]); o.y = pk2(w[2], w[3]); *(LAS u32x2*)(wT + (16 * tj + c16) * 80 + 16 * wave + 4 * kq) = o; }
+        }
+        LBAR();
         if (wave >= 4) {
             const int ti = wave - 4;
 #pragma unroll
             for (int ks = 0; ks < 2; ++ks) {
-                const bf16x8 af = frag(QKD, 72, 16 * ti, 32 * ks, lane);
-#pragma unroll
-                for (int tj = 0; tj < 2; ++tj) p[tj] = MFMA16(af, frag(wT, 72, 16 * tj, 32 * ks, lane), p[tj]);
+                const bf16x8 af = __builtin_bit_cast(bf16x8, cx[ks]);
+#pragma unroll
+                for (int tj = 0; tj < 2; ++tj) p[tj] = MFMA16(af, frag(wT, 80, 16 * tj, 32 * ks, lane), p[tj]);
             }
-            const size_t m0 = (size_t)b * SEQ + c * 64 + 16 * ti + 4 * kq;
+        }
+#pragma unroll
+        for (int tj = 0; tj < 2; ++tj) Sreg[tj] = Sreg[tj] * cegl;
+#pragma unroll
+        for (int ks = 0; ks < 2; ++ks) {
+            const bf16x8 af = frag(KDT, 80, 16 * wave, 32 * ks, lane);
+#pragma unroll
+            for (int tj = 0; tj < 2; ++tj) Sreg[tj] = MFMA16(af, frag(wT, 80, 16 * tj, 32 * ks, lane), Sreg[tj]);
+        }
+#pragma unroll
+        for (int tj = 0; tj < 2; ++tj) { u32x2 o; o.x = pk2(Sreg[tj][0], Sreg[tj][1]); o.y = pk2(Sreg[tj][2], Sreg[tj][3]); *(LAS u32x2*)(St + (16 * tj + c16) * 144 + 16 * wave + 4 * kq) = o; }
+        if (c + 1 < NCHUNK) { commit(Rn, (c + 1) & 1); cx[0] = Rn.rx[0]; cx[1] = Rn.rx[1]; cegl = Rn.egl; if (c + 4 < NCHUNK) issue(Rn, c + 4); }
+        if (wave >= 4) {
+            bf16_t* op = OA + ((size_t)b * SEQ + c * 64 + 16 * (wave - 4) + 4 * kq) * 1024 + h * 128 + 32 * j + c16;
 #pragma unroll
             for (int tj = 0; tj < 2; ++tj)
 #pragma unroll
-                for (int i = 0; i < 4; ++i) OA[(m0 + i) * 1024 + h * 128 + 32 * j + 16 * tj + c16] = (bf16_t)f2bf(p[tj][i]);
-        }
-#pragma unroll
-        for (int tj = 0; tj < 2; ++tj) Sreg[tj] = Sreg[tj] * cegl;
-#pragma unroll
-        for (int ks = 0; ks < 2; ++ks) {
-            const bf16x8 af = frag(KDT, 72, 16 * wave, 32 * ks, lane);
-#pragma unroll
-            for (int tj = 0; tj < 2; ++tj) Sreg[tj] = MFMA16(af, frag(wT, 72, 16 * tj, 32 * ks, lane), Sreg[tj]);
-        }
-#pragma unroll
-        for (int tj = 0; tj < 2; ++tj) { u32x2 o; o.x = pk2(Sreg[tj][0], Sreg[tj][1]); o.y = pk2(Sreg[tj][2], Sreg[tj][3]); *(LAS u32x2*)(St + (16 * tj + c16) * 136 + 16 * wave + 4 * kq) = o; }
-        if (c + 1 < NCHUNK) { commit((c + 1) & 1); cu[0] = ru[0]; cu[1] = ru[1]; cegl = regl; if (c + 2 < NCHUNK) issue(c + 2); }
-    }
+                for (int i = 0; i < 4; ++i) st16_asm(op + (size_t)i * 1024 + 16 * tj, f2bf(p[tj][i]));
+        }
+    };
+#pragma unroll
+    for (int c = 0; c < NCHUNK - 2; c += 3) { step(c, RB); step(c + 1, RC); step(c + 2, RA); }
+    step(NCHUNK - 2, RB); step(NCHUNK - 1, RC);
     float* so = a.out + O_PG + (((size_t)layer * NB + b) * 8 + h) * 16384;
 #pragma unroll
     for (int tj = 0; tj < 2; ++tj)
 #pragma unroll
         for (int i = 0; i < 4; ++i) so[(size_t)(16 * wave + 4 * kq + i) * 128 + 32 * j + 16 * tj + c16] = Sreg[tj][i];
-    __syncthreads();
+    LBAR();
 }
 
 __device__ __forceinline__ void scan_gla_unit(const Args& a, LAS unsigned char* lds, int unit, int layer) {
     const int tid = ltid(), lane = tid & 63, wave = __builtin_amdgcn_readfirstlane(tid >> 6), c16 = lane & 15, kq = lane >> 4;
     const int j = unit & 7, h = (unit >> 3) & 3, b = unit >> 5;
-    constexpr int OFF_ATT = 0, OFF_QB = 9216, OFF_KDT = 26624, OFF_VT = 45056, OFF_EBL = 49664, BUFSZ = 50176;
+    constexpr int OFF_ATT = 0, OFF_QB = 10240, OFF_KDT = 28672, OFF_VT = 49152, OFF_EBL = 54272, BUFSZ = 54784;
     LAS bf16_t* St0 = (LAS bf16_t*)(lds + 2 * BUFSZ);
     const bf16_t* L_QB = (const bf16_t*)(a.ws + WS_L_QB); const bf16_t* L_ATT = (const bf16_t*)(a.ws + WS_L_ATT); const bf16_t* L_KDT = (const bf16_t*)(a.ws + WS_L_KDT);
     const bf16_t* L_VT = (const bf16_t*)(a.ws + WS_L_VT); const float* L_EBL = (const float*)(a.ws + WS_L_EBL);
     bf16_t* OB = (bf16_t*)(a.ws + WS_OB);
-    u32x4 r[7];
-    auto issue = [&](int c) {
+    struct Regs { u32x4 r[7]; };
+    auto issue = [&](Regs& R, int c) {
         const size_t uid = (size_t)((b * 32 + c) * 4 + h);
         const bf16_t* att = L_ATT + uid * 4096; const bf16_t* qb = L_QB + uid * 8192; const bf16_t* kdt = L_KDT + uid * 8192; const bf16_t* vt = L_VT + uid * 16384 + (size_t)(32 * j) * 64;
-        r[0] = LD16(att + (size_t)tid * 8);
-        r[1] = LD16(qb + (size_t)tid * 8); r[2] = LD16(qb + (size_t)(tid + 512) * 8);
-        r[3] = LD16(kdt + (size_t)tid * 8); r[4] = LD16(kdt + (size_t)(tid + 512) * 8);
-        if (tid < 256) r[5] = LD16(vt + (size_t)tid * 8);
-        if (tid < 32) r[6] = LD16((const bf16_t*)(L_EBL + uid * 128) + (size_t)tid * 8);
+        R.r[0] = LD16(att + (size_t)tid * 8);
+        R.r[1] = LD16(qb + (size_t)tid * 8); R.r[2] = LD16(qb + (size_t)(tid + 512) * 8);
+        R.r[3] = LD16(kdt + (size_t)tid * 8); R.r[4] = LD16(kdt + (size_t)(tid + 512) * 8);
+        R.r[5] = LD16(vt + (size_t)(tid & 255) * 8);
+        R.r[6] = LD16((const bf16_t*)(L_EBL + uid * 128) + (size_t)(tid & 31) * 8);
     };
-    auto commit = [&](int buf) {
+    auto commit = [&](const Regs& R, int buf) {
         LAS unsigned char* B = lds + buf * BUFSZ;
-        *(LAS u32x4*)(B + OFF_ATT + ((tid >> 3) * 72 + (tid & 7) * 8) * 2) = r[0];
-        *(LAS u32x4*)(B + OFF_QB + ((tid >> 4) * 136 + (tid & 15) * 8) * 2) = r[1]; *(LAS u32x4*)(B + OFF_QB + (((tid + 512) >> 4) * 136 + (tid & 15) * 8) * 2) = r[2];
-        *(LAS u32x4*)(B + OFF_KDT + ((tid >> 3) * 72 + (tid & 7) * 8) * 2) = r[3]; *(LAS u32x4*)(B + OFF_KDT + (((tid + 512) >> 3) * 72 + (tid & 7) * 8) * 2) = r[4];
-        if (tid < 256) *(LAS u32x4*)(B + OFF_VT + ((tid >> 3) * 72 + (tid & 7) * 8) * 2) = r[5];
-        if (tid < 32) *(LAS u32x4*)(B + OFF_EBL + tid * 16) = r[6];
+        *(LAS u32x4*)(B + OFF_ATT + ((tid >> 3) * 80 + (tid & 7) * 8) * 2) = R.r[0];
+        *(LAS u32x4*)(B + OFF_QB + ((tid >> 4) * 144 + (tid & 15) * 8) * 2) = R.r[1]; *(LAS u32x4*)(B + OFF_QB + (((tid + 512) >> 4) * 144 + (tid & 15) * 8) * 2) = R.r[2];
+        *(LAS u32x4*)(B + OFF_KDT + ((tid >> 3) * 80 + (tid & 7) * 8) * 2) = R.r[3]; *(LAS u32x4*)(B + OFF_KDT + (((tid + 512) >> 3) * 80 + (tid & 7) * 8) * 2) = R.r[4];
+        if (tid < 256) *(LAS u32x4*)(B + OFF_VT + ((tid >> 3) * 80 + (tid & 7) * 8) * 2) = R.r[5];
+        if (tid < 32) *(LAS u32x4*)(B + OFF_EBL + tid * 16) = R.r[6];
     };
     f32x4 Sreg[2] = {(f32x4){0.f, 0.f, 0.f, 0.f}, (f32x4){0.f, 0.f, 0.f, 0.f}};
 #pragma unroll
-    for (int tj = 0; tj < 2; ++tj) *(LAS u32x2*)(St0 + (16 * tj + c16) * 136 + 16 * wave + 4 * kq) = (u32x2){0u, 0u};
-    issue(0); commit(0); issue(1);
-#pragma unroll 1
-    for (int c = 0; c < NCHUNK; ++c) {
-        __syncthreads();
+    for (int tj = 0; tj < 2; ++tj) *(LAS u32x2*)(St0 + (16 * tj + c16) * 144 + 16 * wave + 4 * kq) = (u32x2){0u, 0u};
+    Regs RA, RB, RC;
+    issue(RA, 0); commit(RA, 0); issue(RB, 1); issue(RC, 2); issue(RA, 3);
+    auto step = [&](int c, Regs& Rn) {
+        LBAR();
         const LAS unsigned char* B = lds + (c & 1) * BUFSZ;
         const LAS bf16_t* ATT = (const LAS bf16_t*)(B + OFF_ATT); const LAS bf16_t* QB = (const LAS bf16_t*)(B + OFF_QB); const LAS bf16_t* KDT = (const LAS bf16_t*)(B + OFF_KDT);
         const LAS bf16_t* VT = (const LAS bf16_t*)(B + OFF_VT); const LAS float* EBL = (const LAS float*)(B + OFF_EBL);
-        const LAS bf16_t* Sc = St0 + (c & 1) * (32 * 136); LAS bf16_t* Sn = St0 + ((c + 1) & 1) * (32 * 136);
+        const LAS bf16_t* Sc = St0 + (c & 1) * (32 * 144); LAS bf16_t* Sn = St0 + ((c + 1) & 1) * (32 * 144);
+        f32x4 oo;
         {
             const int ti = wave >> 1, tj = wave & 1;
             f32x4 o = (f32x4){0.f, 0.f, 0.f, 0.f};
 #pragma unroll
-            for (int ks = 0; ks < 2; ++ks) o = MFMA16(frag(ATT, 72, 16 * ti, 32 * ks, lane), frag(VT, 72, 16 * tj, 32 * ks, lane), o);
-#pragma unroll
-            for (int ks = 0; ks < 4; ++ks) o = MFMA16(frag(QB, 136, 16 * ti, 32 * ks, lane), frag(Sc, 136, 16 * tj, 32 * ks, lane), o);
-            const size_t m0 = (size_t)b * SEQ + c * 64 + 16 * ti + 4 * kq;
-#pragma unroll
-            for (int i = 0; i < 4; ++i) OB[(m0 + i) * 1024 + h * 256 + 32 * j + 16 * tj + c16] = (bf16_t)f2bf(o[i]);
+            for (int ks = 0; ks < 2; ++ks) o = MFMA16(frag(ATT, 80, 16 * ti, 32 * ks, lane), frag(VT, 80, 16 * tj, 32 * ks, lane), o);
+#pragma unroll
+            for (int ks = 0; ks < 4; ++ks) o = MFMA16(frag(QB, 144, 16 * ti, 32 * ks, lane), frag(Sc, 144, 16 * tj, 32 * ks, lane), o);
+            oo = o;
         }
         {
             const f32x4 e = *(const LAS f32x4*)(EBL + 16 * wave + 4 * kq);
@@ -1186,189 +1197,241 @@
             for (int tj = 0; tj < 2; ++tj) Sreg[tj] = Sreg[tj] * e;
 #pragma unroll
             for (int ks = 0; ks < 2; ++ks) {
-                const bf16x8 af = frag(KDT, 72, 16 * wave, 32 * ks, lane);
-#pragma unroll
-                for (int tj = 0; tj < 2; ++tj) Sreg[tj] = MFMA16(af, frag(VT, 72, 16 * tj, 32 * ks, lane), Sreg[tj]);
+                const bf16x8 af = frag(KDT, 80, 16 * wave, 32 * ks, lane);
+#pragma unroll
+                for (int tj = 0; tj < 2; ++tj) Sreg[tj] = MFMA16(af, frag(VT, 80, 16 * tj, 32 * ks, lane), Sreg[tj]);
             }
 #pragma unroll
-            for (int tj = 0; tj < 2; ++tj) { u32x2 o; o.x = pk2(Sreg[tj][0], Sreg[tj][1]); o.y = pk2(Sreg[tj][2], Sreg[tj][3]); *(LAS u32x2*)(Sn + (16 * tj + c16) * 136 + 16 * wave + 4 * kq) = o; }
-        }
-        if (c + 1 < NCHUNK) { commit((c + 1) & 1); if (c + 2 < NCHUNK) issue(c + 2); }
-    }
+            for (int tj = 0; tj < 2; ++tj) { u32x2 o; o.x = pk2(Sreg[tj][0], Sreg[tj][1]); o.y = pk2(Sreg[tj][2], Sreg[tj][3]); *(LAS u32x2*)(Sn + (16 * tj + c16) * 144 + 16 * wave + 4 * kq) = o; }
+        }
+        if (c + 1 < NCHUNK) { commit(Rn, (c + 1) & 1); if (c + 4 < NCHUNK) issue(Rn, c + 4); }
+        {
+            bf16_t* op = OB + ((size_t)b * SEQ + c * 64 + 16 * (wave >> 1) + 4 * kq) * 1024 + h * 256 + 32 * j + 16 * (wave & 1) + c16;
+#pragma unroll
+            for (int i = 0; i < 4; ++i) st16_asm(op + (size_t)i * 1024, f2bf(oo[i]));
+        }
+    };
+#pragma unroll
+    for (int c = 0; c < NCHUNK - 2; c += 3) { step(c, RB); step(c + 1, RC); step(c + 2, RA); }
+    step(NCHUNK - 2, RB); step(NCHUNK - 1, RC);
     float* so = a.out + O_PL + (((size_t)layer * NB + b) * 4 + h) * 32768;
 #pragma unroll
     for (int tj = 0; tj < 2; ++tj)
 #pragma unroll
         for (int i = 0; i < 4; ++i) so[(size_t)(16 * wave + 4 * kq + i) * 256 + 32 * j + 16 * tj + c16] = Sreg[tj][i];
-    __syncthreads();
-}
-
+    LBAR();
+}
+
+template <int DUMMY>
 __device__ __forceinline__ void scan_ssd_unit(const Args& a, LAS unsigned char* lds, int unit, int layer) {
     const int tid = ltid(), lane = tid & 63, wave = __builtin_amdgcn_readfirstlane(tid >> 6), c16 = lane & 15, kq = lane >> 4;
     const int h = unit & 31, b = unit >> 5, g = h >> 3;
-    constexpr int OFF_MH = 0, OFF_X1 = 9216, OFF_X2 = 18432, OFF_BT = 27648, OFF_EA = 46080, BUFSZ = 46336;
+    constexpr int OFF_MH = 0, OFF_X1 = 10240, OFF_X2 = 20480, OFF_BT = 30720, OFF_EA = 51200, BUFSZ = 51456;
     LAS bf16_t* Hs0 = (LAS bf16_t*)(lds + 2 * BUFSZ);
     const bf16_t* S_MH = (const bf16_t*)(a.ws + WS_S_MH); const bf16_t* S_X1 = (const bf16_t*)(a.ws + WS_S_XDTT); const bf16_t* S_X2 = (const bf16_t*)(a.ws + WS_S_XDT2T);
     const bf16_t* S_BT = (const bf16_t*)(a.ws + WS_S_BT); const float* S_EA = (const float*)(a.ws + WS_S_EA); const float* S_EAL = (const float*)(a.ws + WS_S_EAL);
     const bf16_t* XBC = (const bf16_t*)(a.ws + WS_XBC); bf16_t* YC = (bf16_t*)(a.ws + WS_YC);
-    u32x4 r[6]; bf16x8 rc[4]; float real;
+    struct Regs { u32x4 r[6]; bf16x8 rc[4]; };
     const int ti = wave >> 1;
-    auto issue = [&](int c) {
+    auto issue = [&](Regs& R, int c) {
         const size_t su = (size_t)((b * 32 + c) * 32 + h), sg = (size_t)((b * 32 + c) * 4 + g);
-        r[0] = LD16(S_MH + su * 4096 + (size_t)tid * 8); r[1] = LD16(S_X1 + su * 4096 + (size_t)tid * 8); r[2] = LD16(S_X2 + su * 4096 + (size_t)tid * 8);
-        r[3] = LD16(S_BT + sg * 8192 + (size_t)tid * 8); r[4] = LD16(S_BT + sg * 8192 + (size_t)(tid + 512) * 8);
-        if (tid < 16) r[5] = LD16((const bf16_t*)(S_EA + su * 64) + (size_t)tid * 8);
+        R.r[0] = LD16(S_MH + su * 4096 + (size_t)tid * 8); R.r[1] = LD16(S_X1 + su * 4096 + (size_t)tid * 8); R.r[2] = LD16(S_X2 + su * 4096 + (size_t)tid * 8);
+        R.r[3] = LD16(S_BT + sg * 8192 + (size_t)tid * 8); R.r[4] = LD16(S_BT + sg * 8192 + (size_t)(tid + 512) * 8);
+        R.r[5] = LD16((const bf16_t*)(S_EA + su * 64) + (size_t)(tid & 15) * 8);
         const bf16_t* cr = XBC + ((size_t)b * SEQ + c * 64 + 16 * ti + c16) * 3072 + 2560 + g * 128 + 8 * kq;
 #pragma unroll
-        for (int ks = 0; ks < 4; ++ks) rc[ks] = *(const bf16x8*)(cr + 32 * ks);
-        real = S_EAL[su];
+        for (int ks = 0; ks < 4; ++ks) { if (DUMMY != 2) R.rc[ks] = *(const bf16x8*)(cr + 32 * ks); else R.rc[ks] = __builtin_bit_cast(bf16x8, R.r[ks]); }
     };
-    auto commit = [&](int buf) {
+    auto commit = [&](const Regs& R, int buf) {
         LAS unsigned char* B = lds + buf * BUFSZ;
-        const int o = ((tid >> 3) * 72 + (tid & 7) * 8) * 2;
-        *(LAS u32x4*)(B + OFF_MH + o) = r[0]; *(LAS u32x4*)(B + OFF_X1 + o) = r[1]; *(LAS u32x4*)(B + OFF_X2 + o) = r[2];
-        *(LAS u32x4*)(B + OFF_BT + o) = r[3]; *(LAS u32x4*)(B + OFF_BT + (((tid + 512) >> 3) * 72 + (tid & 7) * 8) * 2) = r[4];
-        if (tid < 16) *(LAS u32x4*)(B + OFF_EA + tid * 16) = r[5];
+        const int o = ((tid >> 3) * 80 + (tid & 7) * 8) * 2;
+        *(LAS u32x4*)(B + OFF_MH + o) = R.r[0]; *(LAS u32x4*)(B + OFF_X1 + o) = R.r[1]; *(LAS u32x4*)(B + OFF_X2 + o) = R.r[2];
+        *(LAS u32x4*)(B + OFF_BT + o) = R.r[3]; *(LAS u32x4*)(B + OFF_BT + (((tid + 512) >> 3) * 80 + (tid & 7) * 8) * 2) = R.r[4];
+        if (tid < 16) *(LAS u32x4*)(B + OFF_EA + tid * 16) = R.r[5];
     };
     f32x4 Hreg[4];
 #pragma unroll
-    for (int tp = 0; tp < 4; ++tp) { Hreg[tp] = (f32x4){0.f, 0.f, 0.f, 0.f}; *(LAS u32x2*)(Hs0 + (16 * tp + c16) * 136 + 16 * wave + 4 * kq) = (u32x2){0u, 0u}; }
-    issue(0); commit(0);
-    bf16x8 cc[4] = {rc[0], rc[1], rc[2], rc[3]}; float ceal = real;
-    issue(1);
-#pragma unroll 1
-    for (int c = 0; c < NCHUNK; ++c) {
-        __syncthreads();
+    for (int tp = 0; tp < 4; ++tp) { Hreg[tp] = (f32x4){0.f, 0.f, 0.f, 0.f}; *(LAS u32x2*)(Hs0 + (16 * tp + c16) * 144 + 16 * wave + 4 * kq) = (u32x2){0u, 0u}; }
+    Regs RA, RB;
+    issue(RA, 0); commit(RA, 0);
+    bf16x8 cc[4] = {RA.rc[0], RA.rc[1], RA.rc[2], RA.rc[3]};
+    issue(RB, 1); issue(RA, 2);
+    auto step = [&](int c, Regs& Rn) {
+        LBAR();
         const LAS unsigned char* B = lds + (c & 1) * BUFSZ;
         const LAS bf16_t* MH = (const LAS bf16_t*)(B + OFF_MH); const LAS bf16_t* X1 = (const LAS bf16_t*)(B + OFF_X1); const LAS bf16_t* X2 = (const LAS bf16_t*)(B + OFF_X2);
         const LAS bf16_t* BT = (const LAS bf16_t*)(B + OFF_BT); const LAS float* EA = (const LAS float*)(B + OFF_EA);
-        const LAS bf16_t* Hc = Hs0 + (c & 1) * (64 * 136); LAS bf16_t* Hn = Hs0 + ((c + 1) & 1) * (64 * 136);
+        const LAS bf16_t* Hc = Hs0 + (c & 1) * (64 * 144); LAS bf16_t* Hn = Hs0 + ((c + 1) & 1) * (64 * 144);
+        f32x4 yy[2];
         {
             const f32x4 ea = *(const LAS f32x4*)(EA + 16 * ti + 4 * kq);
-            const size_t m0 = (size_t)b * SEQ + c * 64 + 16 * ti + 4 * kq;
 #pragma unroll
             for (int q = 0; q < 2; ++q) {
                 const int tp = 2 * (wave & 1) + q;
                 f32x4 y1 = (f32x4){0.f, 0.f, 0.f, 0.f}, y2 = (f32x4){0.f, 0.f, 0.f, 0.f};
 #pragma unroll
-                for (int ks = 0; ks < 2; ++ks) y1 = MFMA16(frag(MH, 72, 16 * ti, 32 * ks, lane), frag(X1, 72, 16 * tp, 32 * ks, lane), y1);
-#pragma unroll
-                for (int ks = 0; ks < 4; ++ks) y2 = MFMA16(cc[ks], frag(Hc, 136, 16 * tp, 32 * ks, lane), y2);
-                const f32x4 y = y1 + ea * y2;
-#pragma unroll
-                for (int i = 0; i < 4; ++i) YC[(m0 + i) * 2048 + h * 64 + 16 * tp + c16] = (bf16_t)f2bf(y[i]);
+                for (int ks = 0; ks < 2; ++ks) y1 = MFMA16(frag(MH, 80, 16 * ti, 32 * ks, lane), frag(X1, 80, 16 * tp, 32 * ks, lane), y1);
+#pragma unroll
+                for (int ks = 0; ks < 4; ++ks) y2 = MFMA16(cc[ks], frag(Hc, 144, 16 * tp, 32 * ks, lane), y2);
+                yy[q] = y1 + ea * y2;
             }
         }
+        const float ceal = EA[63];
 #pragma unroll
         for (int tp = 0; tp < 4; ++tp) Hreg[tp] = Hreg[tp] * ceal;
 #pragma unroll
         for (int ks = 0; ks < 2; ++ks) {
-            const bf16x8 af = frag(BT, 72, 16 * wave, 32 * ks, lane);
-#pragma unroll
-            for (int tp = 0; tp < 4; ++tp) Hreg[tp] = MFMA16(af, frag(X2, 72, 16 * tp, 32 * ks, lane), Hreg[tp]);
-        }
-#pragma unroll
-        for (int tp = 0; tp < 4; ++tp) { u32x2 o; o.x = pk2(Hreg[tp][0], Hreg[tp][1]); o.y = pk2(Hreg[tp][2], Hreg[tp][3]); *(LAS u32x2*)(Hn + (16 * tp + c16) * 136 + 16 * wave + 4 * kq) = o; }
-        if (c + 1 < NCHUNK) { commit((c + 1) & 1); cc[0] = rc[0]; cc[1] = rc[1]; cc[2] = rc[2]; cc[3] = rc[3]; ceal = real; if (c + 2 < NCHUNK) issue(c + 2); }
-    }
+            const bf16x8 af = frag(BT, 80, 16 * wave, 32 * ks, lane);
+#pragma unroll
+            for (int tp = 0; tp < 4; ++tp) Hreg[tp] = MFMA16(af, frag(X2, 80, 16 * tp, 32 * ks, lane), Hreg[tp]);
+        }
+#pragma unroll
+        for (int tp = 0; tp < 4; ++tp) { u32x2 o; o.x = pk2(Hreg[tp][0], Hreg[tp][1]); o.y = pk2(Hreg[tp][2], Hreg[tp][3]); *(LAS u32x2*)(Hn + (16 * tp + c16) * 144 + 16 * wave + 4 * kq) = o; }
+        if (c + 1 < NCHUNK) { commit(Rn, (c + 1) & 1); cc[0] = Rn.rc[0]; cc[1] = Rn.rc[1]; cc[2] = Rn.rc[2]; cc[3] = Rn.rc[3]; if (c + 3 < NCHUNK) issue(Rn, c + 3); }
+        {
+            bf16_t* yp = YC + ((size_t)b * SEQ + c * 64 + 16 * ti + 4 * kq) * 2048 + h * 64 + 32 * (wave & 1) + c16;
+#pragma unroll
+            for (int q = 0; q < 2; ++q)
+#pragma unroll
+                for (int i = 0; i < 4; ++i) { if (DUMMY != 1) st16_asm(yp + (size_t)i * 2048 + 16 * q, f2bf(yy[q][i])); else asm volatile("" :: "v"(yy[q][i])); }
+        }
+    };
+#pragma unroll
+    for (int c = 0; c < NCHUNK; c += 2) { step(c, RB); step(c + 1, RA); }
     float* so = a.out + O_PS + (((size_t)layer * NB + b) * 32 + h) * 8192;
 #pragma unroll
-    for (int tp = 0; tp < 4; ++tp) *(f32x4*)(so + (size_t)(16 * tp + c16) * 128 + 16 * wave + 4 * kq) = Hreg[tp];
-    __syncthreads();
-}
-
-__device__ __forceinline__ void samp_gdn_unit(const Args& a, LAS unsigned char* lds, int unit, int layer) {
-    const int tid = ltid(), h = unit & 7, s = unit >> 3, m = NPT + s;
+    for (int tp = 0; tp < 4; ++tp) { if (DUMMY == 0) *(f32x4*)(so + (size_t)(16 * tp + c16) * 128 + 16 * wave + 4 * kq) = Hreg[tp]; else asm volatile("" :: "v"(Hreg[tp])); }
+    LBAR();
+}
+
+__device__ __forceinline__ void samp_gdn_loop(const Args& a, LAS unsigned char* lds, int u0, int ustride, int layer) {
+    const int tid = ltid();
     LAS float* sk = (LAS float*)lds, *sq = sk + 128, *sv = sk + 256, *sw = sk + 384, *red = sk + 512;
-    const bf16_t* GQKV = (const bf16_t*)(a.ws + WS_GQKV) + (size_t)m * 3072; const float* GB = (const float*)(a.ws + WS_GB) + (size_t)m * 16;
-    const float* Sin = a.in[3] + (((size_t)layer * NS + s) * 8 + h) * 16384; float* Sout = a.out + O_SG + (((size_t)layer * NS + s) * 8 + h) * 16384;
     const int dv = 4 * (tid & 31), dkb = tid >> 5;
-    f32x4 S[8];
-#pragma unroll
-    for (int i = 0; i < 8; ++i) S[i] = *(const f32x4*)(Sin + (size_t)(8 * dkb + i) * 128 + dv);
-    if (tid < 128) { sq[tid] = bf2f(GQKV[h * 128 + tid]); sk[tid] = bf2f(GQKV[1024 + h * 128 + tid]); sv[tid] = bf2f(GQKV[2048 + h * 128 + tid]); }
-    const float beta = GB[h], eg = __expf(GB[8 + h]);
-    __syncthreads();
-    f32x4 part = (f32x4){0.f, 0.f, 0.f, 0.f};
-#pragma unroll
-    for (int i = 0; i < 8; ++i) part = part + S[i] * sk[8 * dkb + i];
-    *(LAS f32x4*)(red + dkb * 128 + dv) = part;
-    __syncthreads();
-    if (tid < 128) { float ks = 0.f;
-#pragma unroll
-        for (int i = 0; i < 16; ++i) ks += red[i * 128 + tid];
-        sw[tid] = beta * (sv[tid] - eg * ks); }
-    __syncthreads();
-    const f32x4 w = *(const LAS f32x4*)(sw + dv);
-    part = (f32x4){0.f, 0.f, 0.f, 0.f};
-#pragma unroll
-    for (int i = 0; i < 8; ++i) { S[i] = S[i] * eg + w * sk[8 * dkb + i]; *(f32x4*)(Sout + (size_t)(8 * dkb + i) * 128 + dv) = S[i]; part = part + S[i] * sq[8 * dkb + i]; }
-    *(LAS f32x4*)(red + dkb * 128 + dv) = part;
-    __syncthreads();
-    if (tid < 128) { float o = 0.f;
-#pragma unroll
-        for (int i = 0; i < 16; ++i) o += red[i * 128 + tid];
-        ((bf16_t*)(a.ws + WS_OA))[(size_t)m * 1024 + h * 128 + tid] = (bf16_t)f2bf(o); }
-    __syncthreads();
-}
-__device__ __forceinline__ void samp_gla_unit(const Args& a, LAS unsigned char* lds, int unit, int layer) {
-    const int tid = ltid(), h = unit & 3, s = unit >> 2, m = NPT + s;
+    if (u0 >= 1024) return;
+    f32x4 S[8], Sn[8];
+    { const int h = u0 & 7, s = u0 >> 3; const float* Sin = a.in[3] + (((size_t)layer * NS + s) * 8 + h) * 16384;
+#pragma unroll
+      for (int i = 0; i < 8; ++i) S[i] = *(const f32x4*)(Sin + (size_t)(8 * dkb + i) * 128 + dv); }
+#pragma unroll 1
+    for (int unit = u0; unit < 1024; unit += ustride) {
+        const int h = unit & 7, s = unit >> 3, m = NPT + s, un = unit + ustride;
+        if (un < 1024) { const int hn = un & 7, sn = un >> 3; const float* Sin = a.in[3] + (((size_t)layer * NS + sn) * 8 + hn) * 16384;
+#pragma unroll
+            for (int i = 0; i < 8; ++i) Sn[i] = *(const f32x4*)(Sin + (size_t)(8 * dkb + i) * 128 + dv); }
+        const bf16_t* GQKV = (const bf16_t*)(a.ws + WS_GQKV) + (size_t)m * 3072; const float* GB = (const float*)(a.ws + WS_GB) + (size_t)m * 16;
+        float* Sout = a.out + O_SG + (((size_t)layer * NS + s) * 8 + h) * 16384;
+        if (tid < 128) { sq[tid] = bf2f(GQKV[h * 128 + tid]); sk[tid] = bf2f(GQKV[1024 + h * 128 + tid]); sv[tid] = bf2f(GQKV[2048 + h * 128 + tid]); }
+        const float beta = GB[h], eg = __expf(GB[8 + h]);
+        LBAR();
+        f32x4 part = (f32x4){0.f, 0.f, 0.f, 0.f};
+#pragma unroll
+        for (int i = 0; i < 8; ++i) part = part + S[i] * sk[8 * dkb + i];
+        *(LAS f32x4*)(red + dkb * 128 + dv) = part;
+        LBAR();
+        if (tid < 128) { float ks = 0.f;
+#pragma unroll
+            for (int i = 0; i < 16; ++i) ks += red[i * 128 + tid];
+            sw[tid] = beta * (sv[tid] - eg * ks); }
+        LBAR();
+        const f32x4 w = *(const LAS f32x4*)(sw + dv);
+        part = (f32x4){0.f, 0.f, 0.f, 0.f};
+#pragma unroll
+        for (int i = 0; i < 8; ++i) { S[i] = S[i] * eg + w * sk[8 * dkb + i]; __builtin_nontemporal_store(S[i], (f32x4*)(Sout + (size_t)(8 * dkb + i) * 128 + dv)); part = part + S[i] * sq[8 * dkb + i]; }
+        *(LAS f32x4*)(red + dkb * 128 + dv) = part;
+        LBAR();
+        if (tid < 128) { float o = 0.f;
+#pragma unroll
+            for (int i = 0; i < 16; ++i) o += red[i * 128 + tid];
+            ((bf16_t*)(a.ws + WS_OA))[(size_t)m * 1024 + h * 128 + tid] = (bf16_t)f2bf(o); }
+        LBAR();
+#pragma unroll
+        for (int i = 0; i < 8; ++i) S[i] = Sn[i];
+    }
+}
+__device__ __forceinline__ void samp_gla_loop(const Args& a, LAS unsigned char* lds, int u0, int ustride, int layer) {
+    const int tid = ltid();
     LAS float* sk = (LAS float*)lds, *sq = sk + 128, *se = sk + 256, *sv = sk + 384, *red = sk + 640;
-    const bf16_t* PR = (const bf16_t*)(a.ws + WS_PROJ) + (size_t)m * PW; const float* LA = (const float*)(a.ws + WS_LA) + (size_t)m * 512;
-    const float* Sin = a.in[4] + (((size_t)layer * NS + s) * 4 + h) * 32768; float* Sout = a.out + O_SL + (((size_t)layer * NS + s) * 4 + h) * 32768;
     const int dv = 4 * (tid & 63), dkb = tid >> 6;
-    f32x4 S[16];
-#pragma unroll
-    for (int i = 0; i < 16; ++i) S[i] = *(const f32x4*)(Sin + (size_t)(16 * dkb + i) * 256 + dv);
-    if (tid < 128) { sq[tid] = bf2f(PR[P_QB + h * 128 + tid]) * 0.08838834764831845f; sk[tid] = bf2f(PR[P_KB + h * 128 + tid]); se[tid] = __expf(LA[h * 128 + tid]); }
-    if (tid < 256) sv[tid] = bf2f(PR[P_VB + h * 256 + tid]);
-    __syncthreads();
-    const f32x4 v = *(const LAS f32x4*)(sv + dv);
-    f32x4 part = (f32x4){0.f, 0.f, 0.f, 0.f};
-#pragma unroll
-    for (int i = 0; i < 16; ++i) { const int dk = 16 * dkb + i; S[i] = S[i] * se[dk] + v * sk[dk]; *(f32x4*)(Sout + (size_t)dk * 256 + dv) = S[i]; part = part + S[i] * sq[dk]; }
-    *(LAS f32x4*)(red + dkb * 256 + dv) = part;
-    __syncthreads();
-    if (tid < 256) { float o = 0.f;
-#pragma unroll
-        for (int i = 0; i < 8; ++i) o += red[i * 256 + tid];
-        ((bf16_t*)(a.ws + WS_OB))[(size_t)m * 1024 + h * 256 + tid] = (bf16_t)f2bf(o); }
-    __syncthreads();
-}
-__device__ __forceinline__ void samp_ssd_unit(const Args& a, LAS unsigned char* lds, int unit, int layer) {
+    if (u0 >= 512) return;
+    f32x4 S[16], Sn[16];
+    { const int h = u0 & 3, s = u0 >> 2; const float* Sin = a.in[4] + (((size_t)layer * NS + s) * 4 + h) * 32768;
+#pragma unroll
+      for (int i = 0; i < 16; ++i) S[i] = *(const f32x4*)(Sin + (size_t)(16 * dkb + i) * 256 + dv); }
+#pragma unroll 1
+    for (int unit = u0; unit < 512; unit += ustride) {
+        const int h = unit & 3, s = unit >> 2, m = NPT + s, un = unit + ustride;
+        if (un < 512) { const int hn = un & 3, sn = un >> 2; const float* Sin = a.in[4] + (((size_t)layer * NS + sn) * 4 + hn) * 32768;
+#pragma unroll
+            for (int i = 0; i < 16; ++i) Sn[i] = *(const f32x4*)(Sin + (size_t)(16 * dkb + i) * 256 + dv); }
+        const bf16_t* PR = (const bf16_t*)(a.ws + WS_PROJ) + (size_t)m * PW; const float* LA = (const float*)(a.ws + WS_LA) + (size_t)m * 512;
+        float* Sout = a.out + O_SL + (((size_t)layer * NS + s) * 4 + h) * 32768;
+        if (tid < 128) { sq[tid] = bf2f(PR[P_QB + h * 128 + tid]) * 0.08838834764831845f; sk[tid] = bf2f(PR[P_KB + h * 128 + tid]); se[tid] = __expf(LA[h * 128 + tid]); }
+        if (tid < 256) sv[tid] = bf2f(PR[P_VB + h * 256 + tid]);
+        LBAR();
+        const f32x4 v = *(const LAS f32x4*)(sv + dv);
+        f32x4 part = (f32x4){0.f, 0.f, 0.f, 0.f};
+#pragma unroll
+        for (int i = 0; i < 16; ++i) { const int dk = 16 * dkb + i; S[i] = S[i] * se[dk] + v * sk[dk]; __builtin_nontemporal_store(S[i], (f32x4*)(Sout + (size_t)dk * 256 + dv)); part = part + S[i] * sq[dk]; }
+        *(LAS f32x4*)(red + dkb * 256 + dv) = part;
+        LBAR();
+        if (tid < 256) { float o = 0.f;
+#pragma unroll
+            for (int i = 0; i < 8; ++i) o += red[i * 256 + tid];
+            ((bf16_t*)(a.ws + WS_OB))[(size_t)m * 1024 + h * 256 + tid] = (bf16_t)f2bf(o); }
+        LBAR();
+#pragma unroll
+        for (int i = 0; i < 16; ++i) S[i] = Sn[i];
+    }
+}
+__device__ __forceinline__ void samp_ssd_loop(const Args& a, int u0, int ustride, int layer) {
     const int tid = ltid(), lane = tid & 63, wave = __builtin_amdgcn_readfirstlane(tid >> 6);
-    const int g = unit & 3, s = unit >> 2, m = NPT + s, h = g * 8 + wave;
-    const bf16_t* XB = (const bf16_t*)(a.ws + WS_XBC) + (size_t)m * 3072; const float dt = ((const float*)(a.ws + WS_DT))[(size_t)m * 32 + h];
-    const float dA = __expf(dt * -__expf(a.in[30][layer * 32 + h]));
-    const float* Hin = a.in[6] + (((size_t)layer * NS + s) * 32 + h) * 8192; float* Hout = a.out + O_SS + (((size_t)layer * NS + s) * 32 + h) * 8192;
     const int n = 4 * (lane & 31), pb = 32 * (lane >> 5);
-    const u32x2 bw = *(const u32x2*)(XB + 2048 + g * 128 + n), cw = *(const u32x2*)(XB + 2560 + g * 128 + n);
-    const f32x4 Bv = (f32x4){bflo(bw.x), bfhi(bw.x), bflo(bw.y), bfhi(bw.y)} * dt, Cv = (f32x4){bflo(cw.x), bfhi(cw.x), bflo(cw.y), bfhi(cw.y)};
-    bf16_t* YC = (bf16_t*)(a.ws + WS_YC) + (size_t)m * 2048 + h * 64;
-    for (int i0 = 0; i0 < 32; i0 += 8) {
-        f32x4 hv[8];
-#pragma unroll
-        for (int i = 0; i < 8; ++i) hv[i] = *(const f32x4*)(Hin + (size_t)(pb + i0 + i) * 128 + n);
-#pragma unroll
-        for (int i = 0; i < 8; ++i) {
-            const int p = pb + i0 + i; const float x = bf2f(XB[h * 64 + p]);
-            const f32x4 hn = hv[i] * dA + Bv * x; *(f32x4*)(Hout + (size_t)p * 128 + n) = hn;
-            float y = (hn.x * Cv.x + hn.y * Cv.y) + (hn.z * Cv.z + hn.w * Cv.w);
-            y += __shfl_xor(y, 1); y += __shfl_xor(y, 2); y += __shfl_xor(y, 4); y += __shfl_xor(y, 8); y += __shfl_xor(y, 16);
-            if ((lane & 31) == 0) YC[p] = (bf16_t)f2bf(y);
-        }
-    }
-}
+#pragma unroll 1
+    for (int unit = u0; unit < 512; unit += ustride) {
+        const int g = unit & 3, s = unit >> 2, m = NPT + s, h = g * 8 + wave;
+        const bf16_t* XB = (const bf16_t*)(a.ws + WS_XBC) + (size_t)m * 3072; const float dt = ((const float*)(a.ws + WS_DT))[(size_t)m * 32 + h];
+        const float dA = __expf(dt * -__expf(a.in[30][layer * 32 + h]));
+        const float* Hin = a.in[6] + (((size_t)layer * NS + s) * 32 + h) * 8192 + (size_t)pb * 128 + n; float* Hout = a.out + O_SS + (((size_t)layer * NS + s) * 32 + h) * 8192 + (size_t)pb * 128 + n;
+        const u32x2 bw = *(const u32x2*)(XB + 2048 + g * 128 + n), cw = *(const u32x2*)(XB + 2560 + g * 128 + n);
+        const f32x4 Bv = (f32x4){bflo(bw.x), bfhi(bw.x), bflo(bw.y), bfhi(bw.y)} * dt, Cv = (f32x4){bflo(cw.x), bfhi(cw.x), bflo(cw.y), bfhi(cw.y)};
+        bf16_t* YC = (bf16_t*)(a.ws + WS_YC) + (size_t)m * 2048 + h * 64 + pb;
+        f32x4 hv[8], hn8[8];
+#pragma unroll
+        for (int i = 0; i < 8; ++i) hv[i] = *(const f32x4*)(Hin + (size_t)i * 128);
+#pragma unroll
+        for (int i0 = 0; i0 < 32; i0 += 8) {
+            if (i0 + 8 < 32) {
+#pragma unroll
+                for (int i = 0; i < 8; ++i) hn8[i] = *(const f32x4*)(Hin + (size_t)(i0 + 8 + i) * 128);
+            }
+            const u32x4 xw = *(const u32x4*)(XB + h * 64 + pb + i0);
+            float xs[8]; unpack8(xw, xs);
+#pragma unroll
+            for (int i = 0; i < 8; ++i) {
+                const f32x4 hnew = hv[i] * dA + Bv * xs[i]; __builtin_nontemporal_store(hnew, (f32x4*)(Hout + (size_t)(i0 + i) * 128));
+                float y = (hnew.x * Cv.x + hnew.y * Cv.y) + (hnew.z * Cv.z + hnew.w * Cv.w);
+                y += __shfl_xor(y, 1); y += __shfl_xor(y, 2); y += __shfl_xor(y, 4); y += __shfl_xor(y, 8); y += __shfl_xor(y, 16);
+                if ((lane & 31) == 0) YC[i0 + i] = (bf16_t)f2bf(y);
+            }
+#pragma unroll
+            for (int i = 0; i < 8; ++i) hv[i] = hn8[i];
+        }
+    }
+}
+#ifndef REPMASK
+#define REPMASK 0
+#endif
 __device__ __forceinline__ void m3_phase(const Args& a, LAS unsigned char* lds, int vcu, int G, int layer) {
-    for (int u = vcu; u < 512; u += G) {
-        if (u < 128) scan_gdn_unit(a, lds, u, layer);
-        else if (u < 256) scan_gla_unit(a, lds, u - 128, layer);
-        else if (u >= 384) scan_ssd_unit(a, lds, u - 384, layer);
-    }
-    for (int u = vcu; u < 1024 + 512 + 512; u += G) {
-        if (u < 1024) samp_gdn_unit(a, lds, u, layer);
-        else if (u < 1536) samp_gla_unit(a, lds, u - 1024, layer);
-        else samp_ssd_unit(a, lds, u - 1536, layer);
+    for (int rep = 0; rep < 1 + ((REPMASK >> 16) & 1); ++rep)
+    for (int u = vcu; u < 256; u += G) {
+        if (u < 128) { scan_gdn_unit(a, lds, u, layer); scan_gla_unit(a, lds, u, layer); }
+        else { scan_ssd_unit<0>(a, lds, u - 128, layer); if ((REPMASK >> 20) & 1) scan_ssd_unit<0>(a, lds, u - 128, layer); if ((REPMASK >> 21) & 1) scan_ssd_unit<1>(a, lds, u - 128, layer); if ((REPMASK >> 22) & 1) scan_ssd_unit<2>(a, lds, u - 128, layer); }
+    }
+    for (int rep = 0; rep < 1 + ((REPMASK >> 17) & 1); ++rep) {
+    samp_gdn_loop(a, lds, vcu, G, layer);
+    samp_gla_loop(a, lds, vcu, G, layer);
+    samp_ssd_loop(a, vcu, G, layer);
     }
 }
 
```

Result: no change. 5.323 ms (-0.7%).
